# Kernel optimization log

Measured on AMD Instinct MI355X. Metric: run time of the kernel, lower is better.

## Reference

```python
"""One inference step (DEPTH layers) of a hybrid decoder with parallel head groups.

Each layer applies sandwich RMSNorm around two sub-layers.
1. Token mixing. A single combined input projection feeds two head groups, and their outputs are concatenated into one output projection.
   - Group A: gated DeltaNet with a causal short conv on q/k/v, per-head decay, chunked exact form and gated RMSNorm output.
   - Group B: sliding-window (128) GQA with learned per-head sinks, T5 relative bias (32 buckets, table shared by all layers) and always-visible meta-token keys, computed in banded 128-query blocks.
2. Gated MLP whose gate branch passes through a causal depthwise conv (width 3) before SiLU.

16 learned meta tokens are prepended to each prompt and dropped from y_prompt.

Inputs:
  x_prompt (BATCH, SEQ, D_MODEL)
  x_sample (DEC_BATCH, DEC_SEQ, D_MODEL)
  cache_swa_meta_kv   (DEPTH, DEC_BATCH, N_META, 2, SWA_KV_HEADS, HEAD_DIM)   k/v rows of meta tokens
  cache_swa_window_kv (DEPTH, DEC_BATCH, WINDOW, 2, SWA_KV_HEADS, HEAD_DIM)   k/v rows of positions PAST_LEN-WINDOW..PAST_LEN-1
  state_gdn_conv      (DEPTH, DEC_BATCH, GDN_CONV-1, 3*GDN_WIDTH)           last raw q/k/v projection rows
  state_gdn           (DEPTH, DEC_BATCH, GDN_HEADS, HEAD_DIM, HEAD_DIM)     delta-rule state S[k_dim, v_dim]
  state_ffn_conv      (DEPTH, DEC_BATCH, FFN_CONV-1, D_FF)                  last gate up-projection rows
  followed by the weights.

Returns the tuple
  (y_prompt (BATCH,SEQ,D), y_sample (DEC_BATCH,DEC_SEQ,D),
   p_meta_kv (DEPTH,BATCH,N_META,2,KVH,HD), p_window_kv (DEPTH,BATCH,WINDOW,2,KVH,HD),
   p_gdn_conv (DEPTH,BATCH,GDN_CONV-1,3*GDN_WIDTH), p_gdn_state (DEPTH,BATCH,GDN_HEADS,HD,HD),
   p_ffn_conv (DEPTH,BATCH,FFN_CONV-1,D_FF),
   s_window_kv (DEPTH,DEC_BATCH,WINDOW,2,KVH,HD), s_gdn_conv (DEPTH,DEC_BATCH,GDN_CONV-1,3*GDN_WIDTH),
   s_gdn_state (DEPTH,DEC_BATCH,GDN_HEADS,HD,HD), s_ffn_conv (DEPTH,DEC_BATCH,FFN_CONV-1,D_FF)).
"""
import math
import jax, jax.numpy as jnp
from jax import lax

D_MODEL = 2048
BATCH = 1
SEQ = 16384
DEPTH = 1
DEC_BATCH = 128
DEC_SEQ = 8
PAST_LEN = 16384

HEAD_DIM = 128
MIX_WIDTH = D_MODEL
GDN_HEADS = (MIX_WIDTH // 2) // HEAD_DIM
GDN_WIDTH = GDN_HEADS * HEAD_DIM
SWA_HEADS = (MIX_WIDTH - GDN_WIDTH) // HEAD_DIM
SWA_WIDTH = SWA_HEADS * HEAD_DIM
SWA_KV_HEADS = 2
SWA_GROUP = SWA_HEADS // SWA_KV_HEADS
WINDOW = 128
BLOCK = 128
GDN_CONV = 4
GDN_CHUNK = 64
N_META = 16
N_BUCKETS = 32
MAX_DISTANCE = 128
FFN_CONV = 3
D_FF = 11 * D_MODEL // 4
EPS = 1e-6
GDN_QKV_DIM = 3 * GDN_WIDTH
PROJ_SIZES = (GDN_QKV_DIM, GDN_WIDTH, GDN_HEADS, GDN_HEADS, SWA_WIDTH, SWA_KV_HEADS * HEAD_DIM, SWA_KV_HEADS * HEAD_DIM)
PROJ_DIM = sum(PROJ_SIZES)
PROJ_SPLITS = [sum(PROJ_SIZES[:i + 1]) for i in range(len(PROJ_SIZES) - 1)]


def rmsnorm(x, w):
    x32 = x.astype(jnp.float32)
    y = x32 * lax.rsqrt(jnp.mean(x32 * x32, -1, keepdims=True) + EPS)
    return (y * w.astype(jnp.float32)).astype(x.dtype)


def l2norm(x):
    return x * lax.rsqrt(jnp.sum(x * x, -1, keepdims=True) + EPS)


def causal_dwconv(x, hist, w):
    """x [B,T,C], hist [B,W-1,C] preceding rows, w [W,C]; out[t] = sum_i w[i] * xe[t+i]."""
    width, t_len = w.shape[0], x.shape[1]
    xe = jnp.concatenate([hist.astype(x.dtype), x], axis=1)
    return sum(xe[:, i:i + t_len] * w[i].astype(x.dtype) for i in range(width))


def gdn_prepare(qkv, b, a, a_log, dt_bias):
    bsz, t_len, _ = qkv.shape
    q, k, v = jnp.split(qkv.astype(jnp.float32), 3, axis=-1)
    q = l2norm(q.reshape(bsz, t_len, GDN_HEADS, HEAD_DIM)) * HEAD_DIM ** -0.5
    k = l2norm(k.reshape(bsz, t_len, GDN_HEADS, HEAD_DIM))
    v = v.reshape(bsz, t_len, GDN_HEADS, HEAD_DIM)
    beta = jax.nn.sigmoid(b.astype(jnp.float32))
    g = -jnp.exp(a_log.astype(jnp.float32)) * jax.nn.softplus(a.astype(jnp.float32) + dt_bias.astype(jnp.float32))
    return q, k, v, g, beta


def gdn_chunked(q, k, v, g, beta, s0, chunk):
    """Exact chunked gated delta rule. q,k [B,T,H,dk], v [B,T,H,dv], g,beta [B,T,H]; s0 [B,H,dk,dv].
    Per token: S_t = e^{g_t} S_{t-1} + beta_t k_t (v_t - k_t^T e^{g_t} S_{t-1})^T, o_t = q_t S_t."""
    bsz, t_len, n_h, _ = q.shape
    dv = v.shape[-1]
    n = t_len // chunk

    def blocks(t):
        t = jnp.moveaxis(t, 2, 1)
        return t.reshape(bsz, n_h, n, chunk, *t.shape[3:])

    q, k, v, g, beta = (blocks(t) for t in (q, k, v, g, beta))
    gc = jnp.cumsum(g, axis=-1)
    pos = jnp.arange(chunk)
    causal = pos[:, None] >= pos[None, :]
    strict = pos[:, None] > pos[None, :]
    decay = jnp.exp(jnp.where(causal, gc[..., :, None] - gc[..., None, :], -jnp.inf))
    kb = k * beta[..., None]
    lower = jnp.where(strict, jnp.einsum('bhncd,bhnsd->bhncs', kb, k) * decay, 0.0)
    rhs = jnp.concatenate([v * beta[..., None], kb * jnp.exp(gc)[..., None]], axis=-1)
    sol = lax.linalg.triangular_solve(jnp.eye(chunk, dtype=jnp.float32) + lower, rhs, left_side=True, lower=True)
    u, w = sol[..., :dv], sol[..., dv:]
    qk = jnp.einsum('bhncd,bhnsd->bhncs', q, k) * decay
    qg = q * jnp.exp(gc)[..., None]
    kd = k * jnp.exp(gc[..., -1:] - gc)[..., None]
    gl = jnp.exp(gc[..., -1])

    def step(s, xs):
        u_c, w_c, qk_c, qg_c, kd_c, gl_c = xs
        v_new = u_c - jnp.einsum('bhcd,bhde->bhce', w_c, s)
        o_c = jnp.einsum('bhcd,bhde->bhce', qg_c, s) + jnp.einsum('bhcs,bhse->bhce', qk_c, v_new)
        s = s * gl_c[..., None, None] + jnp.einsum('bhcd,bhce->bhde', kd_c, v_new)
        return s, o_c

    xs = tuple(jnp.moveaxis(t, 2, 0) for t in (u, w, qk, qg, kd, gl))
    s_fin, o = lax.scan(step, s0.astype(jnp.float32), xs)
    o = jnp.moveaxis(o, 0, 2).reshape(bsz, n_h, t_len, dv)
    return jnp.moveaxis(o, 1, 2), s_fin


def gated_rmsnorm(o, z, w):
    bsz, t_len = o.shape[:2]
    zz = z.astype(jnp.float32).reshape(bsz, t_len, GDN_HEADS, HEAD_DIM)
    y = o * lax.rsqrt(jnp.mean(o * o, -1, keepdims=True) + EPS) * w.astype(jnp.float32) * jax.nn.silu(zz)
    return y.reshape(bsz, t_len, GDN_WIDTH)


def t5_bucket(dist):
    """Causal T5 bucket of distance q_pos - k_pos (>= 0): 16 exact, 16 log-spaced up to MAX_DISTANCE."""
    n = jnp.maximum(dist, 0)
    exact = N_BUCKETS // 2
    large = exact + (jnp.log(jnp.maximum(n, 1).astype(jnp.float32) / exact)
                     / math.log(MAX_DISTANCE / exact) * (N_BUCKETS - exact)).astype(jnp.int32)
    return jnp.where(n < exact, n, jnp.minimum(large, N_BUCKETS - 1))


def swa_attend(q, k, v, qpos, kpos, is_meta, rel_table, sinks):
    """q [B,N,Q,H,d]; k,v [B,N,S,KVH,d]; qpos [N,Q]; kpos [N,S]; is_meta [S]. Returns [B,N,Q,H*d] f32."""
    bsz, nblk, nq, n_h, d = q.shape
    ns = k.shape[2]
    qg = q.astype(jnp.float32).reshape(bsz, nblk, nq, SWA_KV_HEADS, SWA_GROUP, d)
    s = jnp.einsum('bnqkgd,bnskd->bnkgqs', qg, k.astype(jnp.float32)) * d ** -0.5
    dist = qpos[:, :, None] - kpos[:, None, :]
    valid = (dist >= 0) & (is_meta[None, None, :] | ((dist < WINDOW) & (kpos[:, None, :] >= N_META)))
    bias = rel_table.astype(jnp.float32)[t5_bucket(dist)]
    bias = bias.reshape(nblk, nq, ns, SWA_KV_HEADS, SWA_GROUP).transpose(0, 3, 4, 1, 2)
    s = jnp.where(valid[:, None, None], s + bias, -jnp.inf)
    sink = sinks.astype(jnp.float32).reshape(SWA_KV_HEADS, SWA_GROUP)[None, None, :, :, None, None]
    m = jnp.maximum(jnp.max(s, -1, keepdims=True), sink)
    p = jnp.exp(s - m)
    p = p / (jnp.sum(p, -1, keepdims=True) + jnp.exp(sink - m))
    o = jnp.einsum('bnkgqs,bnskd->bnqkgd', p, v.astype(jnp.float32))
    return o.reshape(bsz, nblk, nq, n_h * d)


def swa_prompt(q, k, v, rel_table, sinks):
    """Banded 128-query blocks over the full prompt (meta + tokens); keys = meta rows + previous and current block."""
    bsz, seq_len, n_h, d = q.shape
    nb = -(-seq_len // BLOCK)
    lp = nb * BLOCK
    qb = jnp.pad(q, ((0, 0), (0, lp - seq_len), (0, 0), (0, 0))).reshape(bsz, nb, BLOCK, n_h, d)

    def with_meta(t):
        tp = jnp.pad(t, ((0, 0), (BLOCK, lp - seq_len), (0, 0), (0, 0))).reshape(bsz, nb + 1, BLOCK, SWA_KV_HEADS, d)
        band = jnp.concatenate([tp[:, :-1], tp[:, 1:]], axis=2)
        meta = jnp.broadcast_to(t[:, None, :N_META], (bsz, nb, N_META, SWA_KV_HEADS, d))
        return jnp.concatenate([meta, band], axis=2)

    qpos = jnp.arange(lp).reshape(nb, BLOCK)
    band_pos = (jnp.arange(nb)[:, None] - 1) * BLOCK + jnp.arange(2 * BLOCK)[None, :]
    kpos = jnp.concatenate([jnp.broadcast_to(jnp.arange(N_META)[None, :], (nb, N_META)), band_pos], axis=1)
    is_meta = jnp.arange(N_META + 2 * BLOCK) < N_META
    o = swa_attend(qb, with_meta(k), with_meta(v), qpos, kpos, is_meta, rel_table, sinks)
    o = o.reshape(bsz, lp, n_h * d)[:, :seq_len]
    new_meta = jnp.stack([k[:, :N_META], v[:, :N_META]], axis=2)
    new_window = jnp.stack([k[:, seq_len - WINDOW:], v[:, seq_len - WINDOW:]], axis=2)
    return o, (new_meta, new_window)


def swa_sample(q, k, v, meta_kv, window_kv, rel_table, sinks):
    """New tokens at PAST_LEN.. attend to meta rows, the window buffer and themselves."""
    t_len = q.shape[1]
    kv_new = jnp.stack([k, v], axis=2)
    kv_all = jnp.concatenate([meta_kv.astype(kv_new.dtype), window_kv.astype(kv_new.dtype), kv_new], axis=1)
    qpos = (PAST_LEN + jnp.arange(t_len))[None, :]
    kpos = jnp.concatenate([jnp.arange(N_META), PAST_LEN - WINDOW + jnp.arange(WINDOW), PAST_LEN + jnp.arange(t_len)])[None, :]
    is_meta = jnp.arange(N_META + WINDOW + t_len) < N_META
    o = swa_attend(q[:, None], kv_all[:, None, :, 0], kv_all[:, None, :, 1], qpos, kpos, is_meta, rel_table, sinks)
    new_window = jnp.concatenate([window_kv.astype(kv_new.dtype), kv_new], axis=1)[:, -WINDOW:]
    return o[:, 0], (new_window,)


def layer(h, gdn_hist, gdn_s0, ffn_hist, swa_cache, segments, lw, rel_table):
    (w_in, gdn_conv_w, a_log, dt_bias, gdn_norm_w, sinks, w_out,
     n_mix_pre, n_mix_post, n_ffn_pre, n_ffn_post, w_gate, w_up, ffn_conv_w, w_down) = lw
    bsz, t_len, _ = h.shape
    xn = rmsnorm(h, n_mix_pre)
    qkv_raw, z, b, a, sq, sk, sv = jnp.split(xn @ w_in, PROJ_SPLITS, axis=-1)
    qkv = jax.nn.silu(causal_dwconv(qkv_raw, gdn_hist, gdn_conv_w))
    q, k, v, g, beta = gdn_prepare(qkv, b, a, a_log, dt_bias)
    s = gdn_s0
    outs = []
    start = 0
    for length, chunk in segments:
        sl = slice(start, start + length)
        o_seg, s = gdn_chunked(q[:, sl], k[:, sl], v[:, sl], g[:, sl], beta[:, sl], s, chunk)
        outs.append(o_seg)
        start += length
    gdn_out = gated_rmsnorm(jnp.concatenate(outs, axis=1), z, gdn_norm_w).astype(h.dtype)
    new_gdn_conv = jnp.concatenate([gdn_hist.astype(qkv_raw.dtype), qkv_raw], axis=1)[:, -(GDN_CONV - 1):]
    sq = sq.reshape(bsz, t_len, SWA_HEADS, HEAD_DIM)
    sk = sk.reshape(bsz, t_len, SWA_KV_HEADS, HEAD_DIM)
    sv = sv.reshape(bsz, t_len, SWA_KV_HEADS, HEAD_DIM)
    if swa_cache is None:
        swa_out, swa_new = swa_prompt(sq, sk, sv, rel_table, sinks)
    else:
        swa_out, swa_new = swa_sample(sq, sk, sv, swa_cache[0], swa_cache[1], rel_table, sinks)
    mix = jnp.concatenate([gdn_out, swa_out.astype(h.dtype)], axis=-1) @ w_out
    h = h + rmsnorm(mix, n_mix_post)
    xn = rmsnorm(h, n_ffn_pre)
    gate_raw = xn @ w_gate
    gate = causal_dwconv(gate_raw, ffn_hist, ffn_conv_w)
    y = (jax.nn.silu(gate) * (xn @ w_up)) @ w_down
    h = h + rmsnorm(y, n_ffn_post)
    new_ffn_conv = jnp.concatenate([ffn_hist.astype(gate_raw.dtype), gate_raw], axis=1)[:, -(FFN_CONV - 1):]
    return h, swa_new, new_gdn_conv, s.astype(gdn_s0.dtype), new_ffn_conv


def setup_inputs(seed: int = 0) -> dict:
    key = jax.random.key(seed)
    ks = jax.random.split(key, 24)
    f32 = jnp.float32
    nrm = lambda k_, shape, scale=1.0: jax.random.normal(k_, shape, f32) * scale
    dt = jnp.exp(jax.random.uniform(ks[11], (DEPTH, GDN_HEADS), f32, math.log(1e-3), math.log(1e-1)))
    return {
        'x_prompt': nrm(ks[0], (BATCH, SEQ, D_MODEL)),
        'x_sample': nrm(ks[1], (DEC_BATCH, DEC_SEQ, D_MODEL)),
        'cache_swa_meta_kv': nrm(ks[2], (DEPTH, DEC_BATCH, N_META, 2, SWA_KV_HEADS, HEAD_DIM)),
        'cache_swa_window_kv': nrm(ks[3], (DEPTH, DEC_BATCH, WINDOW, 2, SWA_KV_HEADS, HEAD_DIM)),
        'state_gdn_conv': nrm(ks[4], (DEPTH, DEC_BATCH, GDN_CONV - 1, GDN_QKV_DIM)),
        'state_gdn': nrm(ks[5], (DEPTH, DEC_BATCH, GDN_HEADS, HEAD_DIM, HEAD_DIM), HEAD_DIM ** -0.5),
        'state_ffn_conv': nrm(ks[6], (DEPTH, DEC_BATCH, FFN_CONV - 1, D_FF)),
        'meta_tokens': nrm(ks[7], (N_META, D_MODEL)),
        'rel_bias_table': nrm(ks[8], (N_BUCKETS, SWA_HEADS), 0.5),
        'w_in': nrm(ks[9], (DEPTH, D_MODEL, PROJ_DIM), D_MODEL ** -0.5),
        'gdn_conv_w': nrm(ks[10], (DEPTH, GDN_CONV, GDN_QKV_DIM), GDN_CONV ** -0.5),
        'gdn_a_log': jnp.log(jax.random.uniform(ks[12], (DEPTH, GDN_HEADS), f32, 1.0, 16.0)),
        'gdn_dt_bias': dt + jnp.log(-jnp.expm1(-dt)),
        'gdn_norm_w': 1.0 + nrm(ks[13], (DEPTH, HEAD_DIM), 0.01),
        'swa_sinks': nrm(ks[14], (DEPTH, SWA_HEADS)),
        'w_out': nrm(ks[15], (DEPTH, MIX_WIDTH, D_MODEL), MIX_WIDTH ** -0.5),
        'norm_mix_pre': 1.0 + nrm(ks[16], (DEPTH, D_MODEL), 0.01),
        'norm_mix_post': 1.0 + nrm(ks[17], (DEPTH, D_MODEL), 0.01),
        'norm_ffn_pre': 1.0 + nrm(ks[18], (DEPTH, D_MODEL), 0.01),
        'norm_ffn_post': 1.0 + nrm(ks[19], (DEPTH, D_MODEL), 0.01),
        'ffn_w_gate': nrm(ks[20], (DEPTH, D_MODEL, D_FF), D_MODEL ** -0.5),
        'ffn_w_up': nrm(ks[21], (DEPTH, D_MODEL, D_FF), D_MODEL ** -0.5),
        'ffn_conv_w': nrm(ks[22], (DEPTH, FFN_CONV, D_FF), FFN_CONV ** -0.5),
        'ffn_w_down': nrm(ks[23], (DEPTH, D_FF, D_MODEL), D_FF ** -0.5),
    }


def reference(x_prompt, x_sample, cache_swa_meta_kv, cache_swa_window_kv, state_gdn_conv, state_gdn, state_ffn_conv,
              meta_tokens, rel_bias_table, w_in, gdn_conv_w, gdn_a_log, gdn_dt_bias, gdn_norm_w, swa_sinks, w_out,
              norm_mix_pre, norm_mix_post, norm_ffn_pre, norm_ffn_post, ffn_w_gate, ffn_w_up, ffn_conv_w, ffn_w_down):
    bsz = x_prompt.shape[0]
    hp = jnp.concatenate([jnp.broadcast_to(meta_tokens.astype(x_prompt.dtype)[None], (bsz, N_META, D_MODEL)), x_prompt], axis=1)
    hs = x_sample
    prompt_segments = ((N_META, N_META), (x_prompt.shape[1], GDN_CHUNK))
    sample_segments = ((x_sample.shape[1], x_sample.shape[1]),)
    p_states, s_states = [], []
    for l in range(DEPTH):
        lw = (w_in[l], gdn_conv_w[l], gdn_a_log[l], gdn_dt_bias[l], gdn_norm_w[l], swa_sinks[l], w_out[l],
              norm_mix_pre[l], norm_mix_post[l], norm_ffn_pre[l], norm_ffn_post[l],
              ffn_w_gate[l], ffn_w_up[l], ffn_conv_w[l], ffn_w_down[l])
        hp, p_swa, p_gc, p_gs, p_fc = layer(
            hp, jnp.zeros((bsz, GDN_CONV - 1, GDN_QKV_DIM), hp.dtype),
            jnp.zeros((bsz, GDN_HEADS, HEAD_DIM, HEAD_DIM), hp.dtype),
            jnp.zeros((bsz, FFN_CONV - 1, D_FF), hp.dtype), None, prompt_segments, lw, rel_bias_table)
        hs, s_swa, s_gc, s_gs, s_fc = layer(
            hs, state_gdn_conv[l], state_gdn[l], state_ffn_conv[l],
            (cache_swa_meta_kv[l], cache_swa_window_kv[l]), sample_segments, lw, rel_bias_table)
        p_states.append((p_swa[0], p_swa[1], p_gc, p_gs, p_fc))
        s_states.append((s_swa[0], s_gc, s_gs, s_fc))
    p_meta_kv, p_window_kv, p_gdn_conv, p_gdn_state, p_ffn_conv = [jnp.stack(t) for t in zip(*p_states)]
    s_window_kv, s_gdn_conv, s_gdn_state, s_ffn_conv = [jnp.stack(t) for t in zip(*s_states)]
    y_prompt = hp[:, N_META:]
    return (y_prompt, hs, p_meta_kv, p_window_kv, p_gdn_conv, p_gdn_state, p_ffn_conv,
            s_window_kv, s_gdn_conv, s_gdn_state, s_ffn_conv)
```

## Files before the change

kernel.hip:

```cpp
#include <hip/hip_runtime.h>
#include <cstdio>
#include <cstdint>

namespace pg8 {
#define PG8_LAS __attribute__((address_space(3)))
typedef unsigned short bf16_t;
typedef short bf16x8 __attribute__((ext_vector_type(8)));
typedef float f32x4 __attribute__((ext_vector_type(4)));
typedef unsigned u32x4 __attribute__((ext_vector_type(4)));
constexpr int BM = 256, BK = 64, HALF = 128, HTB = HALF * BK * 2  , STAGE_BYTES = 8 * HTB, NXCD = 8, WGM = 4;

__host__ __device__ __forceinline__ int lds_byte(int r, int c) { const int st = (r >> 4) * 2 + (c >> 5), rr = r & 15, cc = c & 31, ob = rr * 64 + cc * 2; return st * 1024 + (ob ^ (((ob >> 9) & 1) << 5)); }
__host__ __device__ __forceinline__ void stage_rc(int b, int& R, int& C) { const int st = b / 1024, sb = b % 1024, swz = sb ^ (((sb >> 9) & 1) << 5); R = (st >> 1) * 16 + swz / 64; C = (st & 1) * 32 + (swz % 64) / 2; }
__host__ __device__ __forceinline__ int perm32(int rho) { const int n = rho >> 4, i = rho & 15; return 8 * (i >> 2) + 4 * n + (i & 3); }

struct Unit { int pm, pn, kt0, nk, sp; };
struct Gemm { const bf16_t* A; const bf16_t* Bt; int nM, nN, K; };

struct StaticOrder {
    int nM, nN, nwg, G, c, ktiles, nMt, nsp;
    __host__ __device__ void init(int nM_, int nN_, int G_, int c_, int ktiles_, int nMt_ = 0, int nsp_ = 1) { nM = nM_; nN = nN_; nwg = nM * nN; G = G_; c = c_; ktiles = ktiles_; nMt = nMt_; nsp = nsp_; }
    __host__ __device__ __forceinline__ bool next(int i, Unit& u) const {
        const long L = (long)i * G + c;
        const bool tail = L >= nwg;
        const int Lt = (int)(L - nwg), nt_ = nMt * nN;
        if (tail && Lt >= nt_ * nsp) return false;
        int wgid = tail ? 0 : (int)L; { const int q = nwg / NXCD, r = nwg % NXCD, xcd = wgid % NXCD, off = wgid / NXCD; wgid = (xcd < r ? xcd * (q + 1) : r * (q + 1) + (xcd - r) * q) + off; }
        const int nig = WGM * nN, gid = wgid / nig, fm = gid * WGM, gsz = (nM - fm) < WGM ? (nM - fm) : WGM;
        const int sp = tail ? Lt / (nt_ > 0 ? nt_ : 1) : -1, w = tail ? Lt % (nt_ > 0 ? nt_ : 1) : 0;
        const int prs = ktiles / 2, qs = prs / nsp, rs = prs % nsp, spc = sp < 0 ? 0 : sp;
        const int nks = 2 * (qs + (spc < rs ? 1 : 0)), kts = 2 * (spc * qs + (spc < rs ? spc : rs));
        Unit r_;
        r_.pm = tail ? nM + w / nN : fm + ((wgid % nig) % gsz);
        r_.pn = tail ? w % nN : (wgid % nig) / gsz;
        r_.kt0 = tail ? kts : 0; r_.nk = tail ? nks : ktiles; r_.sp = sp;
        u = r_; return true;
    }
};

struct AMapStd {
    static constexpr int HSTEP_ROWS = 128;
    static __host__ __device__ __forceinline__ int row_in_half(int R) { return R; }
    static __host__ __device__ __forceinline__ long base_row(int pm) { return (long)pm * 256; }
};

__device__ __forceinline__ unsigned cvt_pk_bf16(float lo, float hi) { unsigned r; asm volatile("v_cvt_pk_bf16_f32 %0, %1, %2" : "=v"(r) : "v"(lo), "v"(hi)); return r; }

template <class Epi, class AM, bool ALIGN_EPI = true>
__device__ __forceinline__ void gemm_phase(PG8_LAS unsigned char* lds, const Gemm g, const StaticOrder& S, const Epi& E) {
    const int tid = threadIdx.x, wid = __builtin_amdgcn_readfirstlane(tid >> 6), lane = tid & 63, wr = wid >> 2, wc = wid & 3, fr = lane & 15, fq = lane >> 4;
    const int K = g.K;
    unsigned voffA[2], voffB[2];
#pragma unroll
    for (int i = 0; i < 2; ++i) { int R, C; stage_rc(tid * 16 + i * 8192, R, C); const int Rb = Epi::PERM ? ((R & ~31) + perm32(R & 31)) : R;
        voffA[i] = (unsigned)(AM::row_in_half(R) * K + C) * 2u; voffB[i] = (unsigned)(Rb * K + C) * 2u; }
    const size_t kstep = (size_t)(BK * 2);
    const size_t hstepB = (size_t)HALF * K * 2;
    const size_t hstepA = (size_t)AM::HSTEP_ROWS * K * 2;
    const size_t tstepB = 2 * hstepB;
    const size_t rowb = (size_t)K * 2;
    const unsigned ldsw = (unsigned)wid * 1024u;
    const int aoff = lds_byte(wr * 64 + fr, fq * 8), boff = lds_byte(wc * 32 + fr, fq * 8);
#define PG8_SA(b, h) (((b) * 2 + (h)) * HTB)
#define PG8_SB(b, h) ((4 + (b) * 2 + (h)) * HTB)
#define PG8_STAGE(bufoff, gbase, voff) do { _Pragma("unroll") for (int _i = 0; _i < 2; ++_i) \
        __builtin_amdgcn_global_load_lds((const unsigned*)((const char*)(gbase) + (voff)[_i]), (PG8_LAS unsigned*)(lds + (bufoff) + ldsw + _i * 8192), 16, 0, 0); } while (0)
#define PG8_LDA(dst, b, h) do { _Pragma("unroll") for (int m = 0; m < 4; ++m) _Pragma("unroll") for (int k = 0; k < 2; ++k) dst[m][k] = *(const PG8_LAS bf16x8*)(lds + PG8_SA(b, h) + aoff + m * 2048 + k * 1024); } while (0)
#define PG8_LDB(dst, b, h) do { _Pragma("unroll") for (int n = 0; n < 2; ++n) _Pragma("unroll") for (int k = 0; k < 2; ++k) dst[n][k] = *(const PG8_LAS bf16x8*)(lds + PG8_SB(b, h) + boff + n * 2048 + k * 1024); } while (0)
#define PG8_MMA(ai, bj, At, Bt) do { __builtin_amdgcn_s_setprio(1); _Pragma("unroll") for (int m = 0; m < 4; ++m) _Pragma("unroll") for (int n = 0; n < 2; ++n) _Pragma("unroll") for (int k = 0; k < 2; ++k) \
        acc[ai][bj][m][n] = __builtin_amdgcn_mfma_f32_16x16x32_bf16(Bt[n][k], At[m][k], acc[ai][bj][m][n], 0, 0, 0); __builtin_amdgcn_s_setprio(0); } while (0)
#define PG8_WAIT_V(n) asm volatile("s_waitcnt vmcnt(" #n ")" ::: "memory")
#define PG8_WAIT_L(n) asm volatile("s_waitcnt lgkmcnt(" #n ")" ::: "memory")
#define PG8_BAR __builtin_amdgcn_s_barrier()
#define PG8_SCHED __builtin_amdgcn_sched_barrier(0)
    Unit cur, nxt; int ui = 0;
    if (!S.next(0, cur)) return;
    f32x4 acc[2][2][4][2];
#pragma unroll
    for (int a = 0; a < 2; ++a)
#pragma unroll
        for (int b = 0; b < 2; ++b)
#pragma unroll
            for (int m = 0; m < 4; ++m)
#pragma unroll
                for (int n = 0; n < 2; ++n) acc[a][b][m][n] = (f32x4){0.f, 0.f, 0.f, 0.f};
    bf16x8 At[4][2], B0[2][2], B1[2][2];
    const char* cA = (const char*)g.A + (size_t)AM::base_row(cur.pm) * rowb + (size_t)cur.kt0 * kstep; const char* cB = (const char*)g.Bt + (size_t)cur.pn * tstepB + (size_t)cur.kt0 * kstep;
    PG8_STAGE(PG8_SB(0, 0), cB, voffB); PG8_STAGE(PG8_SB(0, 1), cB + hstepB, voffB); PG8_STAGE(PG8_SA(0, 0), cA, voffA); PG8_STAGE(PG8_SA(0, 1), cA + hstepA, voffA);
    if (wr == 1) PG8_BAR;
    PG8_WAIT_V(2); PG8_BAR;
    PG8_STAGE(PG8_SB(1, 0), cB + kstep, voffB); PG8_STAGE(PG8_SA(1, 0), cA + kstep, voffA); PG8_STAGE(PG8_SB(1, 1), cB + hstepB + kstep, voffB);
    PG8_WAIT_V(6); PG8_BAR;
    for (;;) {
        const bool has_next = S.next(ui + 1, nxt);
        const char* nA = has_next ? (const char*)g.A + (size_t)AM::base_row(nxt.pm) * rowb + (size_t)nxt.kt0 * kstep : cA; const char* nB = has_next ? (const char*)g.Bt + (size_t)nxt.pn * tstepB + (size_t)nxt.kt0 * kstep : cB;
        const int nt = cur.nk;
        for (int t = 0; t < nt; t += 2) {
            const bool last = (t == nt - 2);
            const char* a1 = cA + (size_t)(t + 1) * kstep;
            const char* a2 = last ? nA : cA + (size_t)(t + 2) * kstep; const char* b2 = last ? nB : cB + (size_t)(t + 2) * kstep;
            const char* a3 = a2 + kstep; const char* b3 = b2 + kstep;
            PG8_LDB(B0, 0, 0); PG8_LDB(B1, 0, 1); PG8_SCHED; PG8_LDA(At, 0, 0); PG8_STAGE(PG8_SA(1, 1), a1 + hstepA, voffA);
            PG8_WAIT_V(8); PG8_WAIT_L(0); PG8_BAR; PG8_MMA(0, 0, At, B0); PG8_MMA(0, 1, At, B1); PG8_BAR; PG8_SCHED;
            PG8_LDA(At, 0, 1); PG8_STAGE(PG8_SB(0, 0), b2, voffB); PG8_STAGE(PG8_SB(0, 1), b2 + hstepB, voffB); PG8_STAGE(PG8_SA(0, 0), a2, voffA);
            PG8_WAIT_V(8); PG8_WAIT_L(0); PG8_BAR; PG8_MMA(1, 0, At, B0); PG8_MMA(1, 1, At, B1); PG8_BAR; PG8_SCHED;
            PG8_LDB(B0, 1, 0); PG8_LDB(B1, 1, 1); PG8_SCHED; PG8_LDA(At, 1, 0); PG8_STAGE(PG8_SA(0, 1), a2 + hstepA, voffA);
            PG8_WAIT_V(8); PG8_WAIT_L(0); PG8_BAR; PG8_MMA(0, 0, At, B0); PG8_MMA(0, 1, At, B1); PG8_BAR; PG8_SCHED;
            PG8_LDA(At, 1, 1); PG8_STAGE(PG8_SB(1, 0), b3, voffB); PG8_STAGE(PG8_SB(1, 1), b3 + hstepB, voffB); PG8_STAGE(PG8_SA(1, 0), a3, voffA);
            PG8_WAIT_V(8); PG8_WAIT_L(0); PG8_BAR; PG8_MMA(1, 0, At, B0); PG8_MMA(1, 1, At, B1); PG8_BAR; PG8_SCHED;
        }
        if constexpr (ALIGN_EPI) { if (wr == 0) PG8_BAR; }
        E(acc, cur, wr, wc, fr, fq);
        if (!has_next) break;
#pragma unroll
        for (int a = 0; a < 2; ++a)
#pragma unroll
            for (int b = 0; b < 2; ++b)
#pragma unroll
                for (int m = 0; m < 4; ++m)
#pragma unroll
                    for (int n = 0; n < 2; ++n) acc[a][b][m][n] = (f32x4){0.f, 0.f, 0.f, 0.f};
        cur = nxt; cA = nA; cB = nB; ++ui;
        if constexpr (ALIGN_EPI) { if (wr == 1) PG8_BAR; }
    }
    PG8_WAIT_V(0);
    if constexpr (!ALIGN_EPI) { if (wr == 0) PG8_BAR; }
    PG8_BAR;
#undef PG8_SA
#undef PG8_SB
#undef PG8_STAGE
#undef PG8_LDA
#undef PG8_LDB
#undef PG8_MMA
#undef PG8_WAIT_V
#undef PG8_WAIT_L
#undef PG8_BAR
#undef PG8_SCHED
}
}

constexpr int NWAVES = 8, NTHR = 512;
constexpr int DM = 2048, NMETA = 16, SEQ = 16384, NPOS = NMETA + SEQ  , DBATCH = 128, DSEQ = 8, NSAMP = DBATCH * DSEQ;
constexpr int ROW_S = 16448;
constexpr int MPAD = 17664;
constexpr int HD = 128, NH = 8, KVH = 2, GW = 1024, QKVD = 3072, DFF = 5632, NCH = 257, CH = 64;
constexpr int PAST = 16384, WIN = 128;
constexpr float EPS = 1e-6f;
constexpr int NPROJ = 5632, SQKV_LD = 1536;

constexpr size_t O_YP = 0, O_YS = O_YP + (size_t)SEQ * DM, O_PMETA = O_YS + (size_t)NSAMP * DM, O_PWIN = O_PMETA + 16 * 2 * 2 * 128, O_PGC = O_PWIN + 128 * 2 * 2 * 128,
                 O_PGS = O_PGC + 3 * QKVD, O_PFC = O_PGS + (size_t)NH * HD * HD, O_SWIN = O_PFC + 2 * DFF, O_SGC = O_SWIN + (size_t)DBATCH * 128 * 512, O_SGS = O_SGC + (size_t)DBATCH * 3 * QKVD,
                 O_SFC = O_SGS + (size_t)DBATCH * NH * HD * HD, O_END = O_SFC + (size_t)DBATCH * 2 * DFF;

constexpr size_t MiB = 1u << 20;
constexpr size_t WS_CTL = 0, CTL_ZERO_BYTES = 64 * 1024;
constexpr size_t WS_BA = 1 * MiB;
constexpr size_t WS_GL = 3 * MiB;
constexpr size_t WS_WIN = 4 * MiB;
constexpr size_t WS_WBA = 27 * MiB;
constexpr size_t WS_WOUT = 28 * MiB;
constexpr size_t WS_XN = 36 * MiB;
constexpr size_t WS_VT = 106 * MiB;
constexpr int VT_LD = 16512;
constexpr size_t WS_QKV = 116 * MiB;
constexpr size_t WS_Z = 220 * MiB;
constexpr size_t WS_SQKV = 255 * MiB;
constexpr size_t WS_SCANIN = 307 * MiB;
constexpr size_t SCANIN_ITEM = 73728, SI_W = 0, SI_KD = 16384, SI_U = 32768, SI_QG = 49152, SI_QK = 65536;
constexpr size_t WS_SCANOUT = WS_QKV;
constexpr size_t SCANOUT_ITEM = 49152;
constexpr size_t WS_WGU = 452 * MiB;
constexpr size_t WS_WDOWN = 4 * MiB;
constexpr size_t WS_MIXOUT = 116 * MiB;
constexpr size_t WS_ACT = 255 * MiB;
constexpr size_t WS_PART = 186 * MiB;
constexpr int TAIL_ROW0 = 16384, TAIL_ROWS = 1280, NSPLIT = 4;
constexpr size_t WS_END = 496 * MiB;
static_assert(WS_WIN + (size_t)NPROJ * DM * 2 <= WS_WBA && WS_WOUT + (size_t)DM * DM * 2 <= WS_XN && WS_XN + (size_t)MPAD * DM * 2 <= WS_VT, "ws map 1");
static_assert(WS_VT + (size_t)2 * 128 * VT_LD * 2 <= WS_QKV && WS_QKV + (size_t)MPAD * QKVD * 2 <= WS_Z && WS_Z + (size_t)MPAD * 1024 * 2 <= WS_SQKV, "ws map 2");
static_assert(WS_SQKV + (size_t)MPAD * SQKV_LD * 2 <= WS_SCANIN && WS_SCANIN + (size_t)NH * NCH * SCANIN_ITEM <= WS_WGU, "ws map 3");
static_assert(WS_SCANOUT + (size_t)NH * NCH * SCANOUT_ITEM <= WS_Z, "ws map 4");
static_assert(WS_WGU + (size_t)2 * DFF * DM * 2 <= WS_END && WS_WDOWN + (size_t)DM * DFF * 2 <= WS_WBA && WS_MIXOUT + (size_t)MPAD * DM * 2 <= WS_Z && WS_ACT + (size_t)MPAD * DFF * 2 <= WS_WGU && WS_END <= 512 * MiB, "ws map 5");
constexpr int CW_BAR = 1024;

constexpr int RING_BYTES = 131072;
constexpr int MISC_OFF = 147456 - 256;
constexpr int XCH_OFF = RING_BYTES;
constexpr int LDS_BYTES = 147456;

#define GAS __attribute__((address_space(1)))
#define LAS __attribute__((address_space(3)))
typedef unsigned short bf16;
typedef unsigned v4u __attribute__((ext_vector_type(4)));
typedef unsigned v2u __attribute__((ext_vector_type(2)));
typedef float f32x4 __attribute__((ext_vector_type(4)));
typedef float f32x16 __attribute__((ext_vector_type(16)));
typedef short bf16x8 __attribute__((ext_vector_type(8)));
typedef GAS unsigned gu32;
#define RLX_AGENT __ATOMIC_RELAXED, __HIP_MEMORY_SCOPE_AGENT
#define DI __device__ __forceinline__
typedef float f32x2_ __attribute__((ext_vector_type(2)));
typedef __bf16 bf16x2_ __attribute__((ext_vector_type(2)));
DI unsigned pk2(float lo, float hi) { const f32x2_ v = {lo, hi}; return __builtin_bit_cast(unsigned, __builtin_convertvector(v, bf16x2_)); }
DI unsigned f2bf(float f) { return pk2(f, 0.f) & 0xffffu; }
DI float bf2f(unsigned short b) { return __builtin_bit_cast(float, (unsigned)b << 16); }
DI float bflo(unsigned w) { return __builtin_bit_cast(float, w << 16); }
DI float bfhi(unsigned w) { return __builtin_bit_cast(float, w & 0xffff0000u); }
#define LDS_SYNC() do { asm volatile("s_waitcnt lgkmcnt(0)" ::: "memory"); __builtin_amdgcn_s_barrier(); asm volatile("" ::: "memory"); } while (0)
DI float wave_sum(float v) {
#pragma unroll
    for (int o = 1; o < 64; o <<= 1) v += __shfl_xor(v, o);
    return v;
}
DI float sigmoidf_(float x) { return __builtin_amdgcn_rcpf(1.f + __expf(-x)); }
DI float siluf_(float x) { return x * __builtin_amdgcn_rcpf(1.f + __expf(-x)); }
DI float softplusf_(float x) { return x > 20.f ? x : log1pf(__expf(x)); }
DI f32x4 mfma16(bf16x8 a, bf16x8 b, f32x4 c) { return __builtin_amdgcn_mfma_f32_16x16x32_bf16(a, b, c, 0, 0, 0); }
DI f32x16 mfma32(bf16x8 a, bf16x8 b, f32x16 c) { return __builtin_amdgcn_mfma_f32_32x32x16_bf16(a, b, c, 0, 0, 0); }
DI bf16x8 pack8(float a0, float a1, float a2, float a3, float a4, float a5, float a6, float a7) {
    v4u p; p.x = pk2(a0, a1); p.y = pk2(a2, a3); p.z = pk2(a4, a5); p.w = pk2(a6, a7); return __builtin_bit_cast(bf16x8, p);
}

#define XB_TMO      128
#define XB_XCNT(j)  (256  + 64 * (j))
#define XB_XSUB(j)  (1280 + 64 * (j))
#define XB_XGEN(j)  (2304 + 64 * (j))
#define XB_TOP      3328
#define XB_TOPGEN   3392
#define XCD_BAR_WORDS 3456
#define XB_SPIN_CAP (1u << 18)
DI unsigned xb_ld(unsigned* p)              { return __hip_atomic_load(p, __ATOMIC_RELAXED, __HIP_MEMORY_SCOPE_AGENT); }
DI unsigned xb_add(unsigned* p, unsigned v) { return __hip_atomic_fetch_add(p, v, __ATOMIC_RELAXED, __HIP_MEMORY_SCOPE_AGENT); }
DI unsigned xb_xcc_id() { return (unsigned)__builtin_amdgcn_s_getreg((3 << 11) | 20) & 0xFu; }
#define XB_SPIN(cond, bar) do { unsigned _sp = 0; while (cond) { __builtin_amdgcn_s_sleep(1); \
    if ((++_sp & 255u) == 0u) { if (xb_ld(&(bar)[XB_TMO])) break; if (_sp > XB_SPIN_CAP) { atomicAdd(&(bar)[XB_TMO], 1u); break; } } } } while (0)
struct XcdBarrier { unsigned* bar; unsigned x; volatile LAS unsigned* st; };
DI XcdBarrier xcd_barrier_post(unsigned* bar, volatile LAS unsigned* st) {
    XcdBarrier b; b.bar = bar; b.x = xb_xcc_id(); b.st = st;
    if (threadIdx.x == 0) (void)xb_add(&bar[XB_XCNT(b.x)], 1u);
    return b;
}
DI void xcd_barrier_complete(unsigned* bar, unsigned x, unsigned& nloc, unsigned& nx) {
    const unsigned G = gridDim.x * gridDim.y * gridDim.z;
    unsigned sum, cnt, mine, sp = 0u;
    for (;;) {
        sum = 0u; cnt = 0u; mine = 0u;
#pragma unroll
        for (unsigned j = 0; j < 16; ++j) { const unsigned c = xb_ld(&bar[XB_XCNT(j)]); sum += c; cnt += (c > 0u) ? 1u : 0u; mine = (j == x) ? c : mine; }
        if (sum == G) break;
        __builtin_amdgcn_s_sleep(1);
        if ((++sp & 255u) == 0u) { if (xb_ld(&bar[XB_TMO])) break; if (sp > XB_SPIN_CAP) { atomicAdd(&bar[XB_TMO], 1u); break; } }
    }
    nloc = mine > 0u ? mine : 1u; nx = cnt > 0u ? cnt : 1u;
}
DI void xcd_barrier(const XcdBarrier& b) {
    asm volatile("s_waitcnt vmcnt(0)" ::: "memory");
    __syncthreads();
    if (threadIdx.x == 0) {
        unsigned* bar = b.bar;
        __builtin_amdgcn_s_waitcnt(0);
        unsigned nloc = b.st[0], nx = b.st[1];
        if (nloc == 0u) { xcd_barrier_complete(bar, b.x, nloc, nx); b.st[0] = nloc; b.st[1] = nx; }
        const unsigned old = xb_add(&bar[XB_XSUB(b.x)], 1u);
        const unsigned gen = old / nloc;
        if (old + 1u == (gen + 1u) * nloc) {
            __builtin_amdgcn_fence(__ATOMIC_RELEASE, "agent");
            asm volatile("s_waitcnt vmcnt(0)" ::: "memory");
            const unsigned og = xb_add(&bar[XB_TOP], 1u);
            const unsigned tg = og / nx;
            if (og + 1u == (tg + 1u) * nx) xb_add(&bar[XB_TOPGEN], 1u);
            else XB_SPIN(xb_ld(&bar[XB_TOPGEN]) == tg, bar);
            __builtin_amdgcn_fence(__ATOMIC_ACQUIRE, "agent");
            xb_add(&bar[XB_XGEN(b.x)], 1u);
            asm volatile("s_waitcnt vmcnt(0)" ::: "memory");
        } else {
            XB_SPIN(xb_ld(&bar[XB_XGEN(b.x)]) == gen, bar);
            __builtin_amdgcn_fence(__ATOMIC_ACQUIRE, "agent");
            asm volatile("s_waitcnt vmcnt(0)" ::: "memory");
        }
    }
    __syncthreads();
}

struct Args { const float* in[24]; float* out; unsigned char* ws; int ph_lo, ph_hi, sub, pad; };
struct Frame {
    LAS unsigned char* lds;
    int tid, lane, wave, G, bid;
    const float* const* in;
};

DI void transpose_item(const float* W, int src_ld, int src_col0, int k0, bf16* WT, int dst_ld, int dst_row0, LAS float* scr, int lane) {
#pragma unroll 8
    for (int i = 0; i < 32; ++i) { const int kk = 2 * i + (lane >> 5); scr[kk * 33 + (lane & 31)] = W[(size_t)(k0 + kk) * src_ld + src_col0 + (lane & 31)]; }
    asm volatile("s_waitcnt lgkmcnt(0)" ::: "memory");
    const int c = lane & 7;
#pragma unroll
    for (int j = 0; j < 4; ++j) { const int n = (lane >> 3) + 8 * j; const LAS float* s = scr + (8 * c) * 33 + n;
        v4u o; o.x = pk2(s[0 * 33], s[1 * 33]); o.y = pk2(s[2 * 33], s[3 * 33]); o.z = pk2(s[4 * 33], s[5 * 33]); o.w = pk2(s[6 * 33], s[7 * 33]);
        *(GAS v4u*)(WT + (size_t)(dst_row0 + n) * dst_ld + k0 + 8 * c) = o; }
    asm volatile("s_waitcnt lgkmcnt(0)" ::: "memory");
}
DI void rms_row_to_bf16(const float* xrow, const f32x4 (&wv)[8], bf16* orow, int lane) {
    GAS unsigned long long* o8 = (GAS unsigned long long*)orow + lane;
    if (!xrow) {
#pragma unroll
        for (int j = 0; j < 8; ++j) o8[64 * j] = 0ull;
        return; }
    const GAS f32x4* xr = (const GAS f32x4*)xrow + lane;
    f32x4 v[8]; float s = 0.f;
#pragma unroll
    for (int j = 0; j < 8; ++j) { v[j] = xr[64 * j]; s += (v[j].x * v[j].x + v[j].y * v[j].y) + (v[j].z * v[j].z + v[j].w * v[j].w); }
    const float rstd = 1.f / sqrtf(wave_sum(s) * (1.f / DM) + EPS);
#pragma unroll
    for (int j = 0; j < 8; ++j) { const f32x4 ww = wv[j];
        o8[64 * j] = (unsigned long long)pk2(v[j].x * rstd * ww.x, v[j].y * rstd * ww.y) | ((unsigned long long)pk2(v[j].z * rstd * ww.z, v[j].w * rstd * ww.w) << 32); }
}
DI const float* x_row(const Args& a, int r) {
    if (r < NMETA) return a.in[7] + (size_t)r * DM;
    if (r < NPOS) return a.in[0] + (size_t)(r - NMETA) * DM;
    if (r < ROW_S) return nullptr;
    if (r < ROW_S + NSAMP) return a.in[1] + (size_t)(r - ROW_S) * DM;
    return nullptr;
}
DI void p0_prologue(const Args& a, LAS unsigned char* lds, int gw, int NGW, int lane, int wave) {
    LAS float* scr = (LAS float*)(lds + wave * 16384);
    bf16* WIN = (bf16*)(a.ws + WS_WIN); bf16* WOUT = (bf16*)(a.ws + WS_WOUT); bf16* WBA = (bf16*)(a.ws + WS_WBA); bf16* XN = (bf16*)(a.ws + WS_XN);
    constexpr int I_IN = 32 * (NPROJ / 32), I_OUT = 32 * (DM / 32);
    for (int it = gw; it < I_IN + I_OUT; it += NGW) {
        if (it < I_IN) { const int kb = it / (NPROJ / 32), nb = it % (NPROJ / 32); const int n0 = 32 * nb;
            transpose_item(a.in[9], 5648, n0 + (n0 >= 4096 ? 16 : 0), 64 * kb, WIN, DM, n0, scr, lane); }
        else { const int r = it - I_IN; const int kb = r / (DM / 32), nb = r % (DM / 32); transpose_item(a.in[15], DM, 32 * nb, 64 * kb, WOUT, DM, 32 * nb, scr, lane); }
    }
    for (int e = gw * 64 + lane; e < 16 * DM; e += NGW * 64) { const int n = e / DM, k = e % DM; WBA[e] = (bf16)f2bf(a.in[9][(size_t)k * 5648 + 4096 + n]); }
    f32x4 wv[8];
#pragma unroll
    for (int j = 0; j < 8; ++j) wv[j] = ((const GAS f32x4*)a.in[16])[lane + 64 * j];
    for (int m = gw; m < MPAD; m += NGW) rms_row_to_bf16(x_row(a, m), wv, XN + (size_t)m * DM, lane);
}
DI void p5_ffn_weights(const Args& a, LAS unsigned char* lds, int gw, int NGW, int lane, int wave, int part) {
    LAS float* scr = (LAS float*)(lds + wave * 16384);
    bf16* WGU = (bf16*)(a.ws + WS_WGU); bf16* WDOWN = (bf16*)(a.ws + WS_WDOWN);
    constexpr int I_GU = 32 * (2 * DFF / 32), I_DN = (DFF / 64) * (DM / 32);
    for (int it = (part ? I_GU : 0) + gw; it < (part ? I_GU + I_DN : I_GU); it += NGW) {
        if (it < I_GU) { const int kb = it / (2 * DFF / 32), nb = it % (2 * DFF / 32); const int u = nb >> 3, bi = nb & 7;
            const float* src = bi < 4 ? a.in[20] : a.in[21];
            transpose_item(src, DFF, 128 * u + 32 * (bi & 3), 64 * kb, WGU, DM, 32 * nb, scr, lane); }
        else { const int r = it - I_GU; const int kb = r / (DM / 32), nb = r % (DM / 32); transpose_item(a.in[23], DM, 32 * nb, 64 * kb, WDOWN, DFF, 32 * nb, scr, lane); }
    }
}
constexpr int BA_RS = 4112, BA_AS = 528, BA_AOFF = 16 * BA_RS, BA_ABUF = 64 * BA_AS, BA_RED = BA_AOFF + 2 * BA_ABUF;
DI void p1_ba(const Args& a, LAS unsigned char* lds, int bid, int G, int tid, int lane, int wave) {
    const bf16* XN = (const bf16*)(a.ws + WS_XN); const bf16* WBA = (const bf16*)(a.ws + WS_WBA); float* BA = (float*)(a.ws + WS_BA);
    for (int e = tid; e < 16 * 256; e += NTHR) *(LAS v4u*)(lds + (e >> 8) * BA_RS + (e & 255) * 16) = *(const GAS v4u*)(WBA + (size_t)(e >> 8) * DM + (e & 255) * 8);
    const int r = lane & 15, q = lane >> 4, rs = wave & 3, kh = wave >> 2;
    for (int it = bid; it < MPAD / 64; it += G) {
        const bf16* A0 = XN + (size_t)64 * it * DM;
        v4u st[4][4];
#pragma unroll
        for (int c = 0; c < 4; ++c)
#pragma unroll
            for (int j = 0; j < 4; ++j) { const int e = tid + 512 * j; st[c][j] = *(const GAS v4u*)(A0 + (size_t)(e >> 5) * DM + 256 * c + (e & 31) * 8); }
        f32x4 acc = {0.f, 0.f, 0.f, 0.f};
#pragma unroll
        for (int c = 0; c < 8; ++c) {
#pragma unroll
            for (int j = 0; j < 4; ++j) { const int e = tid + 512 * j; *(LAS v4u*)(lds + BA_AOFF + (c & 1) * BA_ABUF + (e >> 5) * BA_AS + (e & 31) * 16) = st[c & 3][j]; }
            if (c + 4 < 8) {
#pragma unroll
                for (int j = 0; j < 4; ++j) { const int e = tid + 512 * j; st[c & 3][j] = *(const GAS v4u*)(A0 + (size_t)(e >> 5) * DM + 256 * (c + 4) + (e & 31) * 8); }
            }
            LDS_SYNC();
            const LAS unsigned char* ab = lds + BA_AOFF + (c & 1) * BA_ABUF + (16 * rs + r) * BA_AS + 16 * q + 256 * kh;
            const LAS unsigned char* bb = lds + r * BA_RS + 512 * c + 16 * q + 256 * kh;
#pragma unroll
            for (int s = 0; s < 4; ++s) acc = mfma16(*(const LAS bf16x8*)(ab + 64 * s), *(const LAS bf16x8*)(bb + 64 * s), acc);
        }
        LDS_SYNC();
        LAS f32x4* red = (LAS f32x4*)(lds + BA_RED);
        if (kh == 1) red[rs * 64 + lane] = acc;
        LDS_SYNC();
        if (kh == 0) { acc += red[rs * 64 + lane];
#pragma unroll
            for (int i = 0; i < 4; ++i) BA[(size_t)(64 * it + 16 * rs + 4 * q + i) * 16 + r] = acc[i]; }
        LDS_SYNC();
    }
}

struct EpiProj {
    static constexpr bool PERM = true;
    bf16* qkv; bf16* z; bf16* sqkv;
    DI void operator()(const f32x4 (&acc)[2][2][4][2], const pg8::Unit& u, int wr, int wc, int fr, int fq) const {
        bf16* base; int ldc, colt;
        if (u.pn < 12) { base = qkv; ldc = QKVD; colt = u.pn * 256; } else if (u.pn < 16) { base = z; ldc = 1024; colt = (u.pn - 12) * 256; } else { base = sqkv; ldc = SQKV_LD; colt = (u.pn - 16) * 256; }
        const int row0 = u.pm * 256 + wr * 64 + fr, col0 = colt + wc * 32 + 8 * fq;
#pragma unroll
        for (int ai = 0; ai < 2; ++ai)
#pragma unroll
            for (int m = 0; m < 4; ++m) { bf16* rowp = base + (size_t)(row0 + ai * 128 + m * 16) * ldc + col0;
#pragma unroll
                for (int bj = 0; bj < 2; ++bj) { const f32x4 v0 = acc[ai][bj][m][0], v1 = acc[ai][bj][m][1];
                    v4u w; w.x = pg8::cvt_pk_bf16(v0[0], v0[1]); w.y = pg8::cvt_pk_bf16(v0[2], v0[3]); w.z = pg8::cvt_pk_bf16(v1[0], v1[1]); w.w = pg8::cvt_pk_bf16(v1[2], v1[3]);
                    *(v4u*)(rowp + bj * 128) = w; } }
    }
};
struct EpiSplit {
    static constexpr bool PERM = true;
    bf16* O; int ldc; float* P; int row0, prow;
    DI void operator()(const f32x4 (&acc)[2][2][4][2], const pg8::Unit& u, int wr, int wc, int fr, int fq) const {
        const int rowb = u.pm * 256 + wr * 64 + fr, col0 = u.pn * 256 + wc * 32 + 8 * fq;
#pragma unroll
        for (int ai = 0; ai < 2; ++ai)
#pragma unroll
            for (int m = 0; m < 4; ++m) { const int row = rowb + ai * 128 + m * 16;
#pragma unroll
                for (int bj = 0; bj < 2; ++bj) { const f32x4 v0 = acc[ai][bj][m][0], v1 = acc[ai][bj][m][1];
                    if (u.sp < 0) { v4u w; w.x = pg8::cvt_pk_bf16(v0[0], v0[1]); w.y = pg8::cvt_pk_bf16(v0[2], v0[3]); w.z = pg8::cvt_pk_bf16(v1[0], v1[1]); w.w = pg8::cvt_pk_bf16(v1[2], v1[3]);
                        *(v4u*)(O + (size_t)row * ldc + col0 + bj * 128) = w; }
                    else { float* pp = P + ((size_t)u.sp * prow + (row - row0)) * ldc + col0 + bj * 128; *(f32x4*)pp = v0; *(f32x4*)(pp + 4) = v1; } } }
    }
};
struct EpiPlain {
    static constexpr bool PERM = true;
    bf16* O; int ldc;
    DI void operator()(const f32x4 (&acc)[2][2][4][2], const pg8::Unit& u, int wr, int wc, int fr, int fq) const {
        const int row0 = u.pm * 256 + wr * 64 + fr, col0 = u.pn * 256 + wc * 32 + 8 * fq;
#pragma unroll
        for (int ai = 0; ai < 2; ++ai)
#pragma unroll
            for (int m = 0; m < 4; ++m) { bf16* rowp = O + (size_t)(row0 + ai * 128 + m * 16) * ldc + col0;
#pragma unroll
                for (int bj = 0; bj < 2; ++bj) { const f32x4 v0 = acc[ai][bj][m][0], v1 = acc[ai][bj][m][1];
                    v4u w; w.x = pg8::cvt_pk_bf16(v0[0], v0[1]); w.y = pg8::cvt_pk_bf16(v0[2], v0[3]); w.z = pg8::cvt_pk_bf16(v1[0], v1[1]); w.w = pg8::cvt_pk_bf16(v1[2], v1[3]);
                    *(v4u*)(rowp + bj * 128) = w; } }
    }
};

constexpr int FFN_PT = 65, FFN_NM = 69;
struct AMapFfn {
    static constexpr int HSTEP_ROWS = 4;
    static __host__ __device__ __forceinline__ int row_in_half(int R) { return 128 * ((R >> 6) & 1) + 8 * (R & 15) + ((R >> 4) & 3); }
    static __host__ __device__ __forceinline__ long base_row(int pm) { return pm < FFN_PT ? (long)(NMETA + 254 * pm - 2) : (long)(ROW_S + 256 * (pm - FFN_PT)); }
};
struct EpiFfn {
    static constexpr bool PERM = true;
    bf16* act; const float* cw; const float* hist; float* out; LAS float* xch;
    DI void operator()(const f32x4 (&acc)[2][2][4][2], const pg8::Unit& u, int wr, int wc, int fr, int fq) const {
        const bool samp = u.pm >= FFN_PT;
        const int rho = 16 * wr + fr, colb = 128 * u.pn + 32 * wc + 8 * fq;
        const long row0 = AMapFfn::base_row(u.pm) + 8 * rho;
        if (wr == 0 && fr == 15) {
#pragma unroll
            for (int n = 0; n < 2; ++n)
#pragma unroll
                for (int e = 0; e < 4; ++e) { xch[(wc * 2 + 0) * 32 + 8 * fq + 4 * n + e] = acc[1][0][2][n][e]; xch[(wc * 2 + 1) * 32 + 8 * fq + 4 * n + e] = acc[1][0][3][n][e]; }
        }
        asm volatile("s_waitcnt lgkmcnt(0)" ::: "memory"); __builtin_amdgcn_s_barrier(); asm volatile("" ::: "memory");
        unsigned res[8][4]; float aprev[8];
        const bool tailt = !samp && u.pm == FFN_PT - 1;
        const int sb_ = 32 * (u.pm - FFN_PT) + rho;
#pragma unroll
        for (int n = 0; n < 2; ++n) {
            const int col4 = colb + 4 * n;
            const f32x4 w0v = *(const f32x4*)(cw + col4), w1v = *(const f32x4*)(cw + DFF + col4), w2v = *(const f32x4*)(cw + 2 * DFF + col4);
            f32x4 h0v = {0.f, 0.f, 0.f, 0.f}, h1v = {0.f, 0.f, 0.f, 0.f};
            if (samp) { h0v = *(const f32x4*)(hist + (size_t)(sb_ * 2 + 0) * DFF + col4); h1v = *(const f32x4*)(hist + (size_t)(sb_ * 2 + 1) * DFF + col4); }
            f32x4 g6v, g7v;
#pragma unroll
            for (int e = 0; e < 4; ++e) {
                const int col = col4 + e;
                const float w0 = w0v[e], w1 = w1v[e], w2 = w2v[e];
                float g[8], up[8];
#pragma unroll
                for (int j = 0; j < 8; ++j) { g[j] = acc[j >> 2][0][j & 3][n][e]; up[j] = acc[j >> 2][1][j & 3][n][e]; }
                float pm1 = __shfl_up(g[7], 1), pm2 = __shfl_up(g[6], 1);
                if (samp) { pm2 = h0v[e]; pm1 = h1v[e]; }
                else if (fr == 0) { if (wr == 1) { pm2 = xch[(wc * 2 + 0) * 32 + 8 * fq + 4 * n + e]; pm1 = xch[(wc * 2 + 1) * 32 + 8 * fq + 4 * n + e]; } else { pm1 = 0.f; pm2 = 0.f; } }
#pragma unroll
                for (int j = 0; j < 8; ++j) {
                    const float gm1 = j >= 1 ? g[j - 1] : pm1, gm2 = j >= 2 ? g[j - 2] : (j == 1 ? pm1 : pm2);
                    const float c = w0 * gm2 + w1 * gm1 + w2 * g[j];
                    const float a = siluf_(c) * up[j];
                    if ((e & 1) == 0) aprev[j] = a; else res[j][2 * n + (e >> 1)] = pk2(aprev[j], a);
                }
                g6v[e] = g[6]; g7v[e] = g[7];
                if (tailt) {
#pragma unroll
                    for (int j = 0; j < 8; ++j) { const long r = row0 + j; if (r == NPOS - 2) out[O_PFC + col] = g[j]; if (r == NPOS - 1) out[O_PFC + DFF + col] = g[j]; }
                }
            }
            if (samp) { *(f32x4*)(out + O_SFC + (size_t)(sb_ * 2 + 0) * DFF + col4) = g6v; *(f32x4*)(out + O_SFC + (size_t)(sb_ * 2 + 1) * DFF + col4) = g7v; }
        }
#pragma unroll
        for (int j = 0; j < 8; ++j) {
            const long r = row0 + j; const bool ok = samp ? true : ((8 * rho + j >= 2) && r < NPOS);
            if (ok) { v4u w; w.x = res[j][0]; w.y = res[j][1]; w.z = res[j][2]; w.w = res[j][3]; *(v4u*)(act + (size_t)r * DFF + colb) = w; }
        }
    }
};

DI float sumsq8(const f32x4 (&v)[8]) { float s = 0.f;
#pragma unroll
    for (int j = 0; j < 8; ++j) s += (v[j].x * v[j].x + v[j].y * v[j].y) + (v[j].z * v[j].z + v[j].w * v[j].w);
    return s; }
DI f32x4 bf4(v2u w) { return (f32x4){bflo(w.x), bfhi(w.x), bflo(w.y), bfhi(w.y)}; }
struct Row6 { f32x4 x[8]; v2u m[8]; };
DI void row6_load(Row6& r, const Args& a, int m, int lane) {
    const GAS f32x4* xr = (const GAS f32x4*)x_row(a, m) + lane; const GAS v2u* mr = (const GAS v2u*)((const bf16*)(a.ws + WS_MIXOUT) + (size_t)m * DM) + lane;
#pragma unroll
    for (int j = 0; j < 8; ++j) { r.x[j] = xr[64 * j]; r.m[j] = mr[64 * j]; }
}
DI void row6_finish(const f32x4 (&mv)[8], const f32x4 (&xv)[8], const f32x4 (&wp)[8], const f32x4 (&wf)[8], bf16* xn2row, bf16* h1row, int lane) {
    const float rstd = __builtin_amdgcn_rsqf(wave_sum(sumsq8(mv)) * (1.f / DM) + EPS);
    f32x4 hv[8];
#pragma unroll
    for (int j = 0; j < 8; ++j) hv[j] = xv[j] + mv[j] * rstd * wp[j];
    const float rstd2 = __builtin_amdgcn_rsqf(wave_sum(sumsq8(hv)) * (1.f / DM) + EPS);
    GAS v2u* h8 = (GAS v2u*)h1row + lane;
#pragma unroll
    for (int j = 0; j < 8; ++j) h8[64 * j] = (v2u){pk2(hv[j].x, hv[j].y), pk2(hv[j].z, hv[j].w)};
    GAS unsigned long long* o8 = (GAS unsigned long long*)xn2row + lane;
#pragma unroll
    for (int j = 0; j < 8; ++j) { const f32x4 ww = wf[j];
        o8[64 * j] = (unsigned long long)pk2(hv[j].x * rstd2 * ww.x, hv[j].y * rstd2 * ww.y) | ((unsigned long long)pk2(hv[j].z * rstd2 * ww.z, hv[j].w * rstd2 * ww.w) << 32); }
}
DI void p6_rows(const Args& a, int gw, int NGW, int lane) {
    bf16* XN2 = (bf16*)(a.ws + WS_XN); bf16* MO = (bf16*)(a.ws + WS_MIXOUT);
    f32x4 wp[8], wf[8];
#pragma unroll
    for (int j = 0; j < 8; ++j) { wp[j] = ((const GAS f32x4*)a.in[17])[lane + 64 * j]; wf[j] = ((const GAS f32x4*)a.in[18])[lane + 64 * j]; }
    {
        Row6 A, B; int m = gw;
        if (m < TAIL_ROW0) row6_load(A, a, m, lane);
        for (; m < TAIL_ROW0; m += 2 * NGW) {
            const int m1 = m + NGW, m2 = m + 2 * NGW;
            if (m1 < TAIL_ROW0) row6_load(B, a, m1, lane);
            { f32x4 mv[8];
#pragma unroll
              for (int j = 0; j < 8; ++j) mv[j] = bf4(A.m[j]);
              row6_finish(mv, A.x, wp, wf, XN2 + (size_t)m * DM, MO + (size_t)m * DM, lane); }
            if (m1 >= TAIL_ROW0) break;
            if (m2 < TAIL_ROW0) row6_load(A, a, m2, lane);
            { f32x4 mv[8];
#pragma unroll
              for (int j = 0; j < 8; ++j) mv[j] = bf4(B.m[j]);
              row6_finish(mv, B.x, wp, wf, XN2 + (size_t)m1 * DM, MO + (size_t)m1 * DM, lane); }
        }
    }
    for (int m = TAIL_ROW0 + gw; m < MPAD; m += NGW) {
        const float* xrow = x_row(a, m);
        if (!xrow) { GAS unsigned long long* o8 = (GAS unsigned long long*)(XN2 + (size_t)m * DM) + lane;
#pragma unroll
            for (int j = 0; j < 8; ++j) o8[64 * j] = 0ull;
            continue; }
        const GAS f32x4* xr = (const GAS f32x4*)xrow + lane;
        const GAS f32x4* pr = (const GAS f32x4*)((const float*)(a.ws + WS_PART) + (size_t)(m - TAIL_ROW0) * DM) + lane;
        f32x4 mv[8], xv[8];
#pragma unroll
        for (int j = 0; j < 8; ++j) { xv[j] = xr[64 * j]; mv[j] = pr[64 * j]; }
#pragma unroll 1
        for (int sp = 1; sp < NSPLIT; ++sp) {
#pragma unroll
            for (int j = 0; j < 8; ++j) mv[j] += pr[(size_t)sp * TAIL_ROWS * (DM / 4) + 64 * j]; }
        row6_finish(mv, xv, wp, wf, XN2 + (size_t)m * DM, MO + (size_t)m * DM, lane);
    }
}
struct Row9 { v2u h[8], y[8]; };
DI void row9_load(Row9& r, const Args& a, int i, int lane) {
    const GAS v2u* hr = (const GAS v2u*)((const bf16*)(a.ws + WS_MIXOUT) + (size_t)(NMETA + i) * DM) + lane; const GAS v2u* yr = (const GAS v2u*)((const bf16*)(a.ws + WS_XN) + (size_t)(NMETA + i) * DM) + lane;
#pragma unroll
    for (int j = 0; j < 8; ++j) { r.h[j] = hr[64 * j]; r.y[j] = yr[64 * j]; }
}
DI void row9_finish(const v2u (&hp)[8], const f32x4 (&yv)[8], const f32x4 (&wq)[8], float* orow, int lane) {
    const float rstd2 = __builtin_amdgcn_rsqf(wave_sum(sumsq8(yv)) * (1.f / DM) + EPS);
    GAS f32x4* o4 = (GAS f32x4*)orow + lane;
#pragma unroll
    for (int j = 0; j < 8; ++j) o4[64 * j] = bf4(hp[j]) + yv[j] * rstd2 * wq[j];
}
DI void p9_rows(const Args& a, LAS unsigned char* lds, int tid, int gw, int NGW, int lane) {
    f32x4 wq[8];
#pragma unroll
    for (int j = 0; j < 8; ++j) wq[j] = ((const GAS f32x4*)a.in[19])[lane + 64 * j];
    constexpr int NMAIN = TAIL_ROW0 - NMETA;
    {
        Row9 A, B; int i = gw;
        if (i < NMAIN) row9_load(A, a, i, lane);
        for (; i < NMAIN; i += 2 * NGW) {
            const int i1 = i + NGW, i2 = i + 2 * NGW;
            if (i1 < NMAIN) row9_load(B, a, i1, lane);
            { f32x4 yv[8];
#pragma unroll
              for (int j = 0; j < 8; ++j) yv[j] = bf4(A.y[j]);
              row9_finish(A.h, yv, wq, a.out + O_YP + (size_t)i * DM, lane); }
            if (i1 >= NMAIN) break;
            if (i2 < NMAIN) row9_load(A, a, i2, lane);
            { f32x4 yv[8];
#pragma unroll
              for (int j = 0; j < 8; ++j) yv[j] = bf4(B.y[j]);
              row9_finish(B.h, yv, wq, a.out + O_YP + (size_t)i1 * DM, lane); }
        }
    }
    const bf16* MO = (const bf16*)(a.ws + WS_MIXOUT);
    for (int i = NMAIN + gw; i < SEQ + NSAMP; i += NGW) {
        const int m = i < SEQ ? NMETA + i : ROW_S + (i - SEQ);
        float* orow = i < SEQ ? a.out + O_YP + (size_t)i * DM : a.out + O_YS + (size_t)(i - SEQ) * DM;
        const GAS v2u* hr = (const GAS v2u*)(MO + (size_t)m * DM) + lane;
        const GAS f32x4* pr = (const GAS f32x4*)((const float*)(a.ws + WS_PART) + (size_t)(m - TAIL_ROW0) * DM) + lane;
        v2u hp[8]; f32x4 yv[8];
#pragma unroll
        for (int j = 0; j < 8; ++j) { hp[j] = hr[64 * j]; yv[j] = pr[64 * j]; }
#pragma unroll 1
        for (int sp = 1; sp < NSPLIT; ++sp) {
#pragma unroll
            for (int j = 0; j < 8; ++j) yv[j] += pr[(size_t)sp * TAIL_ROWS * (DM / 4) + 64 * j]; }
        row9_finish(hp, yv, wq, orow, lane);
    }
}

constexpr int L_KN = 0, L_QN = 17408, L_KB = 34816, L_VBT = 52224, L_KBGT = 70656, L_KDT = 89088, L_AM = 107520, L_TL = 124928, L_GC = 134144, L_RED = 134656  ;
constexpr int RS = 136;
constexpr int TS = 72;
constexpr int AS = 68;
constexpr int RAWS = 392;
DI int perm64(int t) { return (t & 32) + 8 * ((t >> 2) & 3) + 4 * ((t >> 4) & 1) + (t & 3); }
DI float wave_incl_scan(float v, int lane) {
#pragma unroll
    for (int o = 1; o < 64; o <<= 1) { const float n = __shfl_up(v, o); if (lane >= o) v += n; }
    return v;
}
struct PrepIn { v4u rv[7]; float wv[3]; float bb, aa; };
DI void prep_fetch(PrepIn& p, const Args& a, int item, int tid, int lane) {
    const int h = item / NCH, c = item % NCH, r0 = CH * c;
    const bf16* QKV = (const bf16*)(a.ws + WS_QKV); const float* BA = (const float*)(a.ws + WS_BA);
    const int cc = tid % 48, rb = tid / 48;
    const bf16* gsrc = QKV + (long)(r0 - 3 + rb) * QKVD + (cc >> 4) * GW + h * HD + (cc & 15) * 8;
#pragma unroll
    for (int i = 0; i < 7; ++i) { p.rv[i] = (v4u){0u, 0u, 0u, 0u};
        if (tid < 480 && rb + 10 * i < 67 && r0 - 3 + rb + 10 * i >= 0) p.rv[i] = *(const GAS v4u*)(gsrc + (long)(10 * i) * QKVD); }
#pragma unroll
    for (int i = 0; i < 3; ++i) { const int e = tid + 512 * i, tap = e / 384, ch = e % 384; p.wv[i] = a.in[10][(size_t)tap * QKVD + (ch >> 7) * GW + h * HD + (ch & 127)]; }
    const int row = r0 + lane; p.bb = 0.f; p.aa = 0.f;
    if (row < NPOS) { p.bb = BA[(size_t)row * 16 + h]; p.aa = BA[(size_t)row * 16 + 8 + h]; }
}
DI void gdn_prep_item(const Args& a, LAS unsigned char* lds, int item, int next_item, PrepIn& pin, int tid_in, int lane_in, int wave) {
    int tid = tid_in, lane = lane_in; asm volatile("" : "+v"(tid), "+v"(lane));
    const int h = item / NCH, c = item % NCH, r0 = CH * c;
    const bf16* QKV = (const bf16*)(a.ws + WS_QKV); const float* BA = (const float*)(a.ws + WS_BA);
    const bool dry = (a.sub & 512) != 0; const int stop = (a.sub >> 10) & 15;
    unsigned char* si = dry ? a.ws + 500 * MiB + (size_t)(item % 256) * SCANIN_ITEM : a.ws + WS_SCANIN + (size_t)item * SCANIN_ITEM;
    LAS bf16* KN = (LAS bf16*)(lds + L_KN); LAS bf16* QN = (LAS bf16*)(lds + L_QN); LAS bf16* KB = (LAS bf16*)(lds + L_KB);
    LAS bf16* VBT = (LAS bf16*)(lds + L_VBT); LAS bf16* KBGT = (LAS bf16*)(lds + L_KBGT); LAS bf16* KDT = (LAS bf16*)(lds + L_KDT);
    LAS float* AM = (LAS float*)(lds + L_AM); LAS bf16* TL = (LAS bf16*)(lds + L_TL); LAS float* GC = (LAS float*)(lds + L_GC); LAS float* RED = (LAS float*)(lds + L_RED);
    const int t = lane, row = r0 + t; const bool valid = row < NPOS;
    float beta = 0.f, g = 0.f;
    if (valid) { beta = sigmoidf_(pin.bb); g = -__expf(a.in[11][h]) * softplusf_(pin.aa + a.in[12][h]); }
    const float gc = wave_incl_scan(g, lane);
    const float gcl = __shfl(gc, 63);
    if (wave == 0) { GC[t] = gc; if (lane == 0 && !dry) ((float*)(a.ws + WS_GL))[item] = __expf(gcl); }
    {
        LAS bf16* RAW = (LAS bf16*)lds; LAS float* WCV = (LAS float*)(lds + L_AM);
        const int cc = tid % 48, rb = tid / 48;
#pragma unroll
        for (int i = 0; i < 7; ++i) { if (tid < 480 && rb + 10 * i < 67) *(LAS v4u*)(RAW + (rb + 10 * i) * RAWS + cc * 8) = pin.rv[i]; }
#pragma unroll
        for (int i = 0; i < 3; ++i) WCV[tid + 512 * i] = pin.wv[i];
    }
    if (next_item >= 0) prep_fetch(pin, a, next_item, tid, lane);
    LDS_SYNC();
    if (dry && stop == 1) return;
    float qv[16], kv[16], vv[16];
    {
        const LAS bf16* RAW = (const LAS bf16*)lds; const LAS float* WCV = (const LAS float*)(lds + L_AM);
        const int d0 = 16 * wave;
#pragma unroll
        for (int part = 0; part < 3; ++part) {
            float acc[16];
#pragma unroll
            for (int j = 0; j < 16; ++j) acc[j] = 0.f;
#pragma unroll 2
            for (int i = 0; i < 4; ++i) {
                const v4u x0 = *(const LAS v4u*)(RAW + (t + i) * RAWS + part * 128 + d0), x1 = *(const LAS v4u*)(RAW + (t + i) * RAWS + part * 128 + d0 + 8);
                const LAS f32x4* w4 = (const LAS f32x4*)(WCV + i * 384 + part * 128 + d0);
                const f32x4 wa = w4[0], wb = w4[1], wc = w4[2], wd = w4[3];
                const float w[16] = {wa[0], wa[1], wa[2], wa[3], wb[0], wb[1], wb[2], wb[3], wc[0], wc[1], wc[2], wc[3], wd[0], wd[1], wd[2], wd[3]};
                const unsigned xs[8] = {x0.x, x0.y, x0.z, x0.w, x1.x, x1.y, x1.z, x1.w};
#pragma unroll
                for (int j = 0; j < 8; ++j) { acc[2 * j] += w[2 * j] * bflo(xs[j]); acc[2 * j + 1] += w[2 * j + 1] * bfhi(xs[j]); }
            }
#pragma unroll
            for (int j = 0; j < 16; ++j) { const float s = siluf_(acc[j]); if (part == 0) qv[j] = s; else if (part == 1) kv[j] = s; else vv[j] = s; }
        }
        float sq = 0.f, sk = 0.f;
#pragma unroll
        for (int j = 0; j < 16; ++j) { sq += qv[j] * qv[j]; sk += kv[j] * kv[j]; }
        RED[wave * 64 + t] = sq; RED[512 + wave * 64 + t] = sk;
    }
    LDS_SYNC();
    if (dry && stop == 2) return;
    {
        float sq = 0.f, sk = 0.f;
#pragma unroll
        for (int w = 0; w < 8; ++w) { sq += RED[w * 64 + t]; sk += RED[512 + w * 64 + t]; }
        const float rq = 1.f / sqrtf(sq + EPS) * 0.08838834764831845f, rk = 1.f / sqrtf(sk + EPS);
        const float eg = __expf(gc), ekd = __expf(gcl - gc);
        const int d0 = 16 * wave, pt = perm64(t);
        unsigned wq[8], wk[8], wb[8];
#pragma unroll
        for (int j = 0; j < 8; ++j) { const float k0 = kv[2 * j] * rk, k1 = kv[2 * j + 1] * rk;
            wq[j] = pk2(qv[2 * j] * rq, qv[2 * j + 1] * rq); wk[j] = pk2(k0, k1); wb[j] = pk2(k0 * beta, k1 * beta); }
        *(LAS v4u*)(QN + t * RS + d0) = (v4u){wq[0], wq[1], wq[2], wq[3]}; *(LAS v4u*)(QN + t * RS + d0 + 8) = (v4u){wq[4], wq[5], wq[6], wq[7]};
        *(LAS v4u*)(KN + t * RS + d0) = (v4u){wk[0], wk[1], wk[2], wk[3]}; *(LAS v4u*)(KN + t * RS + d0 + 8) = (v4u){wk[4], wk[5], wk[6], wk[7]};
        *(LAS v4u*)(KB + t * RS + d0) = (v4u){wb[0], wb[1], wb[2], wb[3]}; *(LAS v4u*)(KB + t * RS + d0 + 8) = (v4u){wb[4], wb[5], wb[6], wb[7]};
#pragma unroll
        for (int j = 0; j < 16; ++j) { const float kn = kv[j] * rk;
            VBT[(d0 + j) * TS + t] = (bf16)f2bf(vv[j] * beta); KBGT[(d0 + j) * TS + t] = (bf16)f2bf(kn * beta * eg); KDT[(d0 + j) * TS + pt] = (bf16)f2bf(kn * ekd); }
    }
    LDS_SYNC();
    if (dry && stop == 3) return;
    const int r = lane & 15, q = lane >> 4;
    {
        int tmt[3], tnt[3]; bool isl[3]; f32x4 acc[3]; bf16x8 af[3][4], bfr[3][4];
#pragma unroll
        for (int k = 0; k < 3; ++k) {
            const int idx = (wave + 8 * k < 20) ? wave + 8 * k : wave; isl[k] = idx < 10;
            int a_ = 0, b_ = isl[k] ? idx : idx - 10; while (b_ >= a_ + 1) { b_ -= a_ + 1; ++a_; }
            tmt[k] = isl[k] ? a_ : b_; tnt[k] = isl[k] ? b_ : a_;
            const LAS bf16* pa = (isl[k] ? KB : KN) + (16 * tmt[k] + r) * RS + 8 * q; const LAS bf16* pb = (isl[k] ? KN : QN) + (16 * tnt[k] + r) * RS + 8 * q;
#pragma unroll
            for (int s = 0; s < 4; ++s) { af[k][s] = *(const LAS bf16x8*)(pa + 32 * s); bfr[k][s] = *(const LAS bf16x8*)(pb + 32 * s); }
            acc[k] = (f32x4){0.f, 0.f, 0.f, 0.f};
        }
#pragma unroll
        for (int s = 0; s < 4; ++s)
#pragma unroll
            for (int k = 0; k < 3; ++k) acc[k] = mfma16(af[k][s], bfr[k][s], acc[k]);
#pragma unroll
        for (int k = 0; k < 3; ++k) {
            if (k == 2 && wave >= 4) break;
            const int cn = 16 * tnt[k] + r; const float gn = GC[cn];
            if (isl[k]) {
#pragma unroll
                for (int e = 0; e < 4; ++e) { const int i = 16 * tmt[k] + 4 * q + e; AM[i * AS + cn] = i > cn ? acc[k][e] * __expf(GC[i] - gn) : 0.f; }
            } else {
                float o[4];
#pragma unroll
                for (int e = 0; e < 4; ++e) { const int ck = 16 * tmt[k] + 4 * q + e; o[e] = cn >= ck ? acc[k][e] * __expf(gn - GC[ck]) : 0.f; }
                *(GAS v2u*)((bf16*)(si + SI_QK) + cn * 64 + 32 * (tmt[k] >> 1) + 8 * q + 4 * (tmt[k] & 1)) = (v2u){pk2(o[0], o[1]), pk2(o[2], o[3])};
            }
        }
        if (wave >= 4) {
            v2u lo[4], hi[4]; float eg[4];
#pragma unroll
            for (int k = 0; k < 4; ++k) { const int e = tid - 256 + 256 * k, cq = e >> 4, s = (e >> 2) & 3, qq = e & 3;
                lo[k] = *(const LAS v2u*)(QN + cq * RS + 32 * s + 4 * qq); hi[k] = *(const LAS v2u*)(QN + cq * RS + 32 * s + 16 + 4 * qq); eg[k] = GC[cq]; }
#pragma unroll
            for (int k = 0; k < 4; ++k) { const int e = tid - 256 + 256 * k, cq = e >> 4, s = (e >> 2) & 3, qq = e & 3; const float g_ = __expf(eg[k]);
                v4u o; o.x = pk2(bflo(lo[k].x) * g_, bfhi(lo[k].x) * g_); o.y = pk2(bflo(lo[k].y) * g_, bfhi(lo[k].y) * g_); o.z = pk2(bflo(hi[k].x) * g_, bfhi(hi[k].x) * g_); o.w = pk2(bflo(hi[k].y) * g_, bfhi(hi[k].y) * g_);
                *(GAS v4u*)((bf16*)(si + SI_QG) + cq * 128 + 32 * s + 8 * qq) = o; }
            for (int z = wave - 4; z < 6; z += 4) {
                const int mt = z == 0 ? 1 : (z < 3 ? 2 : 3), nt = z == 0 ? 0 : (z < 3 ? z - 1 : z - 3);
                *(GAS v2u*)((bf16*)(si + SI_QK) + (16 * nt + r) * 64 + 32 * (mt >> 1) + 8 * q + 4 * (mt & 1)) = (v2u){0u, 0u};
            }
        }
    }
    LDS_SYNC();
    if (dry && stop == 4) return;
    LAS float* TF = (LAS float*)(lds + L_KN); LAS float* XF = (LAS float*)(lds + L_KB);
    if (wave < 3) {
        const int e = wave * 64 + lane, n = e & 15, p = (e >> 4) - 4;
        const bool diag = e < 64, act = e < 160;
        const int bi = diag ? (e >> 4) : (p == 0 ? 1 : (p < 3 ? 2 : 3)), bk = diag ? bi : (p == 0 ? 0 : (p < 3 ? p - 1 : p - 3));
        if (act) {
            const LAS float* arow = AM + (16 * bi) * AS + 16 * bi; const LAS float* rhs = AM + (16 * bi) * AS + 16 * bk + n;
            LAS float* dst = (diag ? TF : XF) + (16 * bi) * AS + 16 * bk + n;
            float rv[16];
#pragma unroll
            for (int i = 0; i < 16; ++i) rv[i] = diag ? (i == n ? 1.f : 0.f) : -rhs[i * AS];
            float t[16];
#pragma unroll
            for (int i = 0; i < 16; ++i) t[i] = 0.f;
#pragma unroll
            for (int i = 0; i < 16; ++i) {
                float a0 = rv[i], a1 = 0.f, a2 = 0.f, a3 = 0.f;
#pragma unroll
                for (int jc = 0; jc < (i + 3) / 4; ++jc) { const f32x4 av = *(const LAS f32x4*)(arow + i * AS + 4 * jc);
                    a0 -= av[0] * t[4 * jc]; a1 -= av[1] * t[4 * jc + 1]; a2 -= av[2] * t[4 * jc + 2]; a3 -= av[3] * t[4 * jc + 3]; }
                t[i] = (a0 + a1) + (a2 + a3);
                dst[i * AS] = t[i];
                if (diag) TL[(16 * bi + i) * TS + 16 * bi + n] = (bf16)f2bf(t[i]);
            }
        }
    } else {
        v4u kd[4];
#pragma unroll
        for (int k = 0; k < 4; ++k) { const int e = tid - 192 + 320 * k, ec = e < 1024 ? e : 1023; kd[k] = *(const LAS v4u*)(KDT + (ec >> 3) * TS + 8 * (ec & 7)); }
#pragma unroll
        for (int k = 0; k < 4; ++k) { const int e = tid - 192 + 320 * k; if (e < 1024) *(GAS v4u*)((bf16*)(si + SI_KD) + (e >> 3) * 64 + 8 * (e & 7)) = kd[k]; }
    }
    LDS_SYNC();
    if (dry && stop == 5) return;
#pragma unroll
    for (int d = 1; d < 4; ++d) {
        const int nbk = 4 - d;
        for (int e = tid; e < 256 * nbk; e += NTHR) {
            const int b_ = e >> 8, m_ = (e >> 4) & 15, n_ = e & 15, i_ = d + b_, j_ = b_; float x0 = 0.f, x1 = 0.f;
            const LAS float* br = XF + (16 * i_ + m_) * AS + 16 * j_; const LAS float* tc = TF + (16 * j_) * AS + 16 * j_ + n_;
#pragma unroll
            for (int kk = 0; kk < 16 * d; kk += 4) { const f32x4 bv = *(const LAS f32x4*)(br + kk);
                x0 += bv[0] * tc[kk * AS] + bv[1] * tc[(kk + 1) * AS]; x1 += bv[2] * tc[(kk + 2) * AS] + bv[3] * tc[(kk + 3) * AS]; }
            const float x = x0 + x1;
            TF[(16 * i_ + m_) * AS + 16 * j_ + n_] = x; TL[(16 * i_ + m_) * TS + 16 * j_ + n_] = (bf16)f2bf(x);
        }
        LDS_SYNC();
    }
    if (dry && stop == 6) return;
    {
        const int ntw = wave & 3, m0 = 4 * (wave >> 2);
        bf16x8 tl[4][2], vb[2], kb[4][2], tb[2];
#pragma unroll
        for (int s = 0; s < 2; ++s) {
            vb[s] = *(const LAS bf16x8*)(VBT + (16 * wave + r) * TS + 32 * s + 8 * q); tb[s] = *(const LAS bf16x8*)(TL + (16 * ntw + r) * TS + 32 * s + 8 * q);
#pragma unroll
            for (int m = 0; m < 4; ++m) { tl[m][s] = *(const LAS bf16x8*)(TL + (16 * m + r) * TS + 32 * s + 8 * q); kb[m][s] = *(const LAS bf16x8*)(KBGT + (16 * (m0 + m) + r) * TS + 32 * s + 8 * q); }
        }
        f32x4 au[4], aw[4];
#pragma unroll
        for (int m = 0; m < 4; ++m) { au[m] = (f32x4){0.f, 0.f, 0.f, 0.f}; aw[m] = (f32x4){0.f, 0.f, 0.f, 0.f}; }
#pragma unroll
        for (int s = 0; s < 2; ++s)
#pragma unroll
            for (int m = 0; m < 4; ++m) { au[m] = mfma16(tl[m][s], vb[s], au[m]); aw[m] = mfma16(kb[m][s], tb[s], aw[m]); }
        bf16* ub = (bf16*)(si + SI_U) + (wave * 64 + lane) * 16;
        *(GAS v4u*)ub = (v4u){pk2(au[0][0], au[0][1]), pk2(au[0][2], au[0][3]), pk2(au[1][0], au[1][1]), pk2(au[1][2], au[1][3])};
        *(GAS v4u*)(ub + 8) = (v4u){pk2(au[2][0], au[2][1]), pk2(au[2][2], au[2][3]), pk2(au[3][0], au[3][1]), pk2(au[3][2], au[3][3])};
        bf16* wb = (bf16*)(si + SI_W) + (16 * ntw + r) * 128 + 8 * q + 32 * (m0 >> 1);
        *(GAS v4u*)wb = (v4u){pk2(-aw[0][0], -aw[0][1]), pk2(-aw[0][2], -aw[0][3]), pk2(-aw[1][0], -aw[1][1]), pk2(-aw[1][2], -aw[1][3])};
        *(GAS v4u*)(wb + 32) = (v4u){pk2(-aw[2][0], -aw[2][1]), pk2(-aw[2][2], -aw[2][3]), pk2(-aw[3][0], -aw[3][1]), pk2(-aw[3][2], -aw[3][3])};
    }
    LDS_SYNC();
}

constexpr int SCAN_SL = 2;
constexpr int SC_WS = 272, SC_KS = 144, SC_KOFF = 64 * SC_WS, SC_UOFF = SC_KOFF + 128 * SC_KS, SC_BUF = SC_UOFF + SCAN_SL * 2048;
constexpr int SC_OUT = 2 * SC_BUF, SC_OBUF = SCAN_SL * 6144, SC_GL = SC_OUT + 2 * SC_OBUF;
struct ScanSet { v4u r[9]; };
DI void scan_issue(ScanSet& s, const unsigned char* si, int lid, int dvs0, const unsigned char* pf, unsigned& pfd) {
#pragma unroll
    for (int j = 0; j < 9; ++j) {
        const unsigned char* p = j < 4 ? si + SI_W + (lid + 256 * j) * 16 : (j < 8 ? si + SI_KD + (lid + 256 * (j - 4)) * 16 : si + SI_U + dvs0 * 2048 + lid * 16);
        asm volatile("global_load_dwordx4 %0, %1, off" : "=v"(s.r[j]) : "v"(p) : "memory");
    }
    asm volatile("global_load_dword %0, %1, off" : "+v"(pfd) : "v"(pf) : "memory");
}
DI void scan_wait_put(ScanSet& s, LAS unsigned char* buf, int lid) {
    asm volatile("s_waitcnt vmcnt(31)" : "+v"(s.r[0]), "+v"(s.r[1]), "+v"(s.r[2]), "+v"(s.r[3]), "+v"(s.r[4]), "+v"(s.r[5]), "+v"(s.r[6]), "+v"(s.r[7]), "+v"(s.r[8]) :: "memory");
#pragma unroll
    for (int j = 0; j < 4; ++j) { const int e = lid + 256 * j; *(LAS v4u*)(buf + (e >> 4) * SC_WS + (e & 15) * 16) = s.r[j]; }
#pragma unroll
    for (int j = 4; j < 8; ++j) { const int e = lid + 256 * (j - 4); *(LAS v4u*)(buf + SC_KOFF + (e >> 3) * SC_KS + (e & 7) * 16) = s.r[j]; }
    *(LAS v4u*)(buf + SC_UOFF + lid * 16) = s.r[8];
}
DI void scan_step(f32x4 (&S)[8], LAS unsigned char* buf, LAS unsigned char* ob, float gl, int dvl, int lane) {
    const int r = lane & 15, q = lane >> 4;
    const int woff = r * SC_WS + 16 * q, koff = SC_KOFF + r * SC_KS + 16 * q;
    const v4u ua = *(const LAS v4u*)(buf + SC_UOFF + (dvl * 64 + lane) * 32), ub = *(const LAS v4u*)(buf + SC_UOFF + (dvl * 64 + lane) * 32 + 16);
    bf16x8 Wf[4][4], Kf[8][2];
#pragma unroll
    for (int s = 0; s < 4; ++s)
#pragma unroll
        for (int m = 0; m < 4; ++m) Wf[m][s] = *(const LAS bf16x8*)(buf + woff + 16 * m * SC_WS + 64 * s);
#pragma unroll
    for (int s = 0; s < 2; ++s)
#pragma unroll
        for (int m = 0; m < 8; ++m) Kf[m][s] = *(const LAS bf16x8*)(buf + koff + 16 * m * SC_KS + 64 * s);
    bf16x8 Sb[4];
#pragma unroll
    for (int s = 0; s < 4; ++s) Sb[s] = pack8(S[2 * s][0], S[2 * s][1], S[2 * s][2], S[2 * s][3], S[2 * s + 1][0], S[2 * s + 1][1], S[2 * s + 1][2], S[2 * s + 1][3]);
    f32x4 vn[4];
    vn[0] = (f32x4){bflo(ua.x), bfhi(ua.x), bflo(ua.y), bfhi(ua.y)}; vn[1] = (f32x4){bflo(ua.z), bfhi(ua.z), bflo(ua.w), bfhi(ua.w)};
    vn[2] = (f32x4){bflo(ub.x), bfhi(ub.x), bflo(ub.y), bfhi(ub.y)}; vn[3] = (f32x4){bflo(ub.z), bfhi(ub.z), bflo(ub.w), bfhi(ub.w)};
#pragma unroll
    for (int s = 0; s < 4; ++s)
#pragma unroll
        for (int m = 0; m < 4; ++m) vn[m] = mfma16(Wf[m][s], Sb[s], vn[m]);
#pragma unroll
    for (int m = 0; m < 8; ++m) S[m] = S[m] * gl;
    bf16x8 Vb[2];
#pragma unroll
    for (int s = 0; s < 2; ++s) Vb[s] = pack8(vn[2 * s][0], vn[2 * s][1], vn[2 * s][2], vn[2 * s][3], vn[2 * s + 1][0], vn[2 * s + 1][1], vn[2 * s + 1][2], vn[2 * s + 1][3]);
#pragma unroll
    for (int s = 0; s < 2; ++s)
#pragma unroll
        for (int m = 0; m < 8; ++m) S[m] = mfma16(Kf[m][s], Vb[s], S[m]);
    LAS unsigned char* o = ob + dvl * 6144 + lane * 16;
#pragma unroll
    for (int s = 0; s < 4; ++s) *(LAS bf16x8*)(o + s * 1024) = Sb[s];
#pragma unroll
    for (int s = 0; s < 2; ++s) *(LAS bf16x8*)(o + (4 + s) * 1024) = Vb[s];
}
DI void scan_store(const LAS unsigned char* ob, unsigned char* g, int sid) {
#pragma unroll
    for (int k = 0; k < SC_OBUF / 2048; ++k) *(GAS v4u*)(g + (sid + 128 * k) * 16) = *(const LAS v4u*)(ob + (sid + 128 * k) * 16);
}
#define SCAN_SYNC() do { asm volatile("s_waitcnt lgkmcnt(0)" ::: "memory"); __builtin_amdgcn_s_barrier(); asm volatile("" ::: "memory"); } while (0)
DI void gdn_scan(const Args& a, LAS unsigned char* lds, int sb, int wave, int tid, int lane) {
    const int h = sb % NH, dvs0 = (sb / NH) * SCAN_SL;
    const bool comp = wave < SCAN_SL, loader = wave >= 2 && wave < 6, storer = wave >= 6;
    const int lid = (wave - 2) * 64 + lane, sid = (wave - 6) * 64 + lane;
    const float* GL = (const float*)(a.ws + WS_GL) + h * NCH;
    const bool dry = (a.sub & 256) != 0;
    const int cmask = dry ? 3 : 0x7fffffff;
    const unsigned char* si0 = a.ws + WS_SCANIN + (size_t)h * NCH * SCANIN_ITEM;
    unsigned char* so0 = (dry ? a.ws + 500 * MiB : a.ws + WS_SCANOUT + (size_t)h * NCH * SCANOUT_ITEM) + (size_t)dvs0 * 6144;
    LAS float* GLs = (LAS float*)(lds + SC_GL);
    for (int i = tid; i < NCH; i += NTHR) GLs[i] = GL[i];
    asm volatile("s_waitcnt vmcnt(0)" ::: "memory");
    if (loader) {
        ScanSet A, B, C, D; unsigned pfd = 0u;
        const int pfo = lid < 64 ? (sb / NH) * 8192 + lid * 128 : (lid < 96 ? (int)SI_U + dvs0 * 2048 + (lid - 64) * 128 : (sb / NH) * 8192);
#define SCAN_PF(c) (si0 + (size_t)(((c) + 7 < NCH ? (c) + 7 : NCH - 1) & cmask) * SCANIN_ITEM + pfo)
        scan_issue(A, si0, lid, dvs0, SCAN_PF(-3), pfd); scan_issue(B, si0 + SCANIN_ITEM, lid, dvs0, SCAN_PF(-2), pfd); scan_issue(C, si0 + 2 * SCANIN_ITEM, lid, dvs0, SCAN_PF(-1), pfd); scan_issue(D, si0 + 3 * SCANIN_ITEM, lid, dvs0, SCAN_PF(0), pfd);
        scan_wait_put(A, lds, lid);
        SCAN_SYNC();
#define SCAN_LD(c, SETL, SETW) do { if ((c) < NCH) { const int cl_ = (c) + 4 < NCH ? (c) + 4 : NCH - 1; scan_issue(SETL, si0 + (size_t)(cl_ & cmask) * SCANIN_ITEM, lid, dvs0, SCAN_PF((c) + 1), pfd); \
        scan_wait_put(SETW, lds + (((c) + 1) & 1) * SC_BUF, lid); SCAN_SYNC(); } } while (0)
        for (int c = 0; c < NCH; c += 4) { SCAN_LD(c, A, B); SCAN_LD(c + 1, B, C); SCAN_LD(c + 2, C, D); SCAN_LD(c + 3, D, A); }
#undef SCAN_LD
#undef SCAN_PF
        asm volatile("s_waitcnt vmcnt(0)" : "+v"(A.r[0]), "+v"(B.r[0]), "+v"(C.r[0]), "+v"(D.r[0]), "+v"(pfd) :: "memory");
    } else if (comp) {
        const int r = lane & 15, q = lane >> 4;
        f32x4 S[8];
#pragma unroll
        for (int m = 0; m < 8; ++m) S[m] = (f32x4){0.f, 0.f, 0.f, 0.f};
        SCAN_SYNC();
        for (int c = 0; c < NCH; ++c) { scan_step(S, lds + (c & 1) * SC_BUF, lds + SC_OUT + (c & 1) * SC_OBUF, GLs[c], wave, lane); SCAN_SYNC(); }
        float* out = a.out + O_PGS + (size_t)h * HD * HD; const int dvs = dvs0 + wave;
        if (!dry) {
#pragma unroll
        for (int m = 0; m < 8; ++m)
#pragma unroll
            for (int e = 0; e < 4; ++e) out[(16 * m + 4 * q + e) * HD + 16 * dvs + r] = S[m][e];
        }
    } else {
        SCAN_SYNC();
        for (int c = 0; c < NCH; ++c) { if (storer && c > 0) scan_store(lds + SC_OUT + ((c - 1) & 1) * SC_OBUF, so0 + (size_t)((c - 1) & cmask) * SCANOUT_ITEM, sid); SCAN_SYNC(); }
        if (storer) scan_store(lds + SC_OUT + ((NCH - 1) & 1) * SC_OBUF, so0 + (size_t)((NCH - 1) & cmask) * SCANOUT_ITEM, sid);
    }
}

constexpr int O_QGS = 272, O_QKS = 144, O_ZS = 272;
constexpr int O_QG = 0, O_QK = 64 * O_QGS, O_Z = O_QK + 64 * O_QKS, O_IN = O_Z + 64 * O_ZS;
constexpr int O_OT = 2 * O_IN, O_PART = O_OT + 64 * 272;
struct OutStage { v4u g0, g1, k0, z0, z1; v4u sb[4], vb[2]; };
DI void out_load(OutStage& s, const Args& a, int item, int tid, int lane, int dvs) {
    const int h = item / NCH, c = item % NCH;
    const unsigned char* si = a.ws + WS_SCANIN + (size_t)item * SCANIN_ITEM;
    const unsigned char* so = a.ws + WS_SCANOUT + (size_t)item * SCANOUT_ITEM + (size_t)dvs * 6144;
    const bf16* Z = (const bf16*)(a.ws + WS_Z) + (size_t)CH * c * 1024 + h * HD;
    s.g0 = *(const GAS v4u*)(si + SI_QG + tid * 16); s.g1 = *(const GAS v4u*)(si + SI_QG + (tid + 512) * 16);
    s.k0 = *(const GAS v4u*)(si + SI_QK + tid * 16);
    s.z0 = *(const GAS v4u*)(Z + (size_t)(tid >> 4) * 1024 + (tid & 15) * 8); s.z1 = *(const GAS v4u*)(Z + (size_t)(32 + (tid >> 4)) * 1024 + (tid & 15) * 8);
#pragma unroll
    for (int i = 0; i < 4; ++i) s.sb[i] = *(const GAS v4u*)(so + (i * 64 + lane) * 16);
#pragma unroll
    for (int i = 0; i < 2; ++i) s.vb[i] = *(const GAS v4u*)(so + ((4 + i) * 64 + lane) * 16);
}
DI void out_put(const OutStage& s, LAS unsigned char* buf, int tid) {
    *(LAS v4u*)(buf + O_QG + (tid >> 4) * O_QGS + (tid & 15) * 16) = s.g0; *(LAS v4u*)(buf + O_QG + (32 + (tid >> 4)) * O_QGS + (tid & 15) * 16) = s.g1;
    *(LAS v4u*)(buf + O_QK + (tid >> 3) * O_QKS + (tid & 7) * 16) = s.k0;
    *(LAS v4u*)(buf + O_Z + (tid >> 4) * O_ZS + (tid & 15) * 16) = s.z0; *(LAS v4u*)(buf + O_Z + (32 + (tid >> 4)) * O_ZS + (tid & 15) * 16) = s.z1;
}
DI void out_item(const Args& a, LAS unsigned char* lds, LAS unsigned char* buf, LAS unsigned char* nbuf, const OutStage& cur, const OutStage& nxt, int item, int tid, int lane, int wave) {
    const int h = item / NCH, c = item % NCH, r = lane & 15, q = lane >> 4, dvs = wave;
    LAS float* PART = (LAS float*)(lds + O_PART);
    f32x4 o[4]; float ss[4][4];
    {
        bf16x8 Gf[4][4], Qf[4][2];
#pragma unroll
        for (int s = 0; s < 4; ++s)
#pragma unroll
            for (int m = 0; m < 4; ++m) Gf[m][s] = *(const LAS bf16x8*)(buf + O_QG + (16 * m + r) * O_QGS + 64 * s + 16 * q);
#pragma unroll
        for (int s = 0; s < 2; ++s)
#pragma unroll
            for (int m = 0; m < 4; ++m) Qf[m][s] = *(const LAS bf16x8*)(buf + O_QK + (16 * m + r) * O_QKS + 64 * s + 16 * q);
#pragma unroll
        for (int m = 0; m < 4; ++m) o[m] = (f32x4){0.f, 0.f, 0.f, 0.f};
#pragma unroll
        for (int s = 0; s < 4; ++s)
#pragma unroll
            for (int m = 0; m < 4; ++m) o[m] = mfma16(Gf[m][s], __builtin_bit_cast(bf16x8, cur.sb[s]), o[m]);
#pragma unroll
        for (int s = 0; s < 2; ++s)
#pragma unroll
            for (int m = 0; m < 4; ++m) o[m] = mfma16(Qf[m][s], __builtin_bit_cast(bf16x8, cur.vb[s]), o[m]);
    }
#pragma unroll
    for (int m = 0; m < 4; ++m)
#pragma unroll
        for (int e = 0; e < 4; ++e) ss[m][e] = o[m][e] * o[m][e];
#pragma unroll
    for (int st_ = 1; st_ < 16; st_ <<= 1)
#pragma unroll
        for (int m = 0; m < 4; ++m)
#pragma unroll
            for (int e = 0; e < 4; ++e) ss[m][e] += __shfl_xor(ss[m][e], st_);
    if (r == 0) {
#pragma unroll
        for (int m = 0; m < 4; ++m)
#pragma unroll
            for (int e = 0; e < 4; ++e) PART[wave * 64 + 16 * m + 4 * q + e] = ss[m][e]; }
    LDS_SYNC();
    const int dv = 16 * dvs + r; const float nw = a.in[13][dv];
#pragma unroll
    for (int m = 0; m < 4; ++m)
#pragma unroll
        for (int e = 0; e < 4; ++e) { const int tk = 16 * m + 4 * q + e; float tot = 0.f;
#pragma unroll
            for (int w = 0; w < 8; ++w) tot += PART[w * 64 + tk];
            const float rstd = __builtin_amdgcn_rsqf(tot * (1.f / HD) + EPS);
            const float z = bf2f(*(const LAS bf16*)(buf + O_Z + tk * O_ZS + dv * 2));
            *(LAS bf16*)(lds + O_OT + tk * 272 + dv * 2) = (bf16)f2bf(o[m][e] * rstd * nw * siluf_(z)); }
    out_put(nxt, nbuf, tid);
    LDS_SYNC();
    bf16* MIX = (bf16*)(a.ws + WS_XN) + (size_t)CH * c * DM + h * HD;
    *(GAS v4u*)(MIX + (size_t)(tid >> 4) * DM + (tid & 15) * 8) = *(const LAS v4u*)(lds + O_OT + (tid >> 4) * 272 + (tid & 15) * 16);
    *(GAS v4u*)(MIX + (size_t)(32 + (tid >> 4)) * DM + (tid & 15) * 8) = *(const LAS v4u*)(lds + O_OT + (32 + (tid >> 4)) * 272 + (tid & 15) * 16);
}
DI void gdn_out_phase(const Args& a, LAS unsigned char* lds, int bid, int G, int tid, int lane, int wave) {
    constexpr int NIT = NH * NCH;
    if (bid >= NIT) return;
    OutStage A, B;
    out_load(A, a, bid, tid, lane, wave);
    out_put(A, lds, tid);
    LDS_SYNC();
    for (int it = bid; it < NIT; it += 2 * G) {
        const int n1 = it + G, n2 = it + 2 * G;
        out_load(B, a, n1 < NIT ? n1 : it, tid, lane, wave);
        out_item(a, lds, lds, lds + O_IN, A, B, it, tid, lane, wave);
        if (n1 >= NIT) break;
        out_load(A, a, n2 < NIT ? n2 : n1, tid, lane, wave);
        out_item(a, lds, lds + O_IN, lds, B, A, n1, tid, lane, wave);
    }
    LDS_SYNC();
}

constexpr int S_QS = 0, S_KS = 1024, S_VS = 2048, S_US = 3072, S_WS = 4096, S_KK = 5120, S_QK = 5184, S_GC = 5248, S_BE = 5256, S_RED = 5264, S_SSQ = S_RED + 8192, S_END = S_SSQ + 32;
DI void gdn_sample_item(const Args& a, LAS unsigned char* lds, int item, int tid_in, int lane_in, int wave) {
    int tid = tid_in, lane = lane_in; asm volatile("" : "+v"(tid), "+v"(lane));
    const int b = item >> 3, h = item & 7, R0 = ROW_S + 8 * b;
    LAS float* L = (LAS float*)lds;
    const bf16* QKV = (const bf16*)(a.ws + WS_QKV); const float* BA = (const float*)(a.ws + WS_BA);
    const float* hist = a.in[4] + (size_t)b * 3 * QKVD;
    const int dv = tid & 127, part = tid >> 7;
    const float* S0 = a.in[5] + ((size_t)(b * NH + h) * HD) * HD;
    float s0[32];
#pragma unroll
    for (int k = 0; k < 32; ++k) s0[k] = S0[(size_t)(32 * part + k) * HD + dv];
    float zv[8];
#pragma unroll
    for (int i = 0; i < 8; ++i) zv[i] = part == 0 ? bf2f(((const bf16*)(a.ws + WS_Z))[(size_t)(R0 + i) * 1024 + h * HD + dv]) : 0.f;
    if (tid < 8) {
        const float bb = BA[(size_t)(R0 + tid) * 16 + h], aa = BA[(size_t)(R0 + tid) * 16 + 8 + h];
        L[S_BE + tid] = sigmoidf_(bb); L[S_GC + tid] = -__expf(a.in[11][h]) * softplusf_(aa + a.in[12][h]);
    }
    {
        const int t = wave; float vals[6];
#pragma unroll
        for (int p = 0; p < 6; ++p) {
            const int part = p >> 1, d = lane + 64 * (p & 1), ch = part * GW + h * HD + d; float acc = 0.f;
#pragma unroll
            for (int i = 0; i < 4; ++i) { const int tt = t - 3 + i;
                const float x = tt < 0 ? hist[(size_t)(3 + tt) * QKVD + ch] : bf2f(QKV[(size_t)(R0 + tt) * QKVD + ch]);
                acc += a.in[10][(size_t)i * QKVD + ch] * x; }
            vals[p] = siluf_(acc);
            if (t >= 5) a.out[O_SGC + ((size_t)b * 3 + (t - 5)) * QKVD + ch] = bf2f(QKV[(size_t)(R0 + t) * QKVD + ch]);
        }
        const float sq = wave_sum(vals[0] * vals[0] + vals[1] * vals[1]), sk = wave_sum(vals[2] * vals[2] + vals[3] * vals[3]);
        const float rq = 1.f / sqrtf(sq + EPS) * 0.08838834764831845f, rk = 1.f / sqrtf(sk + EPS);
        L[S_QS + t * 128 + lane] = vals[0] * rq; L[S_QS + t * 128 + lane + 64] = vals[1] * rq;
        L[S_KS + t * 128 + lane] = vals[2] * rk; L[S_KS + t * 128 + lane + 64] = vals[3] * rk;
        L[S_VS + t * 128 + lane] = vals[4]; L[S_VS + t * 128 + lane + 64] = vals[5];
    }
    LDS_SYNC();
    if (tid == 0) { float s = 0.f; for (int i = 0; i < 8; ++i) { s += L[S_GC + i]; L[S_GC + i] = s; } }
    {
        const int p = tid >> 2, qd = tid & 3, i = (p & 63) >> 3, j = p & 7;
        const LAS float* x = L + (p < 64 ? S_KS : S_QS) + i * 128 + 32 * qd; const LAS float* y = L + S_KS + j * 128 + 32 * qd; float s = 0.f;
#pragma unroll
        for (int d = 0; d < 32; d += 4) { const f32x4 xa = *(const LAS f32x4*)(x + d), ya = *(const LAS f32x4*)(y + d); s += (xa[0] * ya[0] + xa[1] * ya[1]) + (xa[2] * ya[2] + xa[3] * ya[3]); }
        s += __shfl_xor(s, 1); s += __shfl_xor(s, 2);
        if (qd == 0) L[(p < 64 ? S_KK : S_QK) + (p & 63)] = s;
    }
    LDS_SYNC();
    if (tid < 256) {
        const int col = tid & 127; const bool isw = tid >= 128; float sol[8];
#pragma unroll
        for (int i = 0; i < 8; ++i) {
            const float bi = L[S_BE + i], gi = L[S_GC + i];
            float v = isw ? bi * __expf(gi) * L[S_KS + i * 128 + col] : bi * L[S_VS + i * 128 + col];
#pragma unroll
            for (int j = 0; j < i; ++j) v -= bi * L[S_KK + i * 8 + j] * __expf(gi - L[S_GC + j]) * sol[j];
            sol[i] = v; L[(isw ? S_WS : S_US) + i * 128 + col] = v;
        }
    }
    LDS_SYNC();
    {
        float pv[8], po[8];
#pragma unroll
        for (int i = 0; i < 8; ++i) { pv[i] = 0.f; po[i] = 0.f; }
#pragma unroll
        for (int k = 0; k < 32; k += 4) {
#pragma unroll
            for (int i = 0; i < 8; ++i) { const f32x4 w4 = *(const LAS f32x4*)(L + S_WS + i * 128 + 32 * part + k), q4 = *(const LAS f32x4*)(L + S_QS + i * 128 + 32 * part + k);
                pv[i] += (w4[0] * s0[k] + w4[1] * s0[k + 1]) + (w4[2] * s0[k + 2] + w4[3] * s0[k + 3]); po[i] += (q4[0] * s0[k] + q4[1] * s0[k + 1]) + (q4[2] * s0[k + 2] + q4[3] * s0[k + 3]); } }
#pragma unroll
        for (int i = 0; i < 8; ++i) { L[S_RED + (part * 16 + i) * 128 + dv] = pv[i]; L[S_RED + (part * 16 + 8 + i) * 128 + dv] = po[i]; }
    }
    LDS_SYNC();
    float vnew[8], o[8];
    const float gl7 = L[S_GC + 7];
#pragma unroll
    for (int i = 0; i < 8; ++i) {
        float sv = 0.f, so = 0.f;
#pragma unroll
        for (int p = 0; p < 4; ++p) { sv += L[S_RED + (p * 16 + i) * 128 + dv]; so += L[S_RED + (p * 16 + 8 + i) * 128 + dv]; }
        vnew[i] = L[S_US + i * 128 + dv] - sv;
        const float gi = L[S_GC + i];
        float oo = so * __expf(gi);
#pragma unroll
        for (int j = 0; j <= i; ++j) oo += L[S_QK + i * 8 + j] * __expf(gi - L[S_GC + j]) * vnew[j];
        o[i] = oo;
    }
    {
        float* Sout = a.out + O_SGS + ((size_t)(b * NH + h) * HD) * HD;
        const float egl = __expf(gl7);
        float vd[8];
#pragma unroll
        for (int i = 0; i < 8; ++i) vd[i] = __expf(gl7 - L[S_GC + i]) * vnew[i];
#pragma unroll
        for (int k = 0; k < 32; k += 4) { f32x4 s4 = {s0[k] * egl, s0[k + 1] * egl, s0[k + 2] * egl, s0[k + 3] * egl};
#pragma unroll
            for (int i = 0; i < 8; ++i) s4 += *(const LAS f32x4*)(L + S_KS + i * 128 + 32 * part + k) * vd[i];
#pragma unroll
            for (int j = 0; j < 4; ++j) Sout[(size_t)(32 * part + k + j) * HD + dv] = s4[j]; }
    }
    if (part == 0) {
#pragma unroll
        for (int i = 0; i < 8; ++i) { const float s = wave_sum(o[i] * o[i]); if (lane == 0) L[S_SSQ + wave * 8 + i] = s; }
    }
    LDS_SYNC();
    if (part == 0) {
        bf16* MIX = (bf16*)(a.ws + WS_XN); const float nw = a.in[13][dv];
#pragma unroll
        for (int i = 0; i < 8; ++i) { const float rstd = 1.f / sqrtf((L[S_SSQ + i] + L[S_SSQ + 8 + i]) * (1.f / HD) + EPS);
            const size_t row = (size_t)R0 + i; const float z = zv[i];
            MIX[row * DM + h * HD + dv] = (bf16)f2bf(o[i] * rstd * nw * siluf_(z)); }
    }
    LDS_SYNC();
}

DI void vt_item(const Args& a, LAS unsigned char* lds, int blk, int tid) {
    const bf16* SQ = (const bf16*)(a.ws + WS_SQKV); bf16* VT = (bf16*)(a.ws + WS_VT);
    LAS bf16* T = (LAS bf16*)lds;
    const int p0 = 64 * blk;
    { const int rr = tid >> 3, cc = tid & 7;
        const GAS v4u* src = (const GAS v4u*)(SQ + (size_t)(p0 + rr) * SQKV_LD + 1280 + 32 * cc);
#pragma unroll
        for (int i = 0; i < 4; ++i) *(LAS v4u*)(T + rr * 264 + 32 * cc + 8 * i) = src[i]; }
    LDS_SYNC();
    { const int ch = tid >> 1, hf = tid & 1;
        unsigned w[16];
#pragma unroll
        for (int i = 0; i < 16; ++i) w[i] = (unsigned)T[(32 * hf + 2 * i) * 264 + ch] | ((unsigned)T[(32 * hf + 2 * i + 1) * 264 + ch] << 16);
        GAS v4u* dst = (GAS v4u*)(VT + (size_t)ch * VT_LD + p0 + 32 * hf);
#pragma unroll
        for (int i = 0; i < 4; ++i) dst[i] = (v4u){w[4 * i], w[4 * i + 1], w[4 * i + 2], w[4 * i + 3]}; }
    LDS_SYNC();
}
DI void kv_outputs(const Args& a, size_t gt, size_t NGT) {
    const bf16* SQ = (const bf16*)(a.ws + WS_SQKV); const bf16* QKV = (const bf16*)(a.ws + WS_QKV);
    for (size_t e = gt; e < 16 * 512; e += NGT) { const int pos = (int)(e >> 9), kv = (int)(e >> 8) & 1, c = (int)(e & 255);
        a.out[O_PMETA + e] = bf2f(SQ[(size_t)pos * SQKV_LD + 1024 + 256 * kv + c]); }
    for (size_t e = gt; e < 128 * 512; e += NGT) { const int pos = NPOS - 128 + (int)(e >> 9), kv = (int)(e >> 8) & 1, c = (int)(e & 255);
        a.out[O_PWIN + e] = bf2f(SQ[(size_t)pos * SQKV_LD + 1024 + 256 * kv + c]); }
    for (size_t e = gt; e < 3 * QKVD; e += NGT) { const int i = (int)(e / QKVD), c = (int)(e % QKVD);
        a.out[O_PGC + e] = bf2f(QKV[(size_t)(NPOS - 3 + i) * QKVD + c]); }
}
DI void swin_output(const Args& a, size_t gt, size_t NGT) {
    const bf16* SQ = (const bf16*)(a.ws + WS_SQKV);
    for (size_t e = gt; e < (size_t)DBATCH * 128 * 512 / 4; e += NGT) {
        const size_t e4 = e * 4; const int b = (int)(e4 >> 16), j = (int)(e4 >> 9) & 127, kv = (int)(e4 >> 8) & 1, c = (int)(e4 & 255);
        f32x4 v;
        if (j < 120) v = *(const GAS f32x4*)(a.in[3] + ((size_t)b * 128 + j + 8) * 512 + 256 * kv + c);
        else { const v2u w = *(const GAS v2u*)(SQ + (size_t)(ROW_S + 8 * b + (j - 120)) * SQKV_LD + 1024 + 256 * kv + c); v = (f32x4){bflo(w.x), bfhi(w.x), bflo(w.y), bfhi(w.y)}; }
        *(GAS f32x4*)(a.out + O_SWIN + e4) = v;
    }
}

DI int crow(int reg, int hh) { return (reg & 3) + 8 * (reg >> 2) + 4 * hh; }
constexpr int PK_RS = 272, PV_RS = 72;
constexpr int P_KOFF = 0, P_VOFF = 64 * PK_RS, P_BUF = P_VOFF + 256 * PV_RS;
struct SwaStage { v4u k[2], v[2]; };
DI void swa_stage_load(SwaStage& s, const bf16* SQ, const bf16* VT, int k0, int tid) {
#pragma unroll
    for (int j = 0; j < 2; ++j) { const int e = tid + 512 * j;
        s.k[j] = *(const GAS v4u*)(SQ + (size_t)(k0 + ((e >> 4) & 31)) * SQKV_LD + 1024 + (e >> 9) * HD + 8 * (e & 15));
        s.v[j] = *(const GAS v4u*)(VT + (size_t)((e >> 9) * HD + ((e >> 2) & 127)) * VT_LD + k0 + 8 * (e & 3)); }
}
DI void swa_stage_put(const SwaStage& s, LAS unsigned char* buf, int tid) {
#pragma unroll
    for (int j = 0; j < 2; ++j) { const int e = tid + 512 * j;
        *(LAS v4u*)(buf + P_KOFF + ((e >> 9) * 32 + ((e >> 4) & 31)) * PK_RS + 16 * (e & 15)) = s.k[j];
        LAS unsigned char* vp = buf + P_VOFF + ((e >> 9) * HD + ((e >> 2) & 127)) * PV_RS + 16 * (e & 3);
        *(LAS v2u*)vp = (v2u){s.v[j].x, s.v[j].y}; *(LAS v2u*)(vp + 8) = (v2u){s.v[j].z, s.v[j].w}; }
}
DI void swa_prompt_block(const Args& a, LAS unsigned char* lds, LAS float* btab  , const LAS int* bucket, int qt, int tid, int lane, int wave) {
    const bf16* SQ = (const bf16*)(a.ws + WS_SQKV); const bf16* VT = (const bf16*)(a.ws + WS_VT); bf16* MIX = (bf16*)(a.ws + WS_XN);
    const int head = wave, kvh = head >> 2, p0 = 32 * qt, ql = lane & 31, hh = lane >> 5, qpos = p0 + ql;
    for (int d = lane; d < 129; d += 64) btab[d] = a.in[8][(d < 128 ? bucket[d] : 31) * NH + head];
    bf16x8 Qf[8];
#pragma unroll
    for (int s = 0; s < 8; ++s) Qf[s] = *(const GAS bf16x8*)(SQ + (size_t)qpos * SQKV_LD + head * HD + 64 * hh + 8 * s);
    const float sink = a.in[14][head];
    float m = sink, l = hh == 0 ? 1.f : 0.f;
    f32x16 O[4];
#pragma unroll
    for (int mt = 0; mt < 4; ++mt)
#pragma unroll
        for (int e = 0; e < 16; ++e) O[mt][e] = 0.f;
    const float scale = 0.08838834764831845f;
    const int t1 = p0 >= 128 ? 1 : 1 + (128 - p0) / 32;
    SwaStage st;
    swa_stage_load(st, SQ, VT, 0, tid);
    swa_stage_put(st, lds, tid);
    LDS_SYNC();
    int par = 0;
    for (int ti = 0; ti < 6; ti = (ti == 0 ? t1 : ti + 1)) {
        const int k0 = ti == 0 ? 0 : p0 - 128 + 32 * (ti - 1);
        const int tn = ti == 0 ? t1 : ti + 1, k0n = tn < 6 ? p0 - 128 + 32 * (tn - 1) : k0;
        swa_stage_load(st, SQ, VT, k0n, tid);
        const LAS unsigned char* buf = lds + par * P_BUF;
        const LAS unsigned char* kb = buf + P_KOFF + (kvh * 32 + ql) * PK_RS + 128 * hh;
        f32x16 St;
#pragma unroll
        for (int e = 0; e < 16; ++e) St[e] = 0.f;
#pragma unroll
        for (int s = 0; s < 8; ++s) St = mfma32(*(const LAS bf16x8*)(kb + 16 * s), Qf[s], St);
        float sc[16]; float mx = -INFINITY;
#pragma unroll
        for (int e = 0; e < 16; ++e) { const int kpos = k0 + crow(e, hh), dist = qpos - kpos;
            const bool ok = ti == 0 ? (kpos < NMETA && dist >= 0) : (kpos >= NMETA && dist >= 0 && dist < WIN);
            const float bias = btab[dist < 0 ? 0 : (dist > 128 ? 128 : dist)];
            sc[e] = ok ? St[e] * scale + bias : -INFINITY; mx = fmaxf(mx, sc[e]); }
        mx = fmaxf(mx, __shfl_xor(mx, 32));
        const float mn = fmaxf(m, mx), alpha = __expf(m - mn); m = mn;
        float ps = 0.f; float p[16];
#pragma unroll
        for (int e = 0; e < 16; ++e) { p[e] = __expf(sc[e] - mn); ps += p[e]; }
        l = l * alpha + ps;
#pragma unroll
        for (int mt = 0; mt < 4; ++mt)
#pragma unroll
            for (int e = 0; e < 16; ++e) O[mt][e] *= alpha;
        bf16x8 Pb[2];
#pragma unroll
        for (int s = 0; s < 2; ++s) Pb[s] = pack8(p[8 * s], p[8 * s + 1], p[8 * s + 2], p[8 * s + 3], p[8 * s + 4], p[8 * s + 5], p[8 * s + 6], p[8 * s + 7]);
#pragma unroll
        for (int mt = 0; mt < 4; ++mt)
#pragma unroll
            for (int s = 0; s < 2; ++s) {
                const LAS unsigned char* vp = buf + P_VOFF + (kvh * HD + 32 * mt + ql) * PV_RS + 32 * s + 8 * hh;
                const v2u lo = *(const LAS v2u*)vp, hi = *(const LAS v2u*)(vp + 16);
                const v4u vv = {lo.x, lo.y, hi.x, hi.y};
                O[mt] = mfma32(__builtin_bit_cast(bf16x8, vv), Pb[s], O[mt]);
            }
        swa_stage_put(st, lds + (par ^ 1) * P_BUF, tid);
        par ^= 1;
        LDS_SYNC();
    }
    l += __shfl_xor(l, 32);
    const float inv = 1.f / l;
    LAS unsigned char* ow = lds + wave * (32 * 272);
#pragma unroll
    for (int mt = 0; mt < 4; ++mt)
#pragma unroll
        for (int g = 0; g < 4; ++g) *(LAS v2u*)(ow + ql * 272 + (32 * mt + 8 * g + 4 * hh) * 2) = (v2u){pk2(O[mt][4 * g] * inv, O[mt][4 * g + 1] * inv), pk2(O[mt][4 * g + 2] * inv, O[mt][4 * g + 3] * inv)};
    asm volatile("s_waitcnt lgkmcnt(0)" ::: "memory");
#pragma unroll
    for (int j = 0; j < 8; ++j) { const int e = lane + 64 * j, rr = e >> 4, cc = e & 15;
        if (p0 + rr < NPOS) *(GAS v4u*)(MIX + (size_t)(p0 + rr) * DM + GW + head * HD + 8 * cc) = *(const LAS v4u*)(ow + rr * 272 + 16 * cc); }
    LDS_SYNC();
}

constexpr int A_QS = 0, A_KV = 32 * 132, A_PS = A_KV + 152 * 132, A_END = A_PS + 32 * 160;
DI void swa_sample_item(const Args& a, LAS unsigned char* lds, const LAS int* bucket, int item, int tid_in, int lane_in, int wave) {
    int tid = tid_in, lane = lane_in; asm volatile("" : "+v"(tid), "+v"(lane));
    const int b = item >> 1, kvh = item & 1, R0 = ROW_S + 8 * b;
    LAS float* L = (LAS float*)lds;
    const bf16* SQ = (const bf16*)(a.ws + WS_SQKV); bf16* MIX = (bf16*)(a.ws + WS_XN);
    { const int qi = tid >> 4, pc = tid & 15, g = qi >> 3, t = qi & 7;
        const v4u w = *(const GAS v4u*)(SQ + (size_t)(R0 + t) * SQKV_LD + (kvh * 4 + g) * HD + 8 * pc);
        LAS float* d = L + A_QS + qi * 132 + 8 * pc;
        *(LAS f32x4*)d = (f32x4){bflo(w.x), bfhi(w.x), bflo(w.y), bfhi(w.y)}; *(LAS f32x4*)(d + 4) = (f32x4){bflo(w.z), bfhi(w.z), bflo(w.w), bfhi(w.w)}; }
#define SWA_FETCH_KV(kvr, which) { \
    _Pragma("unroll") for (int i = 0; i < 10; ++i) { const int e = tid + 512 * i, key = e >> 5, c4 = (e & 31) * 4; kvr[i] = (f32x4){0.f, 0.f, 0.f, 0.f}; \
        if (key < 16) kvr[i] = *(const GAS f32x4*)(a.in[2] + (((size_t)b * 16 + key) * 2 + (which)) * 256 + kvh * HD + c4); \
        else if (key < 144) kvr[i] = *(const GAS f32x4*)(a.in[3] + (((size_t)b * 128 + key - 16) * 2 + (which)) * 256 + kvh * HD + c4); \
        else if (key < 152) { const v2u w = *(const GAS v2u*)(SQ + (size_t)(R0 + key - 144) * SQKV_LD + 1024 + 256 * (which) + kvh * HD + c4); kvr[i] = (f32x4){bflo(w.x), bfhi(w.x), bflo(w.y), bfhi(w.y)}; } } }
#define SWA_PUT_KV(kvr) { _Pragma("unroll") for (int i = 0; i < 10; ++i) { const int e = tid + 512 * i, key = e >> 5, c4 = (e & 31) * 4; if (key < 152) *(LAS f32x4*)(L + A_KV + key * 132 + c4) = kvr[i]; } }
    f32x4 kreg[10], vreg[10];
    SWA_FETCH_KV(kreg, 0)
    SWA_PUT_KV(kreg)
    SWA_FETCH_KV(vreg, 1)
    LDS_SYNC();
    {
        const int qi = tid & 31, kg = tid >> 5, g = qi >> 3, t = qi & 7, head = kvh * 4 + g;
        for (int key = kg; key < 152; key += 16) {
            float s = 0.f;
#pragma unroll 8
            for (int d = 0; d < 128; d += 4) { const f32x4 x = *(const LAS f32x4*)(L + A_QS + qi * 132 + d), y = *(const LAS f32x4*)(L + A_KV + key * 132 + d); s += (x[0] * y[0] + x[1] * y[1]) + (x[2] * y[2] + x[3] * y[3]); }
            bool ok; int bk;
            if (key < 16) { ok = true; bk = 31; }
            else if (key < 144) { const int j = key - 16; ok = j > t; const int dist = 128 + t - j; bk = dist >= 128 ? 31 : bucket[dist]; }
            else { const int t2 = key - 144; ok = t2 <= t; bk = bucket[t - t2 < 0 ? 0 : t - t2]; }
            L[A_PS + qi * 160 + key] = ok ? s * 0.08838834764831845f + a.in[8][bk * NH + head] : -INFINITY;
        }
    }
    LDS_SYNC();
    {
        for (int rr = 0; rr < 4; ++rr) { const int qi = 4 * wave + rr, head = kvh * 4 + (qi >> 3); const float sink = a.in[14][head];
            float v0 = L[A_PS + qi * 160 + lane], v1 = L[A_PS + qi * 160 + 64 + lane], v2 = lane < 24 ? L[A_PS + qi * 160 + 128 + lane] : -INFINITY;
            float mx = fmaxf(fmaxf(v0, v1), fmaxf(v2, sink));
#pragma unroll
            for (int o = 1; o < 64; o <<= 1) mx = fmaxf(mx, __shfl_xor(mx, o));
            const float e0 = __expf(v0 - mx), e1 = __expf(v1 - mx), e2 = lane < 24 ? __expf(v2 - mx) : 0.f;
            const float den = wave_sum(e0 + e1 + e2) + __expf(sink - mx), inv = 1.f / den;
            L[A_PS + qi * 160 + lane] = e0 * inv; L[A_PS + qi * 160 + 64 + lane] = e1 * inv; if (lane < 24) L[A_PS + qi * 160 + 128 + lane] = e2 * inv; }
    }
    LDS_SYNC();
    SWA_PUT_KV(vreg)
    LDS_SYNC();
    {
        const int d = tid & 127, qg = tid >> 7; float o[8];
#pragma unroll
        for (int i = 0; i < 8; ++i) o[i] = 0.f;
        for (int key = 0; key < 152; ++key) { const float v = L[A_KV + key * 132 + d];
#pragma unroll
            for (int i = 0; i < 8; ++i) o[i] += L[A_PS + (8 * qg + i) * 160 + key] * v; }
#pragma unroll
        for (int i = 0; i < 8; ++i) { const int qi = 8 * qg + i, g = qi >> 3, t = qi & 7; MIX[(size_t)(R0 + t) * DM + GW + (kvh * 4 + g) * HD + d] = (bf16)f2bf(o[i]); }
    }
    LDS_SYNC();
#undef SWA_FETCH_KV
#undef SWA_PUT_KV
}

#ifndef MK_PER_PHASE
#define MK_PER_PHASE 0
#endif
constexpr int N_PHASES = 10;
constexpr int L_BUCKET = 139264, L_BTAB = 139776;


__global__ void __launch_bounds__(NTHR, 2) mega_fwd(Args args) {
    extern __shared__ __attribute__((aligned(16))) unsigned char lds_raw[];
    LAS unsigned char* lds = (LAS unsigned char*)lds_raw;
    const int tid = threadIdx.x, lane = tid & 63, wave = __builtin_amdgcn_readfirstlane(tid >> 6);
    const int G = gridDim.x, bid = blockIdx.x;
    const int gw = bid * NWAVES + wave, NGW = G * NWAVES;
    volatile LAS unsigned* MISC = (volatile LAS unsigned*)(lds + MISC_OFF);
    for (int u = tid; u < 64; u += NTHR) MISC[u] = 0u;
    __syncthreads();
    XcdBarrier bar; bar.bar = (unsigned*)(args.ws + WS_CTL) + CW_BAR; bar.x = 0; bar.st = nullptr;
    if (!MK_PER_PHASE) bar = xcd_barrier_post((unsigned*)(args.ws + WS_CTL) + CW_BAR, MISC + 8);
    const int lo = args.ph_lo, hi = args.ph_hi;
#ifndef PH_MASK
#define PH_MASK 0x3ff
#endif
#define IN(k) (((PH_MASK >> (k)) & 1) && lo <= (k) && (k) < hi)
#ifndef REP_MASK
#define REP_MASK 0
#endif
#define SEAM(k) do { if (IN(k) && IN((k) + 1)) xcd_barrier(bar); } while (0)

    if (IN(0)) { p0_prologue(args, lds, gw, NGW, lane, wave); }
    SEAM(0);
    if (IN(1)) {
        pg8::Gemm g{(const pg8::bf16_t*)(args.ws + WS_XN), (const pg8::bf16_t*)(args.ws + WS_WIN), MPAD / 256, NPROJ / 256, DM};
        pg8::StaticOrder S; S.init(g.nM, g.nN, G, bid, g.K / 64);
        EpiProj E{(bf16*)(args.ws + WS_QKV), (bf16*)(args.ws + WS_Z), (bf16*)(args.ws + WS_SQKV)};
        pg8::gemm_phase<EpiProj, pg8::AMapStd>(lds, g, S, E);
        if (!(args.sub & 128)) p1_ba(args, lds, bid, G, tid, lane, wave);
    }
    SEAM(1);
    if (IN(2)) {
        constexpr int N_PREP = NH * NCH, N_SAMP = DBATCH * NH, N_VT = 257;
        if (args.sub & 8) { PrepIn pin; prep_fetch(pin, args, bid, tid, lane);
            for (int e = tid; e < 64 * TS * 2 / 16; e += NTHR) *(LAS v4u*)(lds + L_TL + e * 16) = (v4u){0u, 0u, 0u, 0u};
            for (int it = bid; it < N_PREP; it += G) gdn_prep_item(args, lds, it, it + G < N_PREP ? it + G : -1, pin, tid, lane, wave); }
        constexpr int N_S2 = 248;
        if ((args.sub & 16) && bid >= N_PREP % 256 && bid - N_PREP % 256 < N_S2) gdn_sample_item(args, lds, bid - N_PREP % 256, tid, lane, wave);
        if (args.sub & 32) for (int it = G - 1 - bid; it < N_VT; it += G) vt_item(args, lds, it, tid);
        if (args.sub & 32) kv_outputs(args, (size_t)bid * NTHR + tid, (size_t)G * NTHR);
    }
    SEAM(2);
    constexpr int SCAN_BLOCKS = NH * 8 / SCAN_SL;
    if (IN(3)) {
        LAS int* bucket = (LAS int*)(lds + L_BUCKET);
        if (tid < 128) { const int n = tid; int bk = n;
            if (n >= 16) { const int lg = 16 + (int)(logf((float)n / 16.0f) / 2.0794415416798357f * 16.0f); bk = lg < 31 ? lg : 31; }
            bucket[tid] = bk; }
        __syncthreads();
        if (bid < SCAN_BLOCKS) { if (args.sub & 1) gdn_scan(args, lds, bid, wave, tid, lane); }
        else {
            const int nb = G - SCAN_BLOCKS, b2 = bid - SCAN_BLOCKS;
            constexpr int N_PS = 513, N_SS = DBATCH * KVH, N_SG = DBATCH * NH - 248;
            LAS float* btab = (LAS float*)(lds + L_BTAB) + wave * 160;
            for (int it = b2; it < N_PS + N_SS + N_SG; it += nb) {
                if (it < N_PS) { if (args.sub & 4) swa_prompt_block(args, lds, btab, bucket, it, tid, lane, wave); }
                else if (it < N_PS + N_SS) { if (args.sub & 2) swa_sample_item(args, lds, bucket, it - N_PS, tid, lane, wave); }
                else { if (args.sub & 16) gdn_sample_item(args, lds, 248 + it - N_PS - N_SS, tid, lane, wave); }
            }
            if (args.sub & 32) { swin_output(args, (size_t)b2 * NTHR + tid, (size_t)nb * NTHR); p5_ffn_weights(args, lds, b2 * NWAVES + wave, nb * NWAVES, lane, wave, 0); p5_ffn_weights(args, lds, b2 * NWAVES + wave, nb * NWAVES, lane, wave, 1); }
        }
    }
    SEAM(3);
    if (IN(4)) { gdn_out_phase(args, lds, bid, G, tid, lane, wave); }
    SEAM(4);
    if (IN(5)) {
        pg8::Gemm g{(const pg8::bf16_t*)(args.ws + WS_XN), (const pg8::bf16_t*)(args.ws + WS_WOUT), 64, DM / 256, DM};
        pg8::StaticOrder S; S.init(64, g.nN, G, bid, g.K / 64, 5, NSPLIT);
        EpiSplit E{(bf16*)(args.ws + WS_MIXOUT), DM, (float*)(args.ws + WS_PART), TAIL_ROW0, TAIL_ROWS};
        pg8::gemm_phase<EpiSplit, pg8::AMapStd>(lds, g, S, E);
    }
    SEAM(5);
    if (IN(6)) { p6_rows(args, gw, NGW, lane); }
    SEAM(6);
    if (IN(7)) {
        pg8::Gemm g{(const pg8::bf16_t*)(args.ws + WS_XN), (const pg8::bf16_t*)(args.ws + WS_WGU), FFN_NM, DFF / 128, DM};
        pg8::StaticOrder S; S.init(g.nM, g.nN, G, bid, g.K / 64);
        EpiFfn E{(bf16*)(args.ws + WS_ACT), args.in[22], args.in[6], args.out, (LAS float*)(lds + XCH_OFF)};
        pg8::gemm_phase<EpiFfn, AMapFfn>(lds, g, S, E);
    }
    SEAM(7);
    if (IN(8)) {
        pg8::Gemm g{(const pg8::bf16_t*)(args.ws + WS_ACT), (const pg8::bf16_t*)(args.ws + WS_WDOWN), 64, DM / 256, DFF};
        pg8::StaticOrder S; S.init(64, g.nN, G, bid, g.K / 64, 5, NSPLIT);
        EpiSplit E{(bf16*)(args.ws + WS_XN), DM, (float*)(args.ws + WS_PART), TAIL_ROW0, TAIL_ROWS};
        pg8::gemm_phase<EpiSplit, pg8::AMapStd>(lds, g, S, E);
    }
    SEAM(8);
    if (IN(9)) { p9_rows(args, lds, tid, gw, NGW, lane); }
#undef IN
#undef SEAM
}

extern "C" void kernel_launch(void* const* d_in, const int* in_sizes, int n_in, void* d_out, int out_size, void* d_ws, size_t ws_size, hipStream_t stream) {
    static int grid = 0;
    if (grid == 0) {
        if (n_in != 24 || (size_t)out_size != O_END || ws_size < WS_END) { fprintf(stderr, "kernel_launch: unexpected shapes (n_in %d, out %d, ws %zu)\n", n_in, out_size, ws_size); grid = -1; return; }
        int dev = 0, cus = 0;
        if (hipGetDevice(&dev) != hipSuccess || hipDeviceGetAttribute(&cus, hipDeviceAttributeMultiprocessorCount, dev) != hipSuccess) { grid = -1; return; }
        if (hipFuncSetAttribute((const void*)mega_fwd, hipFuncAttributeMaxDynamicSharedMemorySize, LDS_BYTES) != hipSuccess) { fprintf(stderr, "kernel_launch: hipFuncSetAttribute failed\n"); grid = -1; return; }
        (void)hipGetLastError();
        grid = cus;
    }
    if (grid < 0) return;
    if (hipMemsetAsync((char*)d_ws + WS_CTL, 0, CTL_ZERO_BYTES, stream) != hipSuccess) return;
    Args a{};
    for (int i = 0; i < 24; ++i) a.in[i] = (const float*)d_in[i];
    a.out = (float*)d_out; a.ws = (unsigned char*)d_ws; a.sub = 63;
#if MK_PER_PHASE
#ifndef REP_SUB
#define REP_SUB 63
#endif
#ifndef REP_N
#define REP_N 1
#endif
    for (int p = 0; p < N_PHASES; ++p) for (int rep = 0; rep < 1 + REP_N * ((REP_MASK >> p) & 1); ++rep) { a.ph_lo = p; a.ph_hi = p + 1; a.sub = rep ? REP_SUB : 63; hipLaunchKernelGGL(mega_fwd, dim3(grid), dim3(NTHR), LDS_BYTES, stream, a); }
#else
    a.ph_lo = 0; a.ph_hi = N_PHASES;
    hipLaunchKernelGGL(mega_fwd, dim3(grid), dim3(NTHR), LDS_BYTES, stream, a);
#endif
}
```

Before: 2.092 ms.

## Split GDN scan across two phases to overlap with attention and chunk output

Splits the chunked DeltaNet state scan into two phases, saving the intermediate state in workspace, so the first part overlaps with the sliding-window attention and sample items. It also lets the output of the early chunks run alongside the second scan half. The W_out transpose moves from the prologue into the attention phase, and the attention items are reordered with alternating direction to balance load. The GDN prep conv/normalisation is rewritten so each wave handles 8 tokens, with shuffle reductions in place of an LDS reduction. The trade-off is an extra grid barrier and a state round-trip through global memory.

```diff
diff --git a/kernel.hip b/kernel.hip
--- a/kernel.hip
+++ b/kernel.hip
@@ -153,7 +153,7 @@
                  O_SFC = O_SGS + (size_t)DBATCH * NH * HD * HD, O_END = O_SFC + (size_t)DBATCH * 2 * DFF;
 
 constexpr size_t MiB = 1u << 20;
-constexpr size_t WS_CTL = 0, CTL_ZERO_BYTES = 64 * 1024;
+constexpr size_t WS_CTL = 0, CTL_ZERO_BYTES = 64 * 1024, WS_SSTATE = 256 * 1024;
 constexpr size_t WS_BA = 1 * MiB;
 constexpr size_t WS_GL = 3 * MiB;
 constexpr size_t WS_WIN = 4 * MiB;
@@ -324,18 +324,21 @@
 }
 DI void p0_prologue(const Args& a, LAS unsigned char* lds, int gw, int NGW, int lane, int wave) {
     LAS float* scr = (LAS float*)(lds + wave * 16384);
-    bf16* WIN = (bf16*)(a.ws + WS_WIN); bf16* WOUT = (bf16*)(a.ws + WS_WOUT); bf16* WBA = (bf16*)(a.ws + WS_WBA); bf16* XN = (bf16*)(a.ws + WS_XN);
-    constexpr int I_IN = 32 * (NPROJ / 32), I_OUT = 32 * (DM / 32);
-    for (int it = gw; it < I_IN + I_OUT; it += NGW) {
-        if (it < I_IN) { const int kb = it / (NPROJ / 32), nb = it % (NPROJ / 32); const int n0 = 32 * nb;
-            transpose_item(a.in[9], 5648, n0 + (n0 >= 4096 ? 16 : 0), 64 * kb, WIN, DM, n0, scr, lane); }
-        else { const int r = it - I_IN; const int kb = r / (DM / 32), nb = r % (DM / 32); transpose_item(a.in[15], DM, 32 * nb, 64 * kb, WOUT, DM, 32 * nb, scr, lane); }
-    }
+    bf16* WIN = (bf16*)(a.ws + WS_WIN); bf16* WBA = (bf16*)(a.ws + WS_WBA); bf16* XN = (bf16*)(a.ws + WS_XN);
+    constexpr int I_IN = 32 * (NPROJ / 32);
+    for (int it = gw; it < I_IN; it += NGW) { const int kb = it / (NPROJ / 32), nb = it % (NPROJ / 32); const int n0 = 32 * nb;
+        transpose_item(a.in[9], 5648, n0 + (n0 >= 4096 ? 16 : 0), 64 * kb, WIN, DM, n0, scr, lane); }
     for (int e = gw * 64 + lane; e < 16 * DM; e += NGW * 64) { const int n = e / DM, k = e % DM; WBA[e] = (bf16)f2bf(a.in[9][(size_t)k * 5648 + 4096 + n]); }
     f32x4 wv[8];
 #pragma unroll
     for (int j = 0; j < 8; ++j) wv[j] = ((const GAS f32x4*)a.in[16])[lane + 64 * j];
     for (int m = gw; m < MPAD; m += NGW) rms_row_to_bf16(x_row(a, m), wv, XN + (size_t)m * DM, lane);
+}
+DI void p3_wout(const Args& a, LAS unsigned char* lds, int gw, int NGW, int lane, int wave) {
+    LAS float* scr = (LAS float*)(lds + wave * 16384);
+    bf16* WOUT = (bf16*)(a.ws + WS_WOUT);
+    constexpr int I_OUT = 32 * (DM / 32);
+    for (int it = gw; it < I_OUT; it += NGW) { const int kb = it / (DM / 32), nb = it % (DM / 32); transpose_item(a.in[15], DM, 32 * nb, 64 * kb, WOUT, DM, 32 * nb, scr, lane); }
 }
 DI void p5_ffn_weights(const Args& a, LAS unsigned char* lds, int gw, int NGW, int lane, int wave, int part) {
     LAS float* scr = (LAS float*)(lds + wave * 16384);
@@ -353,7 +356,11 @@
     const bf16* XN = (const bf16*)(a.ws + WS_XN); const bf16* WBA = (const bf16*)(a.ws + WS_WBA); float* BA = (float*)(a.ws + WS_BA);
     for (int e = tid; e < 16 * 256; e += NTHR) *(LAS v4u*)(lds + (e >> 8) * BA_RS + (e & 255) * 16) = *(const GAS v4u*)(WBA + (size_t)(e >> 8) * DM + (e & 255) * 8);
     const int r = lane & 15, q = lane >> 4, rs = wave & 3, kh = wave >> 2;
-    for (int it = bid; it < MPAD / 64; it += G) {
+    constexpr int N_IT = MPAD / 64, N_UNITS = (MPAD / 256) * (NPROJ / 256);
+    const int nfull = N_UNITS % G, nidle = G - nfull;
+    for (int k = 0; k < 8; ++k) {
+        const int it = k == 0 ? bid : (bid >= nfull && nfull > 0 ? G + (bid - nfull) + nidle * (k - 1) : (nfull > 0 ? N_IT : bid + k * G));
+        if (it >= N_IT) break;
         const bf16* A0 = XN + (size_t)64 * it * DM;
         v4u st[4][4];
 #pragma unroll
@@ -667,52 +674,58 @@
     if (next_item >= 0) prep_fetch(pin, a, next_item, tid, lane);
     LDS_SYNC();
     if (dry && stop == 1) return;
-    float qv[16], kv[16], vv[16];
     {
-        const LAS bf16* RAW = (const LAS bf16*)lds; const LAS float* WCV = (const LAS float*)(lds + L_AM);
-        const int d0 = 16 * wave;
-#pragma unroll
-        for (int part = 0; part < 3; ++part) {
-            float acc[16];
-#pragma unroll
-            for (int j = 0; j < 16; ++j) acc[j] = 0.f;
-#pragma unroll 2
-            for (int i = 0; i < 4; ++i) {
-                const v4u x0 = *(const LAS v4u*)(RAW + (t + i) * RAWS + part * 128 + d0), x1 = *(const LAS v4u*)(RAW + (t + i) * RAWS + part * 128 + d0 + 8);
-                const LAS f32x4* w4 = (const LAS f32x4*)(WCV + i * 384 + part * 128 + d0);
-                const f32x4 wa = w4[0], wb = w4[1], wc = w4[2], wd = w4[3];
-                const float w[16] = {wa[0], wa[1], wa[2], wa[3], wb[0], wb[1], wb[2], wb[3], wc[0], wc[1], wc[2], wc[3], wd[0], wd[1], wd[2], wd[3]};
-                const unsigned xs[8] = {x0.x, x0.y, x0.z, x0.w, x1.x, x1.y, x1.z, x1.w};
-#pragma unroll
-                for (int j = 0; j < 8; ++j) { acc[2 * j] += w[2 * j] * bflo(xs[j]); acc[2 * j + 1] += w[2 * j + 1] * bfhi(xs[j]); }
-            }
-#pragma unroll
-            for (int j = 0; j < 16; ++j) { const float s = siluf_(acc[j]); if (part == 0) qv[j] = s; else if (part == 1) kv[j] = s; else vv[j] = s; }
-        }
-        float sq = 0.f, sk = 0.f;
-#pragma unroll
-        for (int j = 0; j < 16; ++j) { sq += qv[j] * qv[j]; sk += kv[j] * kv[j]; }
-        RED[wave * 64 + t] = sq; RED[512 + wave * 64 + t] = sk;
-    }
-    LDS_SYNC();
-    if (dry && stop == 2) return;
-    {
-        float sq = 0.f, sk = 0.f;
-#pragma unroll
-        for (int w = 0; w < 8; ++w) { sq += RED[w * 64 + t]; sk += RED[512 + w * 64 + t]; }
-        const float rq = 1.f / sqrtf(sq + EPS) * 0.08838834764831845f, rk = 1.f / sqrtf(sk + EPS);
-        const float eg = __expf(gc), ekd = __expf(gcl - gc);
-        const int d0 = 16 * wave, pt = perm64(t);
-        unsigned wq[8], wk[8], wb[8];
-#pragma unroll
-        for (int j = 0; j < 8; ++j) { const float k0 = kv[2 * j] * rk, k1 = kv[2 * j + 1] * rk;
-            wq[j] = pk2(qv[2 * j] * rq, qv[2 * j + 1] * rq); wk[j] = pk2(k0, k1); wb[j] = pk2(k0 * beta, k1 * beta); }
-        *(LAS v4u*)(QN + t * RS + d0) = (v4u){wq[0], wq[1], wq[2], wq[3]}; *(LAS v4u*)(QN + t * RS + d0 + 8) = (v4u){wq[4], wq[5], wq[6], wq[7]};
-        *(LAS v4u*)(KN + t * RS + d0) = (v4u){wk[0], wk[1], wk[2], wk[3]}; *(LAS v4u*)(KN + t * RS + d0 + 8) = (v4u){wk[4], wk[5], wk[6], wk[7]};
-        *(LAS v4u*)(KB + t * RS + d0) = (v4u){wb[0], wb[1], wb[2], wb[3]}; *(LAS v4u*)(KB + t * RS + d0 + 8) = (v4u){wb[4], wb[5], wb[6], wb[7]};
-#pragma unroll
-        for (int j = 0; j < 16; ++j) { const float kn = kv[j] * rk;
-            VBT[(d0 + j) * TS + t] = (bf16)f2bf(vv[j] * beta); KBGT[(d0 + j) * TS + t] = (bf16)f2bf(kn * beta * eg); KDT[(d0 + j) * TS + pt] = (bf16)f2bf(kn * ekd); }
+        const LAS unsigned* RAWW = (const LAS unsigned*)lds; const LAS float* WCV = (const LAS float*)(lds + L_AM);
+        const int t0 = 8 * wave, l = lane;
+        float wq[4][2], wk[4][2], wvv[4][2];
+#pragma unroll
+        for (int i = 0; i < 4; ++i) { const f32x2_ a_ = *(const LAS f32x2_*)(WCV + i * 384 + 2 * l), b_ = *(const LAS f32x2_*)(WCV + i * 384 + 128 + 2 * l), c_ = *(const LAS f32x2_*)(WCV + i * 384 + 256 + 2 * l);
+            wq[i][0] = a_[0]; wq[i][1] = a_[1]; wk[i][0] = b_[0]; wk[i][1] = b_[1]; wvv[i][0] = c_[0]; wvv[i][1] = c_[1]; }
+        unsigned xq[11], xk[11], xv[11];
+#pragma unroll
+        for (int rr = 0; rr < 11; ++rr) { const LAS unsigned* rp = RAWW + (t0 + rr) * (RAWS / 2) + l; xq[rr] = rp[0]; xk[rr] = rp[64]; xv[rr] = rp[128]; }
+        float qv[8][2], kv[8][2], vv[8][2];
+#pragma unroll
+        for (int j = 0; j < 8; ++j) {
+            float aq0 = 0.f, aq1 = 0.f, ak0 = 0.f, ak1 = 0.f, av0 = 0.f, av1 = 0.f;
+#pragma unroll
+            for (int i = 0; i < 4; ++i) { aq0 += wq[i][0] * bflo(xq[j + i]); aq1 += wq[i][1] * bfhi(xq[j + i]); ak0 += wk[i][0] * bflo(xk[j + i]); ak1 += wk[i][1] * bfhi(xk[j + i]);
+                av0 += wvv[i][0] * bflo(xv[j + i]); av1 += wvv[i][1] * bfhi(xv[j + i]); }
+            qv[j][0] = siluf_(aq0); qv[j][1] = siluf_(aq1); kv[j][0] = siluf_(ak0); kv[j][1] = siluf_(ak1); vv[j][0] = siluf_(av0); vv[j][1] = siluf_(av1);
+        }
+        float ss[16];
+#pragma unroll
+        for (int j = 0; j < 8; ++j) { ss[2 * j] = qv[j][0] * qv[j][0] + qv[j][1] * qv[j][1]; ss[2 * j + 1] = kv[j][0] * kv[j][0] + kv[j][1] * kv[j][1]; }
+#pragma unroll
+        for (int w_ = 8, bit = 32; w_ >= 1; w_ >>= 1, bit >>= 1) { const bool up = (lane & bit) != 0;
+#pragma unroll
+            for (int i = 0; i < w_; ++i) { const float send = up ? ss[i] : ss[i + w_], keep = up ? ss[i + w_] : ss[i]; ss[i] = keep + __shfl_xor(send, bit); } }
+        ss[0] += __shfl_xor(ss[0], 2); ss[0] += __shfl_xor(ss[0], 1);
+        unsigned vbt[2][4], kbg[2][4], kdt[2][4];
+        float pv0[2], pk0[2], pd0[2];
+        const int ssb = __builtin_bit_cast(int, ss[0]), betab = __builtin_bit_cast(int, beta), gcb = __builtin_bit_cast(int, gc);
+#pragma unroll
+        for (int j = 0; j < 8; ++j) {
+            const float sq = __builtin_bit_cast(float, __builtin_amdgcn_readlane(ssb, 8 * j)), sk = __builtin_bit_cast(float, __builtin_amdgcn_readlane(ssb, 8 * j + 4));
+            const float rq = __builtin_amdgcn_rsqf(sq + EPS) * 0.08838834764831845f, rk = __builtin_amdgcn_rsqf(sk + EPS);
+            const float bt = __builtin_bit_cast(float, __builtin_amdgcn_readlane(betab, t0 + j)), gt = __builtin_bit_cast(float, __builtin_amdgcn_readlane(gcb, t0 + j));
+            const float eg = __expf(gt), ekd = __expf(gcl - gt);
+            const float k0 = kv[j][0] * rk, k1 = kv[j][1] * rk;
+            const int tt = t0 + j;
+            ((LAS unsigned*)QN)[tt * (RS / 2) + l] = pk2(qv[j][0] * rq, qv[j][1] * rq);
+            ((LAS unsigned*)KN)[tt * (RS / 2) + l] = pk2(k0, k1);
+            ((LAS unsigned*)KB)[tt * (RS / 2) + l] = pk2(k0 * bt, k1 * bt);
+            const float v0 = vv[j][0] * bt, v1 = vv[j][1] * bt, g0 = k0 * bt * eg, g1 = k1 * bt * eg, d0 = k0 * ekd, d1 = k1 * ekd;
+            if ((j & 1) == 0) { pv0[0] = v0; pv0[1] = v1; pk0[0] = g0; pk0[1] = g1; pd0[0] = d0; pd0[1] = d1; }
+            else { vbt[0][j >> 1] = pk2(pv0[0], v0); vbt[1][j >> 1] = pk2(pv0[1], v1); kbg[0][j >> 1] = pk2(pk0[0], g0); kbg[1][j >> 1] = pk2(pk0[1], g1); kdt[0][j >> 1] = pk2(pd0[0], d0); kdt[1][j >> 1] = pk2(pd0[1], d1); }
+        }
+        const int p_lo = perm64(t0), p_hi = perm64(t0 + 4);
+#pragma unroll
+        for (int c = 0; c < 2; ++c) { const int d = 2 * l + c;
+            *(LAS v4u*)(VBT + d * TS + t0) = (v4u){vbt[c][0], vbt[c][1], vbt[c][2], vbt[c][3]};
+            *(LAS v4u*)(KBGT + d * TS + t0) = (v4u){kbg[c][0], kbg[c][1], kbg[c][2], kbg[c][3]};
+            *(LAS v2u*)(KDT + d * TS + p_lo) = (v2u){kdt[c][0], kdt[c][1]};
+            *(LAS v2u*)(KDT + d * TS + p_hi) = (v2u){kdt[c][2], kdt[c][3]}; }
     }
     LDS_SYNC();
     if (dry && stop == 3) return;
@@ -748,14 +761,6 @@
             }
         }
         if (wave >= 4) {
-            v2u lo[4], hi[4]; float eg[4];
-#pragma unroll
-            for (int k = 0; k < 4; ++k) { const int e = tid - 256 + 256 * k, cq = e >> 4, s = (e >> 2) & 3, qq = e & 3;
-                lo[k] = *(const LAS v2u*)(QN + cq * RS + 32 * s + 4 * qq); hi[k] = *(const LAS v2u*)(QN + cq * RS + 32 * s + 16 + 4 * qq); eg[k] = GC[cq]; }
-#pragma unroll
-            for (int k = 0; k < 4; ++k) { const int e = tid - 256 + 256 * k, cq = e >> 4, s = (e >> 2) & 3, qq = e & 3; const float g_ = __expf(eg[k]);
-                v4u o; o.x = pk2(bflo(lo[k].x) * g_, bfhi(lo[k].x) * g_); o.y = pk2(bflo(lo[k].y) * g_, bfhi(lo[k].y) * g_); o.z = pk2(bflo(hi[k].x) * g_, bfhi(hi[k].x) * g_); o.w = pk2(bflo(hi[k].y) * g_, bfhi(hi[k].y) * g_);
-                *(GAS v4u*)((bf16*)(si + SI_QG) + cq * 128 + 32 * s + 8 * qq) = o; }
             for (int z = wave - 4; z < 6; z += 4) {
                 const int mt = z == 0 ? 1 : (z < 3 ? 2 : 3), nt = z == 0 ? 0 : (z < 3 ? z - 1 : z - 3);
                 *(GAS v2u*)((bf16*)(si + SI_QK) + (16 * nt + r) * 64 + 32 * (mt >> 1) + 8 * q + 4 * (mt & 1)) = (v2u){0u, 0u};
@@ -795,6 +800,14 @@
         for (int k = 0; k < 4; ++k) { const int e = tid - 192 + 320 * k, ec = e < 1024 ? e : 1023; kd[k] = *(const LAS v4u*)(KDT + (ec >> 3) * TS + 8 * (ec & 7)); }
 #pragma unroll
         for (int k = 0; k < 4; ++k) { const int e = tid - 192 + 320 * k; if (e < 1024) *(GAS v4u*)((bf16*)(si + SI_KD) + (e >> 3) * 64 + 8 * (e & 7)) = kd[k]; }
+        v2u lo[4], hi[4]; float eg[4];
+#pragma unroll
+        for (int k = 0; k < 4; ++k) { const int e = tid - 192 + 320 * k, ec = e < 1024 ? e : 1023, cq = ec >> 4, s = (ec >> 2) & 3, qq = ec & 3;
+            lo[k] = *(const LAS v2u*)(QN + cq * RS + 32 * s + 4 * qq); hi[k] = *(const LAS v2u*)(QN + cq * RS + 32 * s + 16 + 4 * qq); eg[k] = GC[cq]; }
+#pragma unroll
+        for (int k = 0; k < 4; ++k) { const int e = tid - 192 + 320 * k, cq = e >> 4, s = (e >> 2) & 3, qq = e & 3; const float g_ = __expf(eg[k]);
+            v4u o; o.x = pk2(bflo(lo[k].x) * g_, bfhi(lo[k].x) * g_); o.y = pk2(bflo(lo[k].y) * g_, bfhi(lo[k].y) * g_); o.z = pk2(bflo(hi[k].x) * g_, bfhi(hi[k].x) * g_); o.w = pk2(bflo(hi[k].y) * g_, bfhi(hi[k].y) * g_);
+            if (e < 1024) *(GAS v4u*)((bf16*)(si + SI_QG) + cq * 128 + 32 * s + 8 * qq) = o; }
     }
     LDS_SYNC();
     if (dry && stop == 5) return;
@@ -902,49 +915,49 @@
     for (int k = 0; k < SC_OBUF / 2048; ++k) *(GAS v4u*)(g + (sid + 128 * k) * 16) = *(const LAS v4u*)(ob + (sid + 128 * k) * 16);
 }
 #define SCAN_SYNC() do { asm volatile("s_waitcnt lgkmcnt(0)" ::: "memory"); __builtin_amdgcn_s_barrier(); asm volatile("" ::: "memory"); } while (0)
-DI void gdn_scan(const Args& a, LAS unsigned char* lds, int sb, int wave, int tid, int lane) {
+DI void gdn_scan(const Args& a, LAS unsigned char* lds, int sb, int wave, int tid, int lane, int c0, int c1) {
     const int h = sb % NH, dvs0 = (sb / NH) * SCAN_SL;
     const bool comp = wave < SCAN_SL, loader = wave >= 2 && wave < 6, storer = wave >= 6;
-    const int lid = (wave - 2) * 64 + lane, sid = (wave - 6) * 64 + lane;
+    const int lid = (wave - 2) * 64 + lane, sid = (wave - 6) * 64 + lane, n = c1 - c0;
     const float* GL = (const float*)(a.ws + WS_GL) + h * NCH;
-    const bool dry = (a.sub & 256) != 0;
-    const int cmask = dry ? 3 : 0x7fffffff;
-    const unsigned char* si0 = a.ws + WS_SCANIN + (size_t)h * NCH * SCANIN_ITEM;
-    unsigned char* so0 = (dry ? a.ws + 500 * MiB : a.ws + WS_SCANOUT + (size_t)h * NCH * SCANOUT_ITEM) + (size_t)dvs0 * 6144;
+    const unsigned char* si0 = a.ws + WS_SCANIN + ((size_t)h * NCH + c0) * SCANIN_ITEM;
+    unsigned char* so0 = a.ws + WS_SCANOUT + ((size_t)c0 * NH + h) * SCANOUT_ITEM + (size_t)dvs0 * 6144;
     LAS float* GLs = (LAS float*)(lds + SC_GL);
-    for (int i = tid; i < NCH; i += NTHR) GLs[i] = GL[i];
+    for (int i = tid; i < n; i += NTHR) GLs[i] = GL[c0 + i];
     asm volatile("s_waitcnt vmcnt(0)" ::: "memory");
     if (loader) {
         ScanSet A, B, C, D; unsigned pfd = 0u;
         const int pfo = lid < 64 ? (sb / NH) * 8192 + lid * 128 : (lid < 96 ? (int)SI_U + dvs0 * 2048 + (lid - 64) * 128 : (sb / NH) * 8192);
-#define SCAN_PF(c) (si0 + (size_t)(((c) + 7 < NCH ? (c) + 7 : NCH - 1) & cmask) * SCANIN_ITEM + pfo)
+#define SCAN_PF(k) (si0 + (size_t)((k) + 7 < n ? (k) + 7 : n - 1) * SCANIN_ITEM + pfo)
         scan_issue(A, si0, lid, dvs0, SCAN_PF(-3), pfd); scan_issue(B, si0 + SCANIN_ITEM, lid, dvs0, SCAN_PF(-2), pfd); scan_issue(C, si0 + 2 * SCANIN_ITEM, lid, dvs0, SCAN_PF(-1), pfd); scan_issue(D, si0 + 3 * SCANIN_ITEM, lid, dvs0, SCAN_PF(0), pfd);
         scan_wait_put(A, lds, lid);
         SCAN_SYNC();
-#define SCAN_LD(c, SETL, SETW) do { if ((c) < NCH) { const int cl_ = (c) + 4 < NCH ? (c) + 4 : NCH - 1; scan_issue(SETL, si0 + (size_t)(cl_ & cmask) * SCANIN_ITEM, lid, dvs0, SCAN_PF((c) + 1), pfd); \
-        scan_wait_put(SETW, lds + (((c) + 1) & 1) * SC_BUF, lid); SCAN_SYNC(); } } while (0)
-        for (int c = 0; c < NCH; c += 4) { SCAN_LD(c, A, B); SCAN_LD(c + 1, B, C); SCAN_LD(c + 2, C, D); SCAN_LD(c + 3, D, A); }
+#define SCAN_LD(k, SETL, SETW) do { if ((k) < n) { const int kl_ = (k) + 4 < n ? (k) + 4 : n - 1; scan_issue(SETL, si0 + (size_t)kl_ * SCANIN_ITEM, lid, dvs0, SCAN_PF((k) + 1), pfd); \
+        scan_wait_put(SETW, lds + (((k) + 1) & 1) * SC_BUF, lid); SCAN_SYNC(); } } while (0)
+        for (int k = 0; k < n; k += 4) { SCAN_LD(k, A, B); SCAN_LD(k + 1, B, C); SCAN_LD(k + 2, C, D); SCAN_LD(k + 3, D, A); }
 #undef SCAN_LD
 #undef SCAN_PF
         asm volatile("s_waitcnt vmcnt(0)" : "+v"(A.r[0]), "+v"(B.r[0]), "+v"(C.r[0]), "+v"(D.r[0]), "+v"(pfd) :: "memory");
     } else if (comp) {
-        const int r = lane & 15, q = lane >> 4;
+        const int r = lane & 15, q = lane >> 4, dvs = dvs0 + wave;
+        float* sst = (float*)(a.ws + WS_SSTATE) + (size_t)h * HD * HD;
         f32x4 S[8];
 #pragma unroll
-        for (int m = 0; m < 8; ++m) S[m] = (f32x4){0.f, 0.f, 0.f, 0.f};
+        for (int m = 0; m < 8; ++m)
+#pragma unroll
+            for (int e = 0; e < 4; ++e) S[m][e] = c0 > 0 ? sst[(16 * m + 4 * q + e) * HD + 16 * dvs + r] : 0.f;
+        asm volatile("s_waitcnt vmcnt(0)" ::: "memory");
         SCAN_SYNC();
-        for (int c = 0; c < NCH; ++c) { scan_step(S, lds + (c & 1) * SC_BUF, lds + SC_OUT + (c & 1) * SC_OBUF, GLs[c], wave, lane); SCAN_SYNC(); }
-        float* out = a.out + O_PGS + (size_t)h * HD * HD; const int dvs = dvs0 + wave;
-        if (!dry) {
+        for (int k = 0; k < n; ++k) { scan_step(S, lds + (k & 1) * SC_BUF, lds + SC_OUT + (k & 1) * SC_OBUF, GLs[k], wave, lane); SCAN_SYNC(); }
+        float* out = c1 < NCH ? sst : a.out + O_PGS + (size_t)h * HD * HD;
 #pragma unroll
         for (int m = 0; m < 8; ++m)
 #pragma unroll
             for (int e = 0; e < 4; ++e) out[(16 * m + 4 * q + e) * HD + 16 * dvs + r] = S[m][e];
-        }
     } else {
         SCAN_SYNC();
-        for (int c = 0; c < NCH; ++c) { if (storer && c > 0) scan_store(lds + SC_OUT + ((c - 1) & 1) * SC_OBUF, so0 + (size_t)((c - 1) & cmask) * SCANOUT_ITEM, sid); SCAN_SYNC(); }
-        if (storer) scan_store(lds + SC_OUT + ((NCH - 1) & 1) * SC_OBUF, so0 + (size_t)((NCH - 1) & cmask) * SCANOUT_ITEM, sid);
+        for (int k = 0; k < n; ++k) { if (storer && k > 0) scan_store(lds + SC_OUT + ((k - 1) & 1) * SC_OBUF, so0 + (size_t)(k - 1) * NH * SCANOUT_ITEM, sid); SCAN_SYNC(); }
+        if (storer) scan_store(lds + SC_OUT + ((n - 1) & 1) * SC_OBUF, so0 + (size_t)(n - 1) * NH * SCANOUT_ITEM, sid);
     }
 }
 
@@ -955,7 +968,7 @@
 DI void out_load(OutStage& s, const Args& a, int item, int tid, int lane, int dvs) {
     const int h = item / NCH, c = item % NCH;
     const unsigned char* si = a.ws + WS_SCANIN + (size_t)item * SCANIN_ITEM;
-    const unsigned char* so = a.ws + WS_SCANOUT + (size_t)item * SCANOUT_ITEM + (size_t)dvs * 6144;
+    const unsigned char* so = a.ws + WS_SCANOUT + ((size_t)c * NH + h) * SCANOUT_ITEM + (size_t)dvs * 6144;
     const bf16* Z = (const bf16*)(a.ws + WS_Z) + (size_t)CH * c * 1024 + h * HD;
     s.g0 = *(const GAS v4u*)(si + SI_QG + tid * 16); s.g1 = *(const GAS v4u*)(si + SI_QG + (tid + 512) * 16);
     s.k0 = *(const GAS v4u*)(si + SI_QK + tid * 16);
@@ -1027,135 +1040,163 @@
     *(GAS v4u*)(MIX + (size_t)(tid >> 4) * DM + (tid & 15) * 8) = *(const LAS v4u*)(lds + O_OT + (tid >> 4) * 272 + (tid & 15) * 16);
     *(GAS v4u*)(MIX + (size_t)(32 + (tid >> 4)) * DM + (tid & 15) * 8) = *(const LAS v4u*)(lds + O_OT + (32 + (tid >> 4)) * 272 + (tid & 15) * 16);
 }
-DI void gdn_out_phase(const Args& a, LAS unsigned char* lds, int bid, int G, int tid, int lane, int wave) {
-    constexpr int NIT = NH * NCH;
-    if (bid >= NIT) return;
+DI void gdn_out_phase(const Args& a, LAS unsigned char* lds, int b, int nb, int c_lo, int c_hi, int tid, int lane, int wave) {
+    const int nj = 8 * (c_hi - c_lo);
+    if (b >= nj) return;
+#define OUT_ITEM(j) (((j) & 7) * NCH + c_lo + ((j) >> 3))
     OutStage A, B;
-    out_load(A, a, bid, tid, lane, wave);
+    out_load(A, a, OUT_ITEM(b), tid, lane, wave);
     out_put(A, lds, tid);
     LDS_SYNC();
-    for (int it = bid; it < NIT; it += 2 * G) {
-        const int n1 = it + G, n2 = it + 2 * G;
-        out_load(B, a, n1 < NIT ? n1 : it, tid, lane, wave);
-        out_item(a, lds, lds, lds + O_IN, A, B, it, tid, lane, wave);
-        if (n1 >= NIT) break;
-        out_load(A, a, n2 < NIT ? n2 : n1, tid, lane, wave);
-        out_item(a, lds, lds + O_IN, lds, B, A, n1, tid, lane, wave);
-    }
-    LDS_SYNC();
-}
-
-constexpr int S_QS = 0, S_KS = 1024, S_VS = 2048, S_US = 3072, S_WS = 4096, S_KK = 5120, S_QK = 5184, S_GC = 5248, S_BE = 5256, S_RED = 5264, S_SSQ = S_RED + 8192, S_END = S_SSQ + 32;
+    for (int j = b; j < nj; j += 2 * nb) {
+        const int n1 = j + nb, n2 = j + 2 * nb;
+        out_load(B, a, OUT_ITEM(n1 < nj ? n1 : j), tid, lane, wave);
+        out_item(a, lds, lds, lds + O_IN, A, B, OUT_ITEM(j), tid, lane, wave);
+        if (n1 >= nj) break;
+        out_load(A, a, OUT_ITEM(n2 < nj ? n2 : n1), tid, lane, wave);
+        out_item(a, lds, lds + O_IN, lds, B, A, OUT_ITEM(n1), tid, lane, wave);
+    }
+#undef OUT_ITEM
+    LDS_SYNC();
+}
+
+constexpr int S_QS = 0, S_KS = 1024, S_VS = 2048, S_US = 3072, S_KK = 4096, S_QK = 4160, S_GC = 4224, S_BE = 4232, S_GR = 4240, S_SSQ = 4248, S_RED = 4352, S_AQ = 6400, S_KT = 7424, S_XR = 7936  , S_WC = S_XR + 11 * 384  , S_END = S_WC + 4 * 384;
+DI int aq_pos(int dk) { return ((dk >> 2) & 3) * 32 + (dk >> 5) * 8 + ((dk >> 4) & 1) * 4 + (dk & 3); }
 DI void gdn_sample_item(const Args& a, LAS unsigned char* lds, int item, int tid_in, int lane_in, int wave) {
     int tid = tid_in, lane = lane_in; asm volatile("" : "+v"(tid), "+v"(lane));
-    const int b = item >> 3, h = item & 7, R0 = ROW_S + 8 * b;
-    LAS float* L = (LAS float*)lds;
+    const int b = item >> 3, h = item & 7, R0 = ROW_S + 8 * b, r = lane & 15, q = lane >> 4, dvw = 16 * wave + r;
+    LAS float* L = (LAS float*)lds; LAS bf16* AQ = (LAS bf16*)(L + S_AQ); LAS bf16* KT = (LAS bf16*)(L + S_KT);
     const bf16* QKV = (const bf16*)(a.ws + WS_QKV); const float* BA = (const float*)(a.ws + WS_BA);
     const float* hist = a.in[4] + (size_t)b * 3 * QKVD;
-    const int dv = tid & 127, part = tid >> 7;
-    const float* S0 = a.in[5] + ((size_t)(b * NH + h) * HD) * HD;
-    float s0[32];
-#pragma unroll
-    for (int k = 0; k < 32; ++k) s0[k] = S0[(size_t)(32 * part + k) * HD + dv];
+    const float* S0 = a.in[5] + ((size_t)(b * NH + h) * HD) * HD + dvw;
+    f32x4 s0[8];
+#pragma unroll
+    for (int mt = 0; mt < 8; ++mt)
+#pragma unroll
+        for (int e = 0; e < 4; ++e) s0[mt][e] = __builtin_nontemporal_load(S0 + (size_t)(16 * mt + 4 * q + e) * HD);
     float zv[8];
 #pragma unroll
-    for (int i = 0; i < 8; ++i) zv[i] = part == 0 ? bf2f(((const bf16*)(a.ws + WS_Z))[(size_t)(R0 + i) * 1024 + h * HD + dv]) : 0.f;
+    for (int i = 0; i < 8; ++i) zv[i] = bf2f(((const bf16*)(a.ws + WS_Z))[(size_t)(R0 + i) * 1024 + h * HD + dvw]);
     if (tid < 8) {
         const float bb = BA[(size_t)(R0 + tid) * 16 + h], aa = BA[(size_t)(R0 + tid) * 16 + 8 + h];
-        L[S_BE + tid] = sigmoidf_(bb); L[S_GC + tid] = -__expf(a.in[11][h]) * softplusf_(aa + a.in[12][h]);
-    }
+        L[S_BE + tid] = sigmoidf_(bb); L[S_GR + tid] = -__expf(a.in[11][h]) * softplusf_(aa + a.in[12][h]);
+    }
+    {
+        const int ta = tid < 384 ? tid : 383, tb = tid < 288 ? tid : 287;
+        const int t = ta / 48, rem = ta % 48, part = rem >> 4, pc = rem & 15;
+        const int hrow = tb / 96, hrem = tb % 96, hpart = hrem >> 5, hpc = hrem & 31;
+        const int tap = ta / 96, wrem = ta % 96, wpart = wrem >> 5, wpc = wrem & 31;
+        const v4u w = *(const GAS v4u*)(QKV + (size_t)(R0 + t) * QKVD + part * GW + h * HD + 8 * pc);
+        const f32x4 hv = *(const GAS f32x4*)(hist + (size_t)hrow * QKVD + hpart * GW + h * HD + 4 * hpc);
+        const f32x4 wv = *(const GAS f32x4*)(a.in[10] + (size_t)tap * QKVD + wpart * GW + h * HD + 4 * wpc);
+        const f32x4 lo = {bflo(w.x), bfhi(w.x), bflo(w.y), bfhi(w.y)}, hi = {bflo(w.z), bfhi(w.z), bflo(w.w), bfhi(w.w)};
+        if (tid < 384) {
+            LAS float* d = L + S_XR + (3 + t) * 384 + part * 128 + 8 * pc; *(LAS f32x4*)d = lo; *(LAS f32x4*)(d + 4) = hi;
+            *(LAS f32x4*)(L + S_WC + tap * 384 + wpart * 128 + 4 * wpc) = wv;
+            if (t >= 5) { float* og = a.out + O_SGC + ((size_t)b * 3 + (t - 5)) * QKVD + part * GW + h * HD + 8 * pc; *(GAS f32x4*)og = lo; *(GAS f32x4*)(og + 4) = hi; }
+        }
+        if (tid < 288) *(LAS f32x4*)(L + S_XR + hrow * 384 + hpart * 128 + 4 * hpc) = hv;
+    }
+    LDS_SYNC();
     {
         const int t = wave; float vals[6];
 #pragma unroll
         for (int p = 0; p < 6; ++p) {
-            const int part = p >> 1, d = lane + 64 * (p & 1), ch = part * GW + h * HD + d; float acc = 0.f;
-#pragma unroll
-            for (int i = 0; i < 4; ++i) { const int tt = t - 3 + i;
-                const float x = tt < 0 ? hist[(size_t)(3 + tt) * QKVD + ch] : bf2f(QKV[(size_t)(R0 + tt) * QKVD + ch]);
-                acc += a.in[10][(size_t)i * QKVD + ch] * x; }
+            const int c = (p >> 1) * 128 + lane + 64 * (p & 1); float acc = 0.f;
+#pragma unroll
+            for (int i = 0; i < 4; ++i) acc += L[S_WC + i * 384 + c] * L[S_XR + (t + i) * 384 + c];
             vals[p] = siluf_(acc);
-            if (t >= 5) a.out[O_SGC + ((size_t)b * 3 + (t - 5)) * QKVD + ch] = bf2f(QKV[(size_t)(R0 + t) * QKVD + ch]);
         }
         const float sq = wave_sum(vals[0] * vals[0] + vals[1] * vals[1]), sk = wave_sum(vals[2] * vals[2] + vals[3] * vals[3]);
         const float rq = 1.f / sqrtf(sq + EPS) * 0.08838834764831845f, rk = 1.f / sqrtf(sk + EPS);
-        L[S_QS + t * 128 + lane] = vals[0] * rq; L[S_QS + t * 128 + lane + 64] = vals[1] * rq;
-        L[S_KS + t * 128 + lane] = vals[2] * rk; L[S_KS + t * 128 + lane + 64] = vals[3] * rk;
+        const float q0 = vals[0] * rq, q1 = vals[1] * rq, k0 = vals[2] * rk, k1 = vals[3] * rk;
+        L[S_QS + t * 128 + lane] = q0; L[S_QS + t * 128 + lane + 64] = q1;
+        L[S_KS + t * 128 + lane] = k0; L[S_KS + t * 128 + lane + 64] = k1;
         L[S_VS + t * 128 + lane] = vals[4]; L[S_VS + t * 128 + lane + 64] = vals[5];
-    }
-    LDS_SYNC();
-    if (tid == 0) { float s = 0.f; for (int i = 0; i < 8; ++i) { s += L[S_GC + i]; L[S_GC + i] = s; } }
+        AQ[(8 + t) * 128 + aq_pos(lane)] = (bf16)f2bf(q0); AQ[(8 + t) * 128 + aq_pos(lane + 64)] = (bf16)f2bf(q1);
+        KT[lane * 8 + t] = (bf16)f2bf(k0); KT[(lane + 64) * 8 + t] = (bf16)f2bf(k1);
+    }
+    LDS_SYNC();
+    float gc[8];
+    { float s = 0.f;
+#pragma unroll
+      for (int i = 0; i < 8; ++i) { s += L[S_GR + i]; gc[i] = s; } }
     {
         const int p = tid >> 2, qd = tid & 3, i = (p & 63) >> 3, j = p & 7;
         const LAS float* x = L + (p < 64 ? S_KS : S_QS) + i * 128 + 32 * qd; const LAS float* y = L + S_KS + j * 128 + 32 * qd; float s = 0.f;
 #pragma unroll
         for (int d = 0; d < 32; d += 4) { const f32x4 xa = *(const LAS f32x4*)(x + d), ya = *(const LAS f32x4*)(y + d); s += (xa[0] * ya[0] + xa[1] * ya[1]) + (xa[2] * ya[2] + xa[3] * ya[3]); }
         s += __shfl_xor(s, 1); s += __shfl_xor(s, 2);
-        if (qd == 0) L[(p < 64 ? S_KK : S_QK) + (p & 63)] = s;
+        float gi = 0.f, gj = 0.f;
+#pragma unroll
+        for (int k = 0; k < 8; ++k) { gi = k == i ? gc[k] : gi; gj = k == j ? gc[k] : gj; }
+        const float dec = j <= i ? __expf(gi - gj) : 0.f;
+        if (qd == 0) L[(p < 64 ? S_KK : S_QK) + (p & 63)] = s * dec * (p < 64 ? L[S_BE + i] : 1.f);
+        if (p >= 64 && i == j && qd == 0) L[S_GC + i] = gi;
     }
     LDS_SYNC();
     if (tid < 256) {
         const int col = tid & 127; const bool isw = tid >= 128; float sol[8];
+        const int wpos = aq_pos(col);
 #pragma unroll
         for (int i = 0; i < 8; ++i) {
-            const float bi = L[S_BE + i], gi = L[S_GC + i];
-            float v = isw ? bi * __expf(gi) * L[S_KS + i * 128 + col] : bi * L[S_VS + i * 128 + col];
-#pragma unroll
-            for (int j = 0; j < i; ++j) v -= bi * L[S_KK + i * 8 + j] * __expf(gi - L[S_GC + j]) * sol[j];
-            sol[i] = v; L[(isw ? S_WS : S_US) + i * 128 + col] = v;
+            const float bi = L[S_BE + i];
+            float v = isw ? bi * __expf(gc[i]) * L[S_KS + i * 128 + col] : bi * L[S_VS + i * 128 + col];
+#pragma unroll
+            for (int j = 0; j < i; ++j) v -= L[S_KK + i * 8 + j] * sol[j];
+            sol[i] = v;
+            if (isw) AQ[i * 128 + wpos] = (bf16)f2bf(v); else L[S_US + i * 128 + col] = v;
         }
     }
     LDS_SYNC();
     {
-        float pv[8], po[8];
-#pragma unroll
-        for (int i = 0; i < 8; ++i) { pv[i] = 0.f; po[i] = 0.f; }
-#pragma unroll
-        for (int k = 0; k < 32; k += 4) {
-#pragma unroll
-            for (int i = 0; i < 8; ++i) { const f32x4 w4 = *(const LAS f32x4*)(L + S_WS + i * 128 + 32 * part + k), q4 = *(const LAS f32x4*)(L + S_QS + i * 128 + 32 * part + k);
-                pv[i] += (w4[0] * s0[k] + w4[1] * s0[k + 1]) + (w4[2] * s0[k + 2] + w4[3] * s0[k + 3]); po[i] += (q4[0] * s0[k] + q4[1] * s0[k + 1]) + (q4[2] * s0[k + 2] + q4[3] * s0[k + 3]); } }
-#pragma unroll
-        for (int i = 0; i < 8; ++i) { L[S_RED + (part * 16 + i) * 128 + dv] = pv[i]; L[S_RED + (part * 16 + 8 + i) * 128 + dv] = po[i]; }
+        f32x4 acc = {0.f, 0.f, 0.f, 0.f};
+#pragma unroll
+        for (int s = 0; s < 4; ++s) {
+            const bf16x8 af = *(const LAS bf16x8*)(AQ + r * 128 + q * 32 + s * 8);
+            const bf16x8 sb = pack8(s0[2 * s][0], s0[2 * s][1], s0[2 * s][2], s0[2 * s][3], s0[2 * s + 1][0], s0[2 * s + 1][1], s0[2 * s + 1][2], s0[2 * s + 1][3]);
+            acc = mfma16(af, sb, acc);
+        }
+#pragma unroll
+        for (int e = 0; e < 4; ++e) L[S_RED + (4 * q + e) * 128 + dvw] = acc[e];
     }
     LDS_SYNC();
     float vnew[8], o[8];
-    const float gl7 = L[S_GC + 7];
 #pragma unroll
     for (int i = 0; i < 8; ++i) {
-        float sv = 0.f, so = 0.f;
-#pragma unroll
-        for (int p = 0; p < 4; ++p) { sv += L[S_RED + (p * 16 + i) * 128 + dv]; so += L[S_RED + (p * 16 + 8 + i) * 128 + dv]; }
-        vnew[i] = L[S_US + i * 128 + dv] - sv;
-        const float gi = L[S_GC + i];
-        float oo = so * __expf(gi);
-#pragma unroll
-        for (int j = 0; j <= i; ++j) oo += L[S_QK + i * 8 + j] * __expf(gi - L[S_GC + j]) * vnew[j];
+        vnew[i] = L[S_US + i * 128 + dvw] - L[S_RED + i * 128 + dvw];
+        float oo = L[S_RED + (8 + i) * 128 + dvw] * __expf(gc[i]);
+#pragma unroll
+        for (int j = 0; j <= i; ++j) oo += L[S_QK + i * 8 + j] * vnew[j];
         o[i] = oo;
     }
     {
-        float* Sout = a.out + O_SGS + ((size_t)(b * NH + h) * HD) * HD;
-        const float egl = __expf(gl7);
+        float* Sout = a.out + O_SGS + ((size_t)(b * NH + h) * HD) * HD + dvw;
+        const float egl = __expf(gc[7]);
         float vd[8];
 #pragma unroll
-        for (int i = 0; i < 8; ++i) vd[i] = __expf(gl7 - L[S_GC + i]) * vnew[i];
-#pragma unroll
-        for (int k = 0; k < 32; k += 4) { f32x4 s4 = {s0[k] * egl, s0[k + 1] * egl, s0[k + 2] * egl, s0[k + 3] * egl};
-#pragma unroll
-            for (int i = 0; i < 8; ++i) s4 += *(const LAS f32x4*)(L + S_KS + i * 128 + 32 * part + k) * vd[i];
-#pragma unroll
-            for (int j = 0; j < 4; ++j) Sout[(size_t)(32 * part + k + j) * HD + dv] = s4[j]; }
-    }
-    if (part == 0) {
-#pragma unroll
-        for (int i = 0; i < 8; ++i) { const float s = wave_sum(o[i] * o[i]); if (lane == 0) L[S_SSQ + wave * 8 + i] = s; }
-    }
-    LDS_SYNC();
-    if (part == 0) {
-        bf16* MIX = (bf16*)(a.ws + WS_XN); const float nw = a.in[13][dv];
-#pragma unroll
-        for (int i = 0; i < 8; ++i) { const float rstd = 1.f / sqrtf((L[S_SSQ + i] + L[S_SSQ + 8 + i]) * (1.f / HD) + EPS);
-            const size_t row = (size_t)R0 + i; const float z = zv[i];
-            MIX[row * DM + h * HD + dv] = (bf16)f2bf(o[i] * rstd * nw * siluf_(z)); }
+        for (int i = 0; i < 8; ++i) vd[i] = q == 0 ? __expf(gc[7] - gc[i]) * vnew[i] : 0.f;
+        const bf16x8 vb = pack8(vd[0], vd[1], vd[2], vd[3], vd[4], vd[5], vd[6], vd[7]);
+#pragma unroll
+        for (int mt = 0; mt < 8; ++mt) {
+            bf16x8 kf = *(const LAS bf16x8*)(KT + (16 * mt + r) * 8);
+            if (q != 0) kf = (bf16x8){0, 0, 0, 0, 0, 0, 0, 0};
+            const f32x4 sn = mfma16(kf, vb, s0[mt] * egl);
+#pragma unroll
+            for (int e = 0; e < 4; ++e) __builtin_nontemporal_store(sn[e], Sout + (size_t)(16 * mt + 4 * q + e) * HD);
+        }
+    }
+#pragma unroll
+    for (int i = 0; i < 8; ++i) { const float s = wave_sum(q == 0 ? o[i] * o[i] : 0.f); if (lane == 0) L[S_SSQ + wave * 8 + i] = s; }
+    LDS_SYNC();
+    if (q == 0) {
+        bf16* MIX = (bf16*)(a.ws + WS_XN); const float nw = a.in[13][dvw];
+#pragma unroll
+        for (int i = 0; i < 8; ++i) { float tot = 0.f;
+#pragma unroll
+            for (int w = 0; w < 8; ++w) tot += L[S_SSQ + w * 8 + i];
+            const float rstd = 1.f / sqrtf(tot * (1.f / HD) + EPS);
+            MIX[((size_t)R0 + i) * DM + h * HD + dvw] = (bf16)f2bf(o[i] * rstd * nw * siluf_(zv[i])); }
     }
     LDS_SYNC();
 }
@@ -1215,7 +1256,8 @@
         LAS unsigned char* vp = buf + P_VOFF + ((e >> 9) * HD + ((e >> 2) & 127)) * PV_RS + 16 * (e & 3);
         *(LAS v2u*)vp = (v2u){s.v[j].x, s.v[j].y}; *(LAS v2u*)(vp + 8) = (v2u){s.v[j].z, s.v[j].w}; }
 }
-DI void swa_prompt_block(const Args& a, LAS unsigned char* lds, LAS float* btab  , const LAS int* bucket, int qt, int tid, int lane, int wave) {
+DI void swa_prompt_block(const Args& a, LAS unsigned char* lds, LAS float* btab  , const LAS int* bucket, int qt, int tid_in, int lane_in, int wave) {
+    int tid = tid_in, lane = lane_in; asm volatile("" : "+v"(tid), "+v"(lane));
     const bf16* SQ = (const bf16*)(a.ws + WS_SQKV); const bf16* VT = (const bf16*)(a.ws + WS_VT); bf16* MIX = (bf16*)(a.ws + WS_XN);
     const int head = wave, kvh = head >> 2, p0 = 32 * qt, ql = lane & 31, hh = lane >> 5, qpos = p0 + ql;
     for (int d = lane; d < 129; d += 64) btab[d] = a.in[8][(d < 128 ? bucket[d] : 31) * NH + head];
@@ -1293,80 +1335,109 @@
     LDS_SYNC();
 }
 
-constexpr int A_QS = 0, A_KV = 32 * 132, A_PS = A_KV + 152 * 132, A_END = A_PS + 32 * 160;
+constexpr int A2_KRS = 272, A2_VOFF = 160 * A2_KRS, A2_VRS = 72, A2_VTILE = 128 * A2_VRS, A2_BR = A2_VOFF + 5 * A2_VTILE, A2_BRS = 161, A2_OW = A2_BR + 32 * A2_BRS * 4, A2_END = A2_OW + 32 * 272;
 DI void swa_sample_item(const Args& a, LAS unsigned char* lds, const LAS int* bucket, int item, int tid_in, int lane_in, int wave) {
     int tid = tid_in, lane = lane_in; asm volatile("" : "+v"(tid), "+v"(lane));
     const int b = item >> 1, kvh = item & 1, R0 = ROW_S + 8 * b;
-    LAS float* L = (LAS float*)lds;
     const bf16* SQ = (const bf16*)(a.ws + WS_SQKV); bf16* MIX = (bf16*)(a.ws + WS_XN);
-    { const int qi = tid >> 4, pc = tid & 15, g = qi >> 3, t = qi & 7;
-        const v4u w = *(const GAS v4u*)(SQ + (size_t)(R0 + t) * SQKV_LD + (kvh * 4 + g) * HD + 8 * pc);
-        LAS float* d = L + A_QS + qi * 132 + 8 * pc;
-        *(LAS f32x4*)d = (f32x4){bflo(w.x), bfhi(w.x), bflo(w.y), bfhi(w.y)}; *(LAS f32x4*)(d + 4) = (f32x4){bflo(w.z), bfhi(w.z), bflo(w.w), bfhi(w.w)}; }
-#define SWA_FETCH_KV(kvr, which) { \
-    _Pragma("unroll") for (int i = 0; i < 10; ++i) { const int e = tid + 512 * i, key = e >> 5, c4 = (e & 31) * 4; kvr[i] = (f32x4){0.f, 0.f, 0.f, 0.f}; \
-        if (key < 16) kvr[i] = *(const GAS f32x4*)(a.in[2] + (((size_t)b * 16 + key) * 2 + (which)) * 256 + kvh * HD + c4); \
-        else if (key < 144) kvr[i] = *(const GAS f32x4*)(a.in[3] + (((size_t)b * 128 + key - 16) * 2 + (which)) * 256 + kvh * HD + c4); \
-        else if (key < 152) { const v2u w = *(const GAS v2u*)(SQ + (size_t)(R0 + key - 144) * SQKV_LD + 1024 + 256 * (which) + kvh * HD + c4); kvr[i] = (f32x4){bflo(w.x), bfhi(w.x), bflo(w.y), bfhi(w.y)}; } } }
-#define SWA_PUT_KV(kvr) { _Pragma("unroll") for (int i = 0; i < 10; ++i) { const int e = tid + 512 * i, key = e >> 5, c4 = (e & 31) * 4; if (key < 152) *(LAS f32x4*)(L + A_KV + key * 132 + c4) = kvr[i]; } }
+    LAS float* BR = (LAS float*)(lds + A2_BR);
+#define SWA_FETCH_KV(kvr, which) { const int k0_ = tid >> 5, c4_ = (tid & 31) * 4; \
+    kvr[0] = *(const GAS f32x4*)(a.in[2] + (((size_t)b * 16 + k0_) * 2 + (which)) * 256 + kvh * HD + c4_); \
+    _Pragma("unroll") for (int i = 1; i < 9; ++i) kvr[i] = *(const GAS f32x4*)(a.in[3] + (((size_t)b * 128 + k0_ + 16 * i - 16) * 2 + (which)) * 256 + kvh * HD + c4_); \
+    { const v2u w_ = *(const GAS v2u*)(SQ + (size_t)(R0 + (k0_ & 7)) * SQKV_LD + 1024 + 256 * (which) + kvh * HD + c4_); kvr[9] = (f32x4){bflo(w_.x), bfhi(w_.x), bflo(w_.y), bfhi(w_.y)}; } }
     f32x4 kreg[10], vreg[10];
     SWA_FETCH_KV(kreg, 0)
-    SWA_PUT_KV(kreg)
     SWA_FETCH_KV(vreg, 1)
-    LDS_SYNC();
-    {
-        const int qi = tid & 31, kg = tid >> 5, g = qi >> 3, t = qi & 7, head = kvh * 4 + g;
-        for (int key = kg; key < 152; key += 16) {
-            float s = 0.f;
-#pragma unroll 8
-            for (int d = 0; d < 128; d += 4) { const f32x4 x = *(const LAS f32x4*)(L + A_QS + qi * 132 + d), y = *(const LAS f32x4*)(L + A_KV + key * 132 + d); s += (x[0] * y[0] + x[1] * y[1]) + (x[2] * y[2] + x[3] * y[3]); }
-            bool ok; int bk;
-            if (key < 16) { ok = true; bk = 31; }
-            else if (key < 144) { const int j = key - 16; ok = j > t; const int dist = 128 + t - j; bk = dist >= 128 ? 31 : bucket[dist]; }
-            else { const int t2 = key - 144; ok = t2 <= t; bk = bucket[t - t2 < 0 ? 0 : t - t2]; }
-            L[A_PS + qi * 160 + key] = ok ? s * 0.08838834764831845f + a.in[8][bk * NH + head] : -INFINITY;
-        }
-    }
-    LDS_SYNC();
-    {
-        for (int rr = 0; rr < 4; ++rr) { const int qi = 4 * wave + rr, head = kvh * 4 + (qi >> 3); const float sink = a.in[14][head];
-            float v0 = L[A_PS + qi * 160 + lane], v1 = L[A_PS + qi * 160 + 64 + lane], v2 = lane < 24 ? L[A_PS + qi * 160 + 128 + lane] : -INFINITY;
-            float mx = fmaxf(fmaxf(v0, v1), fmaxf(v2, sink));
-#pragma unroll
-            for (int o = 1; o < 64; o <<= 1) mx = fmaxf(mx, __shfl_xor(mx, o));
-            const float e0 = __expf(v0 - mx), e1 = __expf(v1 - mx), e2 = lane < 24 ? __expf(v2 - mx) : 0.f;
-            const float den = wave_sum(e0 + e1 + e2) + __expf(sink - mx), inv = 1.f / den;
-            L[A_PS + qi * 160 + lane] = e0 * inv; L[A_PS + qi * 160 + 64 + lane] = e1 * inv; if (lane < 24) L[A_PS + qi * 160 + 128 + lane] = e2 * inv; }
-    }
-    LDS_SYNC();
-    SWA_PUT_KV(vreg)
-    LDS_SYNC();
-    {
-        const int d = tid & 127, qg = tid >> 7; float o[8];
-#pragma unroll
-        for (int i = 0; i < 8; ++i) o[i] = 0.f;
-        for (int key = 0; key < 152; ++key) { const float v = L[A_KV + key * 132 + d];
-#pragma unroll
-            for (int i = 0; i < 8; ++i) o[i] += L[A_PS + (8 * qg + i) * 160 + key] * v; }
-#pragma unroll
-        for (int i = 0; i < 8; ++i) { const int qi = 8 * qg + i, g = qi >> 3, t = qi & 7; MIX[(size_t)(R0 + t) * DM + GW + (kvh * 4 + g) * HD + d] = (bf16)f2bf(o[i]); }
-    }
-    LDS_SYNC();
 #undef SWA_FETCH_KV
-#undef SWA_PUT_KV
+    float brv[10];
+    { const int qi = tid & 31, kg = tid >> 5, g = qi >> 3, t = qi & 7, head = kvh * 4 + g;
+#pragma unroll
+      for (int n = 0; n < 10; ++n) { const int key = kg + 16 * n; bool ok; int bk;
+          if (n == 0) { ok = true; bk = 31; }
+          else if (n < 9) { const int j = key - 16; ok = j > t; const int dist = 128 + t - j; bk = dist >= 128 ? 31 : bucket[dist]; }
+          else { const int t2 = key - 144; ok = t2 <= t && key < 152; bk = bucket[(t - t2 < 0 || t2 > 7) ? 0 : t - t2]; }
+          const float bias = a.in[8][bk * NH + head];
+          brv[n] = ok ? bias : -INFINITY; } }
+    const int ql = lane & 31, hh = lane >> 5, qg = ql >> 3, qt = ql & 7, qhead = kvh * 4 + qg;
+    bf16x8 Qf[8];
+#pragma unroll
+    for (int s = 0; s < 8; ++s) Qf[s] = *(const GAS bf16x8*)(SQ + (size_t)(R0 + qt) * SQKV_LD + qhead * HD + 64 * hh + 8 * s);
+    const float sink = a.in[14][qhead];
+    { const int k0_ = tid >> 5, c4 = (tid & 31) * 4, qi = tid & 31;
+#pragma unroll
+      for (int i = 0; i < 10; ++i) { const int key = k0_ + 16 * i; const bool real = key < 152;
+          const f32x4 kk = real ? kreg[i] : (f32x4){0.f, 0.f, 0.f, 0.f}, vv = real ? vreg[i] : (f32x4){0.f, 0.f, 0.f, 0.f};
+          *(LAS v2u*)(lds + key * A2_KRS + c4 * 2) = (v2u){pk2(kk[0], kk[1]), pk2(kk[2], kk[3])};
+          LAS unsigned char* vb = lds + A2_VOFF + (key >> 5) * A2_VTILE + c4 * A2_VRS + (key & 31) * 2;
+#pragma unroll
+          for (int j = 0; j < 4; ++j) *(LAS bf16*)(vb + j * A2_VRS) = (bf16)f2bf(vv[j]);
+          BR[qi * A2_BRS + key] = brv[i]; } }
+    LDS_SYNC();
+    if (wave < 4) {
+        const int mt = wave; const float scale = 0.08838834764831845f;
+        float m = sink, l = hh == 0 ? 1.f : 0.f;
+        f32x16 O;
+#pragma unroll
+        for (int e = 0; e < 16; ++e) O[e] = 0.f;
+        for (int tile = 0; tile < 5; ++tile) {
+            const LAS unsigned char* kb = lds + (32 * tile + ql) * A2_KRS + 128 * hh;
+            f32x16 St;
+#pragma unroll
+            for (int e = 0; e < 16; ++e) St[e] = 0.f;
+#pragma unroll
+            for (int s = 0; s < 8; ++s) St = mfma32(*(const LAS bf16x8*)(kb + 16 * s), Qf[s], St);
+            float sc[16]; float mx = -INFINITY;
+#pragma unroll
+            for (int e = 0; e < 16; ++e) { sc[e] = St[e] * scale + BR[ql * A2_BRS + 32 * tile + crow(e, hh)]; mx = fmaxf(mx, sc[e]); }
+            mx = fmaxf(mx, __shfl_xor(mx, 32));
+            const float mn = fmaxf(m, mx), alpha = __expf(m - mn); m = mn;
+            float ps = 0.f; float p[16];
+#pragma unroll
+            for (int e = 0; e < 16; ++e) { p[e] = __expf(sc[e] - mn); ps += p[e]; }
+            l = l * alpha + ps;
+#pragma unroll
+            for (int e = 0; e < 16; ++e) O[e] *= alpha;
+            bf16x8 Pb[2];
+#pragma unroll
+            for (int s = 0; s < 2; ++s) Pb[s] = pack8(p[8 * s], p[8 * s + 1], p[8 * s + 2], p[8 * s + 3], p[8 * s + 4], p[8 * s + 5], p[8 * s + 6], p[8 * s + 7]);
+#pragma unroll
+            for (int s = 0; s < 2; ++s) {
+                const LAS unsigned char* vp = lds + A2_VOFF + tile * A2_VTILE + (32 * mt + ql) * A2_VRS + 32 * s + 8 * hh;
+                const v2u lo = *(const LAS v2u*)vp, hi = *(const LAS v2u*)(vp + 16);
+                const v4u vv = {lo.x, lo.y, hi.x, hi.y};
+                O = mfma32(__builtin_bit_cast(bf16x8, vv), Pb[s], O);
+            }
+        }
+        l += __shfl_xor(l, 32);
+        const float inv = 1.f / l;
+        LAS unsigned char* ow = lds + A2_OW;
+#pragma unroll
+        for (int g4 = 0; g4 < 4; ++g4) *(LAS v2u*)(ow + ql * 272 + (32 * mt + 8 * g4 + 4 * hh) * 2) = (v2u){pk2(O[4 * g4] * inv, O[4 * g4 + 1] * inv), pk2(O[4 * g4 + 2] * inv, O[4 * g4 + 3] * inv)};
+    }
+    LDS_SYNC();
+    { const int rr = tid >> 4, cc = tid & 15;
+      *(GAS v4u*)(MIX + (size_t)(R0 + (rr & 7)) * DM + GW + (kvh * 4 + (rr >> 3)) * HD + 8 * cc) = *(const LAS v4u*)(lds + A2_OW + rr * 272 + 16 * cc); }
+    LDS_SYNC();
 }
 
 #ifndef MK_PER_PHASE
 #define MK_PER_PHASE 0
 #endif
-constexpr int N_PHASES = 10;
+constexpr int N_PHASES = 11;
+#ifndef KA_ITEMS
+#define KA_ITEMS 7
+#endif
+#ifndef SPL_CHUNKS
+#define SPL_CHUNKS 193
+#endif
 constexpr int L_BUCKET = 139264, L_BTAB = 139776;
 
 
 __global__ void __launch_bounds__(NTHR, 2) mega_fwd(Args args) {
     extern __shared__ __attribute__((aligned(16))) unsigned char lds_raw[];
     LAS unsigned char* lds = (LAS unsigned char*)lds_raw;
-    const int tid = threadIdx.x, lane = tid & 63, wave = __builtin_amdgcn_readfirstlane(tid >> 6);
+    const int tid_k = threadIdx.x, lane_k = tid_k & 63, wave = __builtin_amdgcn_readfirstlane(tid_k >> 6);
+    const int tid = tid_k, lane = lane_k;
     const int G = gridDim.x, bid = blockIdx.x;
     const int gw = bid * NWAVES + wave, NGW = G * NWAVES;
     volatile LAS unsigned* MISC = (volatile LAS unsigned*)(lds + MISC_OFF);
@@ -1376,7 +1447,7 @@
     if (!MK_PER_PHASE) bar = xcd_barrier_post((unsigned*)(args.ws + WS_CTL) + CW_BAR, MISC + 8);
     const int lo = args.ph_lo, hi = args.ph_hi;
 #ifndef PH_MASK
-#define PH_MASK 0x3ff
+#define PH_MASK 0x7ff
 #endif
 #define IN(k) (((PH_MASK >> (k)) & 1) && lo <= (k) && (k) < hi)
 #ifndef REP_MASK
@@ -1399,59 +1470,84 @@
         if (args.sub & 8) { PrepIn pin; prep_fetch(pin, args, bid, tid, lane);
             for (int e = tid; e < 64 * TS * 2 / 16; e += NTHR) *(LAS v4u*)(lds + L_TL + e * 16) = (v4u){0u, 0u, 0u, 0u};
             for (int it = bid; it < N_PREP; it += G) gdn_prep_item(args, lds, it, it + G < N_PREP ? it + G : -1, pin, tid, lane, wave); }
-        constexpr int N_S2 = 248;
-        if ((args.sub & 16) && bid >= N_PREP % 256 && bid - N_PREP % 256 < N_S2) gdn_sample_item(args, lds, bid - N_PREP % 256, tid, lane, wave);
-        if (args.sub & 32) for (int it = G - 1 - bid; it < N_VT; it += G) vt_item(args, lds, it, tid);
+        if (args.sub & 32) { const int nvb = G - N_PREP % 256; for (int it = bid - N_PREP % 256; it >= 0 && it < N_VT; it += nvb) vt_item(args, lds, it, tid); }
         if (args.sub & 32) kv_outputs(args, (size_t)bid * NTHR + tid, (size_t)G * NTHR);
     }
     SEAM(2);
-    constexpr int SCAN_BLOCKS = NH * 8 / SCAN_SL;
+    constexpr int SCAN_BLOCKS = NH * 8 / SCAN_SL, SPL = SPL_CHUNKS;
     if (IN(3)) {
-        LAS int* bucket = (LAS int*)(lds + L_BUCKET);
-        if (tid < 128) { const int n = tid; int bk = n;
-            if (n >= 16) { const int lg = 16 + (int)(logf((float)n / 16.0f) / 2.0794415416798357f * 16.0f); bk = lg < 31 ? lg : 31; }
-            bucket[tid] = bk; }
-        __syncthreads();
-        if (bid < SCAN_BLOCKS) { if (args.sub & 1) gdn_scan(args, lds, bid, wave, tid, lane); }
+        if (bid < SCAN_BLOCKS) { if (args.sub & 1) gdn_scan(args, lds, bid, wave, tid, lane, 0, SPL); }
         else {
+            LAS int* bucket = (LAS int*)(lds + L_BUCKET);
+            if (tid < 128) { const int n_ = tid; int bk = n_;
+                if (n_ >= 16) { const int lg = 16 + (int)(logf((float)n_ / 16.0f) / 2.0794415416798357f * 16.0f); bk = lg < 31 ? lg : 31; }
+                bucket[tid] = bk; }
+            __syncthreads();
             const int nb = G - SCAN_BLOCKS, b2 = bid - SCAN_BLOCKS;
-            constexpr int N_PS = 513, N_SS = DBATCH * KVH, N_SG = DBATCH * NH - 248;
+            constexpr int N_PS = 513, N_SS = DBATCH * KVH, N_SG = DBATCH * NH, N_ALL = N_PS + N_SS + N_SG;
             LAS float* btab = (LAS float*)(lds + L_BTAB) + wave * 160;
-            for (int it = b2; it < N_PS + N_SS + N_SG; it += nb) {
+            const bool rev = (b2 & 1) != 0;
+            const int nit = (N_ALL - b2 + nb - 1) / nb, kmid = KA_ITEMS < nit ? KA_ITEMS : nit;
+            if (args.sub & 32) { swin_output(args, (size_t)b2 * NTHR + tid, (size_t)nb * NTHR); p5_ffn_weights(args, lds, b2 * NWAVES + wave, nb * NWAVES, lane, wave, 0); p5_ffn_weights(args, lds, b2 * NWAVES + wave, nb * NWAVES, lane, wave, 1); p3_wout(args, lds, b2 * NWAVES + wave, nb * NWAVES, lane, wave); }
+            __syncthreads();
+            for (int k = 0; k < kmid; ++k) {
+                const int it = b2 + (rev ? nit - 1 - k : k) * nb;
                 if (it < N_PS) { if (args.sub & 4) swa_prompt_block(args, lds, btab, bucket, it, tid, lane, wave); }
                 else if (it < N_PS + N_SS) { if (args.sub & 2) swa_sample_item(args, lds, bucket, it - N_PS, tid, lane, wave); }
-                else { if (args.sub & 16) gdn_sample_item(args, lds, 248 + it - N_PS - N_SS, tid, lane, wave); }
+                else { if (args.sub & 16) gdn_sample_item(args, lds, it - N_PS - N_SS, tid, lane, wave); }
             }
-            if (args.sub & 32) { swin_output(args, (size_t)b2 * NTHR + tid, (size_t)nb * NTHR); p5_ffn_weights(args, lds, b2 * NWAVES + wave, nb * NWAVES, lane, wave, 0); p5_ffn_weights(args, lds, b2 * NWAVES + wave, nb * NWAVES, lane, wave, 1); }
         }
     }
     SEAM(3);
-    if (IN(4)) { gdn_out_phase(args, lds, bid, G, tid, lane, wave); }
+    if (IN(4)) {
+        if (bid < SCAN_BLOCKS) { if (args.sub & 1) gdn_scan(args, lds, bid, wave, tid, lane, SPL, NCH); }
+        else {
+            LAS int* bucket = (LAS int*)(lds + L_BUCKET);
+            if (tid < 128) { const int n_ = tid; int bk = n_;
+                if (n_ >= 16) { const int lg = 16 + (int)(logf((float)n_ / 16.0f) / 2.0794415416798357f * 16.0f); bk = lg < 31 ? lg : 31; }
+                bucket[tid] = bk; }
+            __syncthreads();
+            const int nb = G - SCAN_BLOCKS, b2 = bid - SCAN_BLOCKS;
+            constexpr int N_PS = 513, N_SS = DBATCH * KVH, N_SG = DBATCH * NH, N_ALL = N_PS + N_SS + N_SG;
+            LAS float* btab = (LAS float*)(lds + L_BTAB) + wave * 160;
+            const bool rev = (b2 & 1) != 0;
+            const int nit = (N_ALL - b2 + nb - 1) / nb, kmid = KA_ITEMS < nit ? KA_ITEMS : nit;
+            for (int k = kmid; k < nit; ++k) {
+                const int it = b2 + (rev ? nit - 1 - k : k) * nb;
+                if (it < N_PS) { if (args.sub & 4) swa_prompt_block(args, lds, btab, bucket, it, tid, lane, wave); }
+                else if (it < N_PS + N_SS) { if (args.sub & 2) swa_sample_item(args, lds, bucket, it - N_PS, tid, lane, wave); }
+                else { if (args.sub & 16) gdn_sample_item(args, lds, it - N_PS - N_SS, tid, lane, wave); }
+            }
+            if (args.sub & 64) gdn_out_phase(args, lds, b2, nb, 0, SPL, tid, lane, wave);
+        }
+    }
     SEAM(4);
-    if (IN(5)) {
+    if (IN(5)) { gdn_out_phase(args, lds, bid, G, SPL, NCH, tid, lane, wave); }
+    SEAM(5);
+    if (IN(6)) {
         pg8::Gemm g{(const pg8::bf16_t*)(args.ws + WS_XN), (const pg8::bf16_t*)(args.ws + WS_WOUT), 64, DM / 256, DM};
         pg8::StaticOrder S; S.init(64, g.nN, G, bid, g.K / 64, 5, NSPLIT);
         EpiSplit E{(bf16*)(args.ws + WS_MIXOUT), DM, (float*)(args.ws + WS_PART), TAIL_ROW0, TAIL_ROWS};
         pg8::gemm_phase<EpiSplit, pg8::AMapStd>(lds, g, S, E);
     }
-    SEAM(5);
-    if (IN(6)) { p6_rows(args, gw, NGW, lane); }
     SEAM(6);
-    if (IN(7)) {
+    if (IN(7)) { p6_rows(args, gw, NGW, lane); }
+    SEAM(7);
+    if (IN(8)) {
         pg8::Gemm g{(const pg8::bf16_t*)(args.ws + WS_XN), (const pg8::bf16_t*)(args.ws + WS_WGU), FFN_NM, DFF / 128, DM};
         pg8::StaticOrder S; S.init(g.nM, g.nN, G, bid, g.K / 64);
         EpiFfn E{(bf16*)(args.ws + WS_ACT), args.in[22], args.in[6], args.out, (LAS float*)(lds + XCH_OFF)};
         pg8::gemm_phase<EpiFfn, AMapFfn>(lds, g, S, E);
     }
-    SEAM(7);
-    if (IN(8)) {
+    SEAM(8);
+    if (IN(9)) {
         pg8::Gemm g{(const pg8::bf16_t*)(args.ws + WS_ACT), (const pg8::bf16_t*)(args.ws + WS_WDOWN), 64, DM / 256, DFF};
         pg8::StaticOrder S; S.init(64, g.nN, G, bid, g.K / 64, 5, NSPLIT);
         EpiSplit E{(bf16*)(args.ws + WS_XN), DM, (float*)(args.ws + WS_PART), TAIL_ROW0, TAIL_ROWS};
         pg8::gemm_phase<EpiSplit, pg8::AMapStd>(lds, g, S, E);
     }
-    SEAM(8);
-    if (IN(9)) { p9_rows(args, lds, tid, gw, NGW, lane); }
+    SEAM(9);
+    if (IN(10)) { p9_rows(args, lds, tid, gw, NGW, lane); }
 #undef IN
 #undef SEAM
 }
@@ -1470,7 +1566,7 @@
     if (hipMemsetAsync((char*)d_ws + WS_CTL, 0, CTL_ZERO_BYTES, stream) != hipSuccess) return;
     Args a{};
     for (int i = 0; i < 24; ++i) a.in[i] = (const float*)d_in[i];
-    a.out = (float*)d_out; a.ws = (unsigned char*)d_ws; a.sub = 63;
+    a.out = (float*)d_out; a.ws = (unsigned char*)d_ws; a.sub = 127;
 #if MK_PER_PHASE
 #ifndef REP_SUB
 #define REP_SUB 63
@@ -1478,7 +1574,7 @@
 #ifndef REP_N
 #define REP_N 1
 #endif
-    for (int p = 0; p < N_PHASES; ++p) for (int rep = 0; rep < 1 + REP_N * ((REP_MASK >> p) & 1); ++rep) { a.ph_lo = p; a.ph_hi = p + 1; a.sub = rep ? REP_SUB : 63; hipLaunchKernelGGL(mega_fwd, dim3(grid), dim3(NTHR), LDS_BYTES, stream, a); }
+    for (int p = 0; p < N_PHASES; ++p) for (int rep = 0; rep < 1 + REP_N * ((REP_MASK >> p) & 1); ++rep) { a.ph_lo = p; a.ph_hi = p + 1; a.sub = rep ? REP_SUB : 127; hipLaunchKernelGGL(mega_fwd, dim3(grid), dim3(NTHR), LDS_BYTES, stream, a); }
 #else
     a.ph_lo = 0; a.ph_hi = N_PHASES;
     hipLaunchKernelGGL(mega_fwd, dim3(grid), dim3(NTHR), LDS_BYTES, stream, a);
```

Result: faster. 2.040 ms (-2.5%).
